# Optimization experiments

Hardware: AMD Instinct MI355X
Metric: run time of the kernel (lower is better)

Reference implementation:

```python
"""Bidirectional hybrid encoder block: Griffin-style gated parallel merge of an HGRN2 bidirectional gated linear recurrence and a QK-normalised GQA with 2-D axial rotary positions, between a macaron pair of half-step SwiGLU FFNs. 16 learned meta tokens are prepended before the first layer and dropped at the end.

Inputs: x (BATCH, SEQ, D_MODEL) float32 plus the learned parameters built in setup_inputs().
Output: (BATCH, SEQ, D_MODEL).
"""
import jax, jax.numpy as jnp
from jax import lax

D_MODEL = 1024
BATCH = 1
SEQ = 16384
DEPTH = 1

N_META = 16
GRID_W = 64
CHUNK = 128
Q_BLOCK = 128
EPS = 1e-6
HG_HEADS = 4
HG_K = 128
HG_V = 128
HG_KW = HG_HEADS * HG_K
HG_VW = HG_HEADS * HG_V
AT_HEADS = 8
AT_KV_HEADS = 2
AT_HD = 64
AT_GROUP = AT_HEADS // AT_KV_HEADS
AT_W = AT_HEADS * AT_HD
AT_KVW = AT_KV_HEADS * AT_HD
ROPE_THETA = 10000.0
ROPE_AXIS = AT_HD // 2
D_FF = 2816
IN_SIZES = (HG_KW, HG_VW, HG_KW, HG_KW, HG_VW, AT_W, AT_KVW, AT_KVW, D_MODEL, D_MODEL)
D_IN = sum(IN_SIZES)


def rms_norm(x, w):
    xf = x.astype(jnp.float32)
    y = xf * lax.rsqrt(jnp.mean(xf * xf, axis=-1, keepdims=True) + EPS)
    return (y * w.astype(jnp.float32)).astype(x.dtype)


def swiglu(x, w_gate, w_up, w_down):
    return (jax.nn.silu(x @ w_gate) * (x @ w_up)) @ w_down


def split_cols(z, sizes):
    outs = []
    start = 0
    for s in sizes:
        outs.append(z[..., start:start + s])
        start += s
    return outs


def axial_rope_tables(n_real):
    rows = n_real // GRID_W
    row = jnp.repeat(jnp.arange(rows, dtype=jnp.float32), GRID_W)
    col = jnp.tile(jnp.arange(GRID_W, dtype=jnp.float32), rows)
    zeros = jnp.zeros((N_META,), jnp.float32)
    row = jnp.concatenate([zeros, row])
    col = jnp.concatenate([zeros, col])
    inv = ROPE_THETA ** (-jnp.arange(0, ROPE_AXIS, 2, dtype=jnp.float32) / ROPE_AXIS)
    ang = jnp.concatenate([row[:, None] * inv, col[:, None] * inv], axis=-1)
    return jnp.cos(ang), jnp.sin(ang)


def apply_rope(x, cos, sin):
    xf = x.astype(jnp.float32).reshape(x.shape[:-1] + (AT_HD // 2, 2))
    x1, x2 = xf[..., 0], xf[..., 1]
    c = cos[None, :, None, :]
    s = sin[None, :, None, :]
    out = jnp.stack([x1 * c - x2 * s, x1 * s + x2 * c], axis=-1).reshape(x.shape)
    return out.astype(x.dtype)


def attend(qb, k, v):
    s = jnp.einsum('bkgqd,bksd->bkgqs', qb, k, preferred_element_type=jnp.float32) * (AT_HD ** -0.5)
    p = jax.nn.softmax(s, axis=-1)
    return jnp.einsum('bkgqs,bksd->bkgqd', p.astype(v.dtype), v)


def axial_gqa(zq, zk, zv, q_norm_w, k_norm_w, cos, sin):
    B, L, _ = zq.shape
    q = rms_norm(zq.reshape(B, L, AT_HEADS, AT_HD), q_norm_w)
    k = rms_norm(zk.reshape(B, L, AT_KV_HEADS, AT_HD), k_norm_w)
    v = zv.reshape(B, L, AT_KV_HEADS, AT_HD)
    q = apply_rope(q, cos, sin)
    k = apply_rope(k, cos, sin)
    q = q.transpose(0, 2, 1, 3).reshape(B, AT_KV_HEADS, AT_GROUP, L, AT_HD)
    k = k.transpose(0, 2, 1, 3)
    v = v.transpose(0, 2, 1, 3)
    n_real = L - N_META
    n_blk = n_real // Q_BLOCK
    o_meta = attend(q[:, :, :, :N_META], k, v)
    q_real = jnp.moveaxis(q[:, :, :, N_META:].reshape(B, AT_KV_HEADS, AT_GROUP, n_blk, Q_BLOCK, AT_HD), 3, 0)
    o_real = lax.map(lambda qb: attend(qb, k, v), q_real)
    o_real = jnp.moveaxis(o_real, 0, 3).reshape(B, AT_KV_HEADS, AT_GROUP, n_real, AT_HD)
    o = jnp.concatenate([o_meta, o_real], axis=3)
    return o.transpose(0, 3, 1, 2, 4).reshape(B, L, AT_W)


def gla_chunked(q, k, v, logf):
    B, T, H, K = q.shape
    n = T // CHUNK
    def to_chunks(a):
        return a.reshape(B, n, CHUNK, H, a.shape[-1]).transpose(1, 0, 3, 2, 4)
    mask = jnp.tril(jnp.ones((CHUNK, CHUNK), dtype=bool))

    def step(S, xs):
        qc, kc, vc, lc = xs
        b = jnp.cumsum(lc, axis=2)
        o_inter = jnp.einsum('bhck,bhkv->bhcv', qc * jnp.exp(b), S)
        diff = jnp.where(mask[None, None, :, :, None], b[:, :, :, None, :] - b[:, :, None, :, :], -jnp.inf)
        attn = jnp.einsum('bhtk,bhsk,bhtsk->bhts', qc, kc, jnp.exp(diff))
        o_intra = jnp.einsum('bhts,bhsv->bhtv', attn, vc)
        b_last = b[:, :, -1:, :]
        S_new = jnp.exp(b_last[:, :, 0, :])[..., None] * S + jnp.einsum('bhsk,bhsv->bhkv', kc * jnp.exp(b_last - b), vc)
        return S_new, o_inter + o_intra

    S0 = jnp.zeros((B, H, K, v.shape[-1]), jnp.float32)
    _, o = lax.scan(step, S0, (to_chunks(q), to_chunks(k), to_chunks(v), to_chunks(logf)))
    return o.transpose(1, 0, 3, 2, 4).reshape(B, T, H, v.shape[-1])


def hgrn2_bidir(zq, zi, zf_f, zf_b, zg, lb_f, lb_b, out_norm_w):
    B, L, _ = zq.shape
    q = jax.nn.silu(zq.astype(jnp.float32)).reshape(B, L, HG_HEADS, HG_K)
    v = zi.astype(jnp.float32).reshape(B, L, HG_HEADS, HG_V)

    def gates(zf, lb):
        lb = lb.reshape(HG_HEADS, HG_K)
        kk = (1.0 - lb) * jax.nn.sigmoid(-zf.astype(jnp.float32).reshape(B, L, HG_HEADS, HG_K))
        return kk, jnp.log1p(-kk)

    k_f, lf_f = gates(zf_f, lb_f)
    k_b, lf_b = gates(zf_b, lb_b)
    n_pad = CHUNK - N_META
    pad = lambda a: jnp.pad(a, ((0, 0), (n_pad, 0), (0, 0), (0, 0)))
    flip = lambda a: jnp.flip(a, axis=1)
    q_p, v_p = pad(q), pad(v)
    o_fwd = gla_chunked(q_p, pad(k_f), v_p, pad(lf_f))
    o_bwd = flip(gla_chunked(flip(q_p), flip(pad(k_b)), flip(v_p), flip(pad(lf_b))))
    o = (o_fwd + o_bwd)[:, n_pad:]
    o = o * lax.rsqrt(jnp.mean(o * o, axis=-1, keepdims=True) + EPS) * out_norm_w.astype(jnp.float32).reshape(HG_HEADS, HG_V)
    o = o.reshape(B, L, HG_VW) * jax.nn.silu(zg.astype(jnp.float32))
    return o.astype(zq.dtype)


def setup_inputs(seed: int = 0) -> dict:
    key = jax.random.key(seed)
    ks = jax.random.split(key, 24)
    nrm = lambda k, shape, fan_in: jax.random.normal(k, shape, jnp.float32) * (fan_in ** -0.5)
    gain = lambda k, shape: 1.0 + 0.01 * jax.random.normal(k, shape, jnp.float32)
    return {
        'x': jax.random.normal(ks[0], (BATCH, SEQ, D_MODEL), jnp.float32),
        'meta_tokens': jax.random.normal(ks[1], (N_META, D_MODEL), jnp.float32),
        'ffn1_norm': gain(ks[2], (DEPTH, D_MODEL)),
        'ffn1_w_gate': nrm(ks[3], (DEPTH, D_MODEL, D_FF), D_MODEL),
        'ffn1_w_up': nrm(ks[4], (DEPTH, D_MODEL, D_FF), D_MODEL),
        'ffn1_w_down': nrm(ks[5], (DEPTH, D_FF, D_MODEL), D_FF),
        'mix_norm': gain(ks[6], (DEPTH, D_MODEL)),
        'w_in': nrm(ks[7], (DEPTH, D_MODEL, D_IN), D_MODEL),
        'hg_lb_fwd': 0.1 * jax.random.normal(ks[8], (DEPTH + 1, HG_KW), jnp.float32),
        'hg_lb_bwd': 0.1 * jax.random.normal(ks[9], (DEPTH + 1, HG_KW), jnp.float32),
        'hg_out_norm': gain(ks[10], (DEPTH, HG_VW)),
        'q_norm': gain(ks[11], (DEPTH, AT_HD)),
        'k_norm': gain(ks[12], (DEPTH, AT_HD)),
        'w_up_a': nrm(ks[13], (DEPTH, HG_VW, D_MODEL), HG_VW),
        'w_up_b': nrm(ks[14], (DEPTH, AT_W, D_MODEL), AT_W),
        'w_out': nrm(ks[15], (DEPTH, D_MODEL, D_MODEL), D_MODEL),
        'ffn2_norm': gain(ks[16], (DEPTH, D_MODEL)),
        'ffn2_w_gate': nrm(ks[17], (DEPTH, D_MODEL, D_FF), D_MODEL),
        'ffn2_w_up': nrm(ks[18], (DEPTH, D_MODEL, D_FF), D_MODEL),
        'ffn2_w_down': nrm(ks[19], (DEPTH, D_FF, D_MODEL), D_FF),
    }


def reference(x, meta_tokens, ffn1_norm, ffn1_w_gate, ffn1_w_up, ffn1_w_down, mix_norm, w_in, hg_lb_fwd, hg_lb_bwd, hg_out_norm, q_norm, k_norm, w_up_a, w_up_b, w_out, ffn2_norm, ffn2_w_gate, ffn2_w_up, ffn2_w_down):
    B, n_real, _ = x.shape
    meta = jnp.broadcast_to(meta_tokens.astype(x.dtype)[None], (B, N_META, D_MODEL))
    h = jnp.concatenate([meta, x], axis=1)
    cos, sin = axial_rope_tables(n_real)
    lb_fwd_all = jnp.cumsum(jax.nn.softmax(hg_lb_fwd.astype(jnp.float32), axis=0), axis=0)
    lb_bwd_all = jnp.cumsum(jax.nn.softmax(hg_lb_bwd.astype(jnp.float32), axis=0), axis=0)
    for layer in range(DEPTH):
        h = h + 0.5 * swiglu(rms_norm(h, ffn1_norm[layer]), ffn1_w_gate[layer], ffn1_w_up[layer], ffn1_w_down[layer])
        u = rms_norm(h, mix_norm[layer])
        z = u @ w_in[layer]
        zq_a, zi_a, zf_f, zf_b, zg_a, zq_b, zk_b, zv_b, zgate_a, zgate_b = split_cols(z, IN_SIZES)
        y_a = hgrn2_bidir(zq_a, zi_a, zf_f, zf_b, zg_a, lb_fwd_all[layer], lb_bwd_all[layer], hg_out_norm[layer])
        y_b = axial_gqa(zq_b, zk_b, zv_b, q_norm[layer], k_norm[layer], cos, sin)
        mixed = jax.nn.sigmoid(zgate_a) * (y_a @ w_up_a[layer]) + jax.nn.sigmoid(zgate_b) * (y_b @ w_up_b[layer])
        h = h + mixed @ w_out[layer]
        h = h + 0.5 * swiglu(rms_norm(h, ffn2_norm[layer]), ffn2_w_gate[layer], ffn2_w_up[layer], ffn2_w_down[layer])
    return h[:, N_META:]
```

## Files before the change

### kernel.hip

```cpp
#include <hip/hip_runtime.h>
#include <cstdio>
#include <cstdint>
#include <cmath>
namespace pg8 {
#define PG8_LAS __attribute__((address_space(3)))
typedef unsigned short bf16_t;
typedef short bf16x8 __attribute__((ext_vector_type(8)));
typedef float f32x4 __attribute__((ext_vector_type(4)));
typedef unsigned u32x4 __attribute__((ext_vector_type(4)));
constexpr int BM = 256, BK = 64, HALF = 128, HTB = HALF * BK * 2  , STAGE_BYTES = 8 * HTB, NXCD = 8, WGM = 8;

__host__ __device__ __forceinline__ int lds_byte(int r, int c) { const int st = (r >> 4) * 2 + (c >> 5), rr = r & 15, cc = c & 31, ob = rr * 64 + cc * 2; return st * 1024 + (ob ^ (((ob >> 9) & 1) << 5)); }
__host__ __device__ __forceinline__ void stage_rc(int b, int& R, int& C) { const int st = b / 1024, sb = b % 1024, swz = sb ^ (((sb >> 9) & 1) << 5); R = (st >> 1) * 16 + swz / 64; C = (st & 1) * 32 + (swz % 64) / 2; }
__host__ __device__ __forceinline__ int perm32(int rho) { const int n = rho >> 4, i = rho & 15; return 8 * (i >> 2) + 4 * n + (i & 3); }

struct Unit { int pm, pn, idx; };
struct Gemm { const bf16_t* A; const bf16_t* Bt; int M, N, K; };

struct StaticOrder {
    int nM, nN, nwg, G, c;
    __host__ __device__ void init(int M, int N, int G_, int c_) { nM = M / BM; nN = N / BM; nwg = nM * nN; G = G_; c = c_; }
    __host__ __device__ bool next(int i, Unit& u) const {
        const long L = (long)i * G + c; if (L >= nwg) return false;
        int wgid = (int)L; { const int q = nwg / NXCD, r = nwg % NXCD, xcd = wgid % NXCD, off = wgid / NXCD; wgid = (xcd < r ? xcd * (q + 1) : r * (q + 1) + (xcd - r) * q) + off; }
        const int nig = WGM * nN, gid = wgid / nig, fm = gid * WGM, gsz = (nM - fm) < WGM ? (nM - fm) : WGM;
        u.pm = fm + ((wgid % nig) % gsz); u.pn = (wgid % nig) / gsz; u.idx = i; return true;
    }
    __device__ __forceinline__ void a_ready(const Unit&) const {}
    __device__ __forceinline__ void done(const Unit&) const {}
};


constexpr int RS_UNITS = 8;
struct RsOrder : StaticOrder {
    const float* ssqp; PG8_LAS float* tab;
    __device__ __forceinline__ void prefill() const {
        const int tid = threadIdx.x, row = tid >> 1, hf = tid & 1;
        f32x4 a[RS_UNITS], b[RS_UNITS]; bool ok[RS_UNITS]; Unit u0; next(0, u0);
#pragma unroll
        for (int i = 0; i < RS_UNITS; ++i) { Unit u; ok[i] = next(i, u); if (!ok[i]) u = u0;
            const f32x4* p = (const f32x4*)(ssqp + (size_t)(u.pm * BM + row) * 16 + hf * 8); a[i] = p[0]; b[i] = p[1]; }
#pragma unroll
        for (int i = 0; i < RS_UNITS; ++i) {
            float s = ((a[i][0] + a[i][1]) + (a[i][2] + a[i][3])) + ((b[i][0] + b[i][1]) + (b[i][2] + b[i][3]));
            s += __shfl_xor(s, 1);
            if (hf == 0 && ok[i]) tab[i * BM + row] = rsqrtf(s * (1.0f / 1024.0f) + 1e-6f);
        }
        __syncthreads();
    }
    __device__ __forceinline__ void a_ready(const Unit&) const {}
};

typedef float f32x2_cv __attribute__((ext_vector_type(2))); typedef __bf16 bf16x2_cv __attribute__((ext_vector_type(2)));
__device__ __forceinline__ unsigned cvt_pk_bf16(float lo, float hi) { f32x2_cv v = {lo, hi}; bf16x2_cv b = __builtin_convertvector(v, bf16x2_cv); return __builtin_bit_cast(unsigned, b); }
typedef float f32x2 __attribute__((ext_vector_type(2)));
typedef unsigned u32x2 __attribute__((ext_vector_type(2)));
__device__ __forceinline__ float bf_lo(unsigned w) { return __uint_as_float(w << 16); }
__device__ __forceinline__ float bf_hi(unsigned w) { return __uint_as_float(w & 0xffff0000u); }
__device__ __forceinline__ float fast_sigmoid(float v) { return __builtin_amdgcn_rcpf(1.0f + __expf(-v)); }
__device__ __forceinline__ float fast_silu(float v) { return v * __builtin_amdgcn_rcpf(1.0f + __expf(-v)); }
constexpr float RMS_EPS = 1e-6f;
__device__ __forceinline__ float rstd_from(const float* ssqp, int row) {
    const f32x4* p = (const f32x4*)(ssqp + (size_t)row * 16);
    const f32x4 a = p[0], b = p[1], c = p[2], d = p[3];
    const float s = (((a[0] + a[1]) + (a[2] + a[3])) + ((b[0] + b[1]) + (b[2] + b[3]))) + (((c[0] + c[1]) + (c[2] + c[3])) + ((d[0] + d[1]) + (d[2] + d[3])));
    return rsqrtf(s * (1.0f / 1024.0f) + RMS_EPS);
}

struct EpiSwiglu {
    static constexpr bool PERM = true, AFTER_DRAIN = false, KEEP_ACC = false;
    bf16_t* O; const PG8_LAS float* tab; int ldo;
    __device__ __forceinline__ void operator()(const f32x4 (&acc)[2][2][4][2], const Unit& u, int wr, int wc, int fr, int fq) const {
        const int row0 = u.pm * BM + wr * 64 + fr, col0 = u.pn * HALF + wc * 32 + 8 * fq;
#pragma unroll
        for (int ai = 0; ai < 2; ++ai)
#pragma unroll
            for (int m = 0; m < 4; ++m) {
                const int row = row0 + ai * HALF + m * 16; const float rs = tab[u.idx * BM + ai * HALF + wr * 64 + m * 16 + fr];
                float o[8];
#pragma unroll
                for (int n = 0; n < 2; ++n)
#pragma unroll
                    for (int i = 0; i < 4; ++i) { const float g = acc[ai][0][m][n][i] * rs, up = acc[ai][1][m][n][i] * rs; o[4 * n + i] = fast_silu(g) * up; }
                u32x4 w; w.x = cvt_pk_bf16(o[0], o[1]); w.y = cvt_pk_bf16(o[2], o[3]); w.z = cvt_pk_bf16(o[4], o[5]); w.w = cvt_pk_bf16(o[6], o[7]);
                *(u32x4*)(O + (size_t)row * ldo + col0) = w;
            }
    }
};

struct EpiRes {
    static constexpr bool PERM = false, AFTER_DRAIN = false, KEEP_ACC = false;
    const float* base32; const bf16_t* base16; float* out32; bf16_t* hb; float* ssqp; float scale;
    __device__ __forceinline__ void operator()(const f32x4 (&acc)[2][2][4][2], const Unit& u, int wr, int wc, int fr, int fq) const {
        const int row0 = u.pm * BM + wr * 64 + fr, col0 = u.pn * BM + wc * 32 + 4 * fq;
#pragma unroll
        for (int ai = 0; ai < 2; ++ai)
#pragma unroll
            for (int m = 0; m < 4; ++m) {
                const int row = row0 + ai * HALF + m * 16; const size_t off = (size_t)row * 1024 + col0; float ss = 0.f;
                f32x4 b[2][2];
#pragma unroll
                for (int bj = 0; bj < 2; ++bj)
#pragma unroll
                    for (int n = 0; n < 2; ++n) {
                        if (base32) b[bj][n] = *(const f32x4*)(base32 + off + bj * HALF + n * 16);
                        else { const u32x2 w = *(const u32x2*)(base16 + off + bj * HALF + n * 16); b[bj][n] = (f32x4){bf_lo(w.x), bf_hi(w.x), bf_lo(w.y), bf_hi(w.y)}; }
                    }
#pragma unroll
                for (int bj = 0; bj < 2; ++bj)
#pragma unroll
                    for (int n = 0; n < 2; ++n) {
                        const f32x4 v = b[bj][n] + acc[ai][bj][m][n] * scale;
                        if (out32) *(f32x4*)(out32 + off + bj * HALF + n * 16) = v;
                        if (hb) { u32x2 w; w.x = cvt_pk_bf16(v[0], v[1]); w.y = cvt_pk_bf16(v[2], v[3]); *(u32x2*)(hb + off + bj * HALF + n * 16) = w; }
                        ss += (v[0] * v[0] + v[1] * v[1]) + (v[2] * v[2] + v[3] * v[3]);
                    }
                if (ssqp) { ss += __shfl_xor(ss, 16); ss += __shfl_xor(ss, 32); if (fq == 0) ssqp[(size_t)row * 16 + u.pn * 4 + wc] = ss; }
            }
    }
};

template <int CTRL> __device__ __forceinline__ float dpp_addf(float v) { return v + __builtin_bit_cast(float, __builtin_amdgcn_update_dpp(0, __builtin_bit_cast(int, v), CTRL, 0xf, 0xf, false)); }
struct EpiResT {
    static constexpr bool PERM = false, AFTER_DRAIN = true, KEEP_ACC = false;
    static constexpr int TP = 260;
    const bf16_t* base16; float* out32; bf16_t* hb; float* ssqp; float scale;
    __device__ __forceinline__ void operator()(const f32x4 (&)[2][2][4][2], const Unit&, int, int, int, int) const {}
    __device__ __forceinline__ void fused(const f32x4 (&acc)[2][2][4][2], const Unit& u, int wr, int wc, int fr, int fq, PG8_LAS unsigned char* lds, int wid, int lane) const {
        PG8_LAS float* T = (PG8_LAS float*)lds;
        const int tid = wid * 64 + lane, rr = tid >> 5, cc = (tid & 31) * 8;
#pragma unroll
        for (int ai = 0; ai < 2; ++ai) {
            const size_t g0 = (size_t)(u.pm * BM + ai * HALF + rr) * 1024 + u.pn * BM + cc;
            u32x4 bq[8];
#pragma unroll
            for (int i = 0; i < 8; ++i) bq[i] = *(const u32x4*)(base16 + g0 + (size_t)(16 * i) * 1024);
#pragma unroll
            for (int bj = 0; bj < 2; ++bj)
#pragma unroll
                for (int m = 0; m < 4; ++m)
#pragma unroll
                    for (int n = 0; n < 2; ++n) *(PG8_LAS f32x4*)(T + (wr * 64 + 16 * m + fr) * TP + bj * HALF + wc * 32 + 16 * n + 4 * fq) = acc[ai][bj][m][n];
            __syncthreads();
#pragma unroll
            for (int i = 0; i < 8; ++i) {
                const f32x4 a0 = *(const PG8_LAS f32x4*)(T + (rr + 16 * i) * TP + cc), a1 = *(const PG8_LAS f32x4*)(T + (rr + 16 * i) * TP + cc + 4);
                const u32x4 w = bq[i]; const size_t g = g0 + (size_t)(16 * i) * 1024;
                const f32x4 v0 = (f32x4){bf_lo(w.x), bf_hi(w.x), bf_lo(w.y), bf_hi(w.y)} + a0 * scale, v1 = (f32x4){bf_lo(w.z), bf_hi(w.z), bf_lo(w.w), bf_hi(w.w)} + a1 * scale;
                if (out32) { *(f32x4*)(out32 + g) = v0; *(f32x4*)(out32 + g + 4) = v1; }
                if (hb) { u32x4 o; o.x = cvt_pk_bf16(v0[0], v0[1]); o.y = cvt_pk_bf16(v0[2], v0[3]); o.z = cvt_pk_bf16(v1[0], v1[1]); o.w = cvt_pk_bf16(v1[2], v1[3]); *(u32x4*)(hb + g) = o; }
                if (ssqp) {
                    float ss = ((v0[0] * v0[0] + v0[1] * v0[1]) + (v0[2] * v0[2] + v0[3] * v0[3])) + ((v1[0] * v1[0] + v1[1] * v1[1]) + (v1[2] * v1[2] + v1[3] * v1[3]));
                    ss = dpp_addf<0xB1>(ss); ss = dpp_addf<0x4E>(ss); ss = dpp_addf<0x141>(ss);
                    if ((tid & 7) == 0) ssqp[(size_t)(u.pm * BM + ai * HALF + rr + 16 * i) * 16 + u.pn * 4 + ((tid & 31) >> 3)] = ss;
                }
            }
            __syncthreads();
        }
    }
};

struct EpiMix {
    static constexpr bool PERM = true, AFTER_DRAIN = false, KEEP_ACC = false;
    const PG8_LAS float* tab;
    bf16_t *HQ, *HV, *ZFF, *ZFB, *HG;
    bf16_t *QO; bf16_t *KB, *VB;
    bf16_t *GA, *GB;
    const float *qnw, *knw; const f32x2* ropeR; const f32x2* ropeC; float c2; const float *omlf, *omlb;
    template <int ACT>
    __device__ __forceinline__ void ew_store(const f32x4 (&acc)[2][2][4][2], const Unit& u, bf16_t* dst, int pitch, int row0, int col0, int wr, int fr, const float* oml = nullptr) const {
        float om[2][8];
        if (ACT == 3) {
#pragma unroll
            for (int bj = 0; bj < 2; ++bj) { const f32x4 a = *(const f32x4*)(oml + col0 + bj * HALF), b = *(const f32x4*)(oml + col0 + bj * HALF + 4); om[bj][0] = a[0]; om[bj][1] = a[1]; om[bj][2] = a[2]; om[bj][3] = a[3]; om[bj][4] = b[0]; om[bj][5] = b[1]; om[bj][6] = b[2]; om[bj][7] = b[3]; }
        }
#pragma unroll
        for (int ai = 0; ai < 2; ++ai)
#pragma unroll
            for (int m = 0; m < 4; ++m) {
                const int row = row0 + ai * HALF + m * 16; const float rs = tab[u.idx * BM + ai * HALF + wr * 64 + m * 16 + fr];
#pragma unroll
                for (int bj = 0; bj < 2; ++bj) {
                    float o[8];
#pragma unroll
                    for (int n = 0; n < 2; ++n)
#pragma unroll
                        for (int i = 0; i < 4; ++i) { const float v = acc[ai][bj][m][n][i] * rs;
                            if (ACT == 3) o[4 * n + i] = __builtin_amdgcn_logf(1.0f - om[bj][4 * n + i] * __builtin_amdgcn_rcpf(1.0f + __builtin_amdgcn_exp2f(v * 1.4426950408889634f)));
                            else o[4 * n + i] = (ACT == 0) ? v : ((ACT == 1) ? fast_silu(v) : fast_sigmoid(v)); }
                    u32x4 w; w.x = cvt_pk_bf16(o[0], o[1]); w.y = cvt_pk_bf16(o[2], o[3]); w.z = cvt_pk_bf16(o[4], o[5]); w.w = cvt_pk_bf16(o[6], o[7]);
                    *(u32x4*)(dst + (size_t)row * pitch + col0 + bj * HALF) = w;
                }
            }
    }
    __device__ __forceinline__ void operator()(const f32x4 (&acc)[2][2][4][2], const Unit& u, int wr, int wc, int fr, int fq) const {
        const int row0 = u.pm * BM + wr * 64 + fr; const int pn = u.pn;
        if (pn >= 13) {
            const int col0 = (pn - 13) * HALF + wc * 32 + 8 * fq;
#pragma unroll
            for (int ai = 0; ai < 2; ++ai)
#pragma unroll
                for (int m = 0; m < 4; ++m) {
                    const int row = row0 + ai * HALF + m * 16; const float rs = tab[u.idx * BM + ai * HALF + wr * 64 + m * 16 + fr];
                    float sb[8], ra[8];
#pragma unroll
                    for (int n = 0; n < 2; ++n)
#pragma unroll
                        for (int i = 0; i < 4; ++i) sb[4 * n + i] = fmaxf(fast_sigmoid(acc[ai][1][m][n][i] * rs), 1e-30f);
                    u32x4 wb; wb.x = cvt_pk_bf16(sb[0], sb[1]); wb.y = cvt_pk_bf16(sb[2], sb[3]); wb.z = cvt_pk_bf16(sb[4], sb[5]); wb.w = cvt_pk_bf16(sb[6], sb[7]);
                    const float gbr[8] = {bf_lo(wb.x), bf_hi(wb.x), bf_lo(wb.y), bf_hi(wb.y), bf_lo(wb.z), bf_hi(wb.z), bf_lo(wb.w), bf_hi(wb.w)};
#pragma unroll
                    for (int n = 0; n < 2; ++n)
#pragma unroll
                        for (int i = 0; i < 4; ++i) ra[4 * n + i] = fast_sigmoid(acc[ai][0][m][n][i] * rs) * __builtin_amdgcn_rcpf(gbr[4 * n + i]);
                    u32x4 wa; wa.x = cvt_pk_bf16(ra[0], ra[1]); wa.y = cvt_pk_bf16(ra[2], ra[3]); wa.z = cvt_pk_bf16(ra[4], ra[5]); wa.w = cvt_pk_bf16(ra[6], ra[7]);
                    *(u32x4*)(GA + (size_t)row * 1024 + col0) = wa; *(u32x4*)(GB + (size_t)row * 1024 + col0) = wb;
                }
        } else if (pn < 10) {
            bf16_t* dst; int pitch, ct, act; const float* oml = nullptr;
            if (pn < 2) { dst = HQ; pitch = 512; ct = pn; act = 1; }
            else if (pn < 4) { dst = HV; pitch = 512; ct = pn - 2; act = 0; }
            else if (pn < 6) { dst = ZFF; pitch = 512; ct = pn - 4; act = 3; oml = omlf; }
            else if (pn < 8) { dst = ZFB; pitch = 512; ct = pn - 6; act = 3; oml = omlb; }
            else { dst = HG; pitch = 512; ct = pn - 8; act = 1; }
            const int col0 = ct * BM + wc * 32 + 8 * fq;
            if (act == 0) ew_store<0>(acc, u, dst, pitch, row0, col0, wr, fr); else if (act == 1) ew_store<1>(acc, u, dst, pitch, row0, col0, wr, fr); else if (act == 2) ew_store<2>(acc, u, dst, pitch, row0, col0, wr, fr); else ew_store<3>(acc, u, dst, pitch, row0, col0, wr, fr, oml);
        } else {
            const bool isv = (pn == 12) && (wc >= 2);
            const bool isq = (pn < 12);
            bf16_t* dst; int pitch, hcol;
            if (isq) { dst = QO; pitch = 512; hcol = (4 * (pn - 10) + wc) * 64; }
            else if (!isv) { dst = KB; pitch = 128; hcol = wc * 64; }
            else { dst = VB; pitch = 128; hcol = (wc - 2) * 64; }
            const float* nw = isq ? qnw : knw; const float osc = isq ? c2 : 1.0f;
            float wgt[2][8];
#pragma unroll
            for (int bj = 0; bj < 2; ++bj)
#pragma unroll
                for (int j = 0; j < 8; ++j) wgt[bj][j] = nw[32 * bj + 8 * fq + j] * osc;
#pragma unroll
            for (int ai = 0; ai < 2; ++ai)
#pragma unroll
                for (int m = 0; m < 4; ++m) {
                    const int row = row0 + ai * HALF + m * 16; const float rs = tab[u.idx * BM + ai * HALF + wr * 64 + m * 16 + fr];
                    float x[2][8]; float ss = 0.f;
#pragma unroll
                    for (int bj = 0; bj < 2; ++bj)
#pragma unroll
                        for (int n = 0; n < 2; ++n)
#pragma unroll
                            for (int i = 0; i < 4; ++i) { const float v = acc[ai][bj][m][n][i] * rs; x[bj][4 * n + i] = v; ss += v * v; }
                    if (!isv) {
                        ss += __shfl_xor(ss, 16); ss += __shfl_xor(ss, 32);
                        const float rn = rsqrtf(ss * (1.0f / 64.0f) + RMS_EPS);
                        const int rpos = row >> 6, cpos = row & 63;
#pragma unroll
                        for (int bj = 0; bj < 2; ++bj) {
                            const f32x2* tab = (bj == 0 ? ropeR + rpos * 16 : ropeC + cpos * 16) + 4 * fq;
#pragma unroll
                            for (int pr = 0; pr < 4; ++pr) {
                                const f32x2 cs = tab[pr];
                                const float a = x[bj][2 * pr] * rn * wgt[bj][2 * pr], b = x[bj][2 * pr + 1] * rn * wgt[bj][2 * pr + 1];
                                x[bj][2 * pr] = a * cs.x - b * cs.y; x[bj][2 * pr + 1] = a * cs.y + b * cs.x;
                            }
                        }
                    }
#pragma unroll
                    for (int bj = 0; bj < 2; ++bj) {
                        u32x4 w; w.x = cvt_pk_bf16(x[bj][0], x[bj][1]); w.y = cvt_pk_bf16(x[bj][2], x[bj][3]); w.z = cvt_pk_bf16(x[bj][4], x[bj][5]); w.w = cvt_pk_bf16(x[bj][6], x[bj][7]);
                        *(u32x4*)(dst + (size_t)row * pitch + hcol + 32 * bj + 8 * fq) = w;
                    }
                }
        }
    }
};

struct EpiUp {
    static constexpr bool PERM = true, AFTER_DRAIN = false, KEEP_ACC = true;
    const bf16_t *R, *GB; bf16_t* MX;
    __device__ __forceinline__ bool keep(const Unit& u) const { return u.pn < 4; }
    __device__ __forceinline__ void operator()(f32x4 (&acc)[2][2][4][2], const Unit& u, int wr, int wc, int fr, int fq) const {
        const int z = (u.pn >= 4) ? 1 : 0; const int pm = u.pm - 64 * z, pn = u.pn - 4 * z;
        const bf16_t* G = z ? GB : R;
        const int row0 = pm * BM + wr * 64 + fr, col0 = pn * BM + wc * 32 + 8 * fq;
        u32x4 gq[16];
#define UP_OFF(it) ((size_t)(row0 + ((it) >> 3) * HALF + (((it) >> 1) & 3) * 16) * 1024 + col0 + ((it) & 1) * HALF)
#pragma unroll
        for (int it = 0; it < 4; ++it) gq[it] = *(const u32x4*)(G + UP_OFF(it));
#pragma unroll
        for (int it = 0; it < 16; ++it) {
            const int ai = it >> 3, m = (it >> 1) & 3, bj = it & 1;
            const u32x4 g = gq[it];
            if (it + 4 < 16) gq[it + 4] = *(const u32x4*)(G + UP_OFF(it + 4));
            const f32x4 g0 = {bf_lo(g.x), bf_hi(g.x), bf_lo(g.y), bf_hi(g.y)}, g1 = {bf_lo(g.z), bf_hi(g.z), bf_lo(g.w), bf_hi(g.w)};
            const f32x4 o0 = acc[ai][bj][m][0] * g0, o1 = acc[ai][bj][m][1] * g1;
            if (!z) { acc[ai][bj][m][0] = o0; acc[ai][bj][m][1] = o1; }
            else { u32x4 w; w.x = cvt_pk_bf16(o0[0], o0[1]); w.y = cvt_pk_bf16(o0[2], o0[3]); w.z = cvt_pk_bf16(o1[0], o1[1]); w.w = cvt_pk_bf16(o1[2], o1[3]);
                *(u32x4*)(MX + UP_OFF(it)) = w; }
        }
#undef UP_OFF
    }
};
struct UpOrder {
    StaticOrder so;
    __device__ void init(int G_, int c_) { so.init(16384, 1024, G_, c_); }
    __device__ bool next(int i, Unit& u) const {
        const int rounds = (so.nwg + so.G - 1) / so.G; if (i >= 2 * rounds) return false;
        Unit t; if (!so.next(i >> 1, t)) return false;
        const int z = i & 1; u.pm = t.pm + 64 * z; u.pn = t.pn + 4 * z; u.idx = i; return true;
    }
    __device__ __forceinline__ void a_ready(const Unit&) const {}
    __device__ __forceinline__ void done(const Unit&) const {}
};
template <class Epi, class Sched, bool ALIGN_EPI = false, bool SP2 = false>
__device__ __forceinline__ void gemm_phase(PG8_LAS unsigned char* lds, const Gemm g, const Sched& S, const Epi& E) {
    int tid_ = threadIdx.x; asm volatile("" : "+v"(tid_));
    const int tid = tid_, wid = __builtin_amdgcn_readfirstlane(tid >> 6), lane = tid & 63, wr = wid >> 2, wc = wid & 3, fr = lane & 15, fq = lane >> 4;
    const int K = g.K, nt = K / BK;
    unsigned voffA[2], voffB[2];
#pragma unroll
    for (int i = 0; i < 2; ++i) { int R, C; stage_rc(tid * 16 + i * 8192, R, C); const int Rb = Epi::PERM ? ((R & ~31) + perm32(R & 31)) : R;
        voffA[i] = (unsigned)(R * K + C) * 2u; voffB[i] = (unsigned)(Rb * K + C) * 2u; }
    const size_t kstep = (size_t)(BK * 2);
    const size_t hstep = (size_t)HALF * K * 2;
    const size_t tstep = 2 * hstep;
    const unsigned ldsw = (unsigned)wid * 1024u;
    const int aoff = lds_byte(wr * 64 + fr, fq * 8), boff = lds_byte(wc * 32 + fr, fq * 8);
#define PG8_SA(b, h) (((b) * 2 + (h)) * HTB)
#define PG8_SB(b, h) ((4 + (b) * 2 + (h)) * HTB)
#define PG8_STAGE(bufoff, gbase, voff) do { _Pragma("unroll") for (int _i = 0; _i < 2; ++_i) \
        __builtin_amdgcn_global_load_lds((const unsigned*)((const char*)(gbase) + (voff)[_i]), (PG8_LAS unsigned*)(lds + (bufoff) + ldsw + _i * 8192), 16, 0, 0); } while (0)
#define PG8_LDA(dst, b, h) do { _Pragma("unroll") for (int m = 0; m < 4; ++m) _Pragma("unroll") for (int k = 0; k < 2; ++k) dst[m][k] = *(const PG8_LAS bf16x8*)(lds + PG8_SA(b, h) + aoff + m * 2048 + k * 1024); } while (0)
#define PG8_LDB(dst, b, h) do { _Pragma("unroll") for (int n = 0; n < 2; ++n) _Pragma("unroll") for (int k = 0; k < 2; ++k) dst[n][k] = *(const PG8_LAS bf16x8*)(lds + PG8_SB(b, h) + boff + n * 2048 + k * 1024); } while (0)
#define PG8_MMA(ai, bj, At, Bt) do { __builtin_amdgcn_s_setprio(1); _Pragma("unroll") for (int m = 0; m < 4; ++m) _Pragma("unroll") for (int n = 0; n < 2; ++n) _Pragma("unroll") for (int k = 0; k < 2; ++k) \
        acc[ai][bj][m][n] = __builtin_amdgcn_mfma_f32_16x16x32_bf16(Bt[n][k], At[m][k], acc[ai][bj][m][n], 0, 0, 0); __builtin_amdgcn_s_setprio(0); } while (0)
#define PG8_WAIT_V(n) asm volatile("s_waitcnt vmcnt(" #n ")" ::: "memory")
#define PG8_WAIT_L(n) asm volatile("s_waitcnt lgkmcnt(" #n ")" ::: "memory")
#define PG8_BAR __builtin_amdgcn_s_barrier()
#define PG8_SCHED __builtin_amdgcn_sched_barrier(0)
    Unit cur, nxt; int ui = 0;
    if (!S.next(0, cur)) return;
    f32x4 acc[2][2][4][2];
#pragma unroll
    for (int a = 0; a < 2; ++a)
#pragma unroll
        for (int b = 0; b < 2; ++b)
#pragma unroll
            for (int m = 0; m < 4; ++m)
#pragma unroll
                for (int n = 0; n < 2; ++n) acc[a][b][m][n] = (f32x4){0.f, 0.f, 0.f, 0.f};
    bf16x8 At[4][2], B0[2][2], B1[2][2];
    const char* cA = (const char*)g.A + (size_t)cur.pm * tstep; const char* cB = (const char*)g.Bt + (size_t)cur.pn * tstep;
    S.a_ready(cur);
    if constexpr (SP2) {
        PG8_STAGE(PG8_SB(0, 0), cB, voffB); PG8_STAGE(PG8_SB(0, 1), cB + hstep, voffB); PG8_STAGE(PG8_SA(0, 0), cA, voffA); PG8_STAGE(PG8_SA(0, 1), cA + hstep, voffA);
        if (wr == 1) PG8_BAR;
        PG8_WAIT_V(2); PG8_BAR;
        PG8_STAGE(PG8_SB(1, 0), cB + kstep, voffB); PG8_STAGE(PG8_SB(1, 1), cB + hstep + kstep, voffB);
        PG8_WAIT_V(4); PG8_BAR;
    } else {
        PG8_STAGE(PG8_SB(0, 0), cB, voffB); PG8_STAGE(PG8_SA(0, 0), cA, voffA); PG8_STAGE(PG8_SB(0, 1), cB + hstep, voffB); PG8_STAGE(PG8_SA(0, 1), cA + hstep, voffA);
        if (wr == 1) PG8_BAR;
        PG8_WAIT_V(4); PG8_BAR;
        PG8_STAGE(PG8_SB(1, 0), cB + kstep, voffB); PG8_STAGE(PG8_SA(1, 0), cA + kstep, voffA); PG8_STAGE(PG8_SB(1, 1), cB + hstep + kstep, voffB);
        PG8_WAIT_V(6); PG8_BAR;
    }
    for (;;) {
        const bool has_next = S.next(ui + 1, nxt);
        const char* nA = has_next ? (const char*)g.A + (size_t)nxt.pm * tstep : cA; const char* nB = has_next ? (const char*)g.Bt + (size_t)nxt.pn * tstep : cB;
        for (int t = 0; t < nt; t += 2) {
            const bool last = (t == nt - 2);
            const char* a1 = cA + (size_t)(t + 1) * kstep;
            const char* a2 = last ? nA : cA + (size_t)(t + 2) * kstep; const char* b2 = last ? nB : cB + (size_t)(t + 2) * kstep;
            const char* a3 = a2 + kstep; const char* b3 = b2 + kstep;
            if (last && has_next) S.a_ready(nxt);
            const bool fin = SP2 && last && !has_next;
#define PG8_WVF(nn, nf) do { if (fin) { PG8_WAIT_V(nf); } else { PG8_WAIT_V(nn); } } while (0)
            if constexpr (SP2) {
            PG8_LDB(B0, 0, 0); PG8_LDB(B1, 0, 1); PG8_SCHED; PG8_LDA(At, 0, 0); PG8_STAGE(PG8_SA(1, 0), a1, voffA); PG8_STAGE(PG8_SA(1, 1), a1 + hstep, voffA);
            PG8_WAIT_V(8); PG8_WAIT_L(0); PG8_BAR; PG8_MMA(0, 0, At, B0); PG8_MMA(0, 1, At, B1); PG8_BAR; PG8_SCHED;
            PG8_LDA(At, 0, 1); if (!fin) { PG8_STAGE(PG8_SB(0, 0), b2, voffB); PG8_STAGE(PG8_SB(0, 1), b2 + hstep, voffB); }
            PG8_WVF(6, 2); PG8_WAIT_L(0); PG8_BAR; PG8_MMA(1, 0, At, B0); PG8_MMA(1, 1, At, B1); PG8_BAR; PG8_SCHED;
            PG8_LDB(B0, 1, 0); PG8_LDB(B1, 1, 1); PG8_SCHED; PG8_LDA(At, 1, 0); if (!fin) { PG8_STAGE(PG8_SA(0, 0), a2, voffA); PG8_STAGE(PG8_SA(0, 1), a2 + hstep, voffA); }
            PG8_WVF(8, 0); PG8_WAIT_L(0); PG8_BAR; PG8_MMA(0, 0, At, B0); PG8_MMA(0, 1, At, B1); PG8_BAR; PG8_SCHED;
            PG8_LDA(At, 1, 1); if (!fin) { PG8_STAGE(PG8_SB(1, 0), b3, voffB); PG8_STAGE(PG8_SB(1, 1), b3 + hstep, voffB); }
            PG8_WVF(6, 0); PG8_WAIT_L(0); PG8_BAR; PG8_MMA(1, 0, At, B0); PG8_MMA(1, 1, At, B1); PG8_BAR; PG8_SCHED;
            } else {
            PG8_LDB(B0, 0, 0); PG8_SCHED; PG8_LDA(At, 0, 0); PG8_STAGE(PG8_SA(1, 1), a1 + hstep, voffA);
            PG8_WAIT_L(8); PG8_BAR; PG8_WAIT_L(0); PG8_MMA(0, 0, At, B0); PG8_BAR; PG8_SCHED;
            PG8_LDB(B1, 0, 1); PG8_STAGE(PG8_SB(0, 0), b2, voffB);
            PG8_BAR; PG8_WAIT_L(0); PG8_MMA(0, 1, At, B1); PG8_BAR;
            PG8_LDA(At, 0, 1); PG8_STAGE(PG8_SA(0, 0), a2, voffA);
            PG8_BAR; PG8_WAIT_L(0); PG8_MMA(1, 0, At, B0); PG8_BAR; PG8_SCHED;
            PG8_STAGE(PG8_SB(0, 1), b2 + hstep, voffB);
            PG8_WAIT_V(6); PG8_BAR; PG8_MMA(1, 1, At, B1); PG8_BAR;
            PG8_LDB(B0, 1, 0); PG8_SCHED; PG8_LDA(At, 1, 0); PG8_STAGE(PG8_SA(0, 1), a2 + hstep, voffA);
            PG8_WAIT_L(8); PG8_BAR; PG8_WAIT_L(0); PG8_MMA(0, 0, At, B0); PG8_BAR; PG8_SCHED;
            PG8_LDB(B1, 1, 1); PG8_STAGE(PG8_SB(1, 0), b3, voffB);
            PG8_BAR; PG8_WAIT_L(0); PG8_MMA(0, 1, At, B1); PG8_BAR;
            PG8_LDA(At, 1, 1); PG8_STAGE(PG8_SA(1, 0), a3, voffA);
            PG8_BAR; PG8_WAIT_L(0); PG8_MMA(1, 0, At, B0); PG8_BAR; PG8_SCHED;
            PG8_STAGE(PG8_SB(1, 1), b3 + hstep, voffB);
            PG8_WAIT_V(6); PG8_BAR; PG8_MMA(1, 1, At, B1); PG8_BAR;
            }
        }
        if constexpr (ALIGN_EPI) { if (wr == 0) PG8_BAR; }
        if constexpr (!Epi::AFTER_DRAIN) { E(acc, cur, wr, wc, fr, fq); S.done(cur); }
        bool keep_acc = false; if constexpr (Epi::KEEP_ACC) keep_acc = E.keep(cur);
        if (!has_next) break;
        if (!keep_acc)
#pragma unroll
        for (int a = 0; a < 2; ++a)
#pragma unroll
            for (int b = 0; b < 2; ++b)
#pragma unroll
                for (int m = 0; m < 4; ++m)
#pragma unroll
                    for (int n = 0; n < 2; ++n) acc[a][b][m][n] = (f32x4){0.f, 0.f, 0.f, 0.f};
        cur = nxt; cA = nA; cB = nB; ++ui;
        if constexpr (ALIGN_EPI) { if (wr == 1) PG8_BAR; }
    }
    PG8_WAIT_V(0);
    if constexpr (!ALIGN_EPI) { if (wr == 0) PG8_BAR; }
    PG8_BAR;
    if constexpr (Epi::AFTER_DRAIN) { E.fused(acc, cur, wr, wc, fr, fq, lds, wid, lane); S.done(cur); }
#undef PG8_SA
#undef PG8_SB
#undef PG8_STAGE
#undef PG8_LDA
#undef PG8_LDB
#undef PG8_MMA
#undef PG8_WAIT_V
#undef PG8_WAIT_L
#undef PG8_BAR
#undef PG8_SCHED
#undef PG8_WVF
}
}
namespace attn_body {
using bf16=unsigned short;
__device__ __forceinline__ unsigned short f2bf16(float f){unsigned u=__builtin_bit_cast(unsigned,f);return (unsigned short)((u+0x7fffu+((u>>16)&1u))>>16);}
using bf16x8=__attribute__((ext_vector_type(8)))short;
using s16x4=__attribute__((ext_vector_type(4)))short;
using f32x16=__attribute__((ext_vector_type(16)))float;
using u32x4=__attribute__((ext_vector_type(4)))unsigned;
constexpr int D=64,QP=512,KP=128;
constexpr int NW=8,QBLK=32,QB=QBLK*NW,KVBLK=64;
constexpr int NT=258;
constexpr int ATTN_UNIT_ROWS=QB;
__device__ __forceinline__ int crow(int r,int hi){return (r&3)+8*(r>>2)+4*hi;}
#define SBAR() __builtin_amdgcn_sched_barrier(0)
__device__ __forceinline__ void cmask(f32x16&p0,f32x16&p1,int jb){
  const float NEG=-INFINITY;
  if(jb==2){
    #pragma unroll
    for(int r=8;r<16;++r)p0[r]=NEG;
    #pragma unroll
    for(int r=0;r<16;++r)p1[r]=NEG;
  } else if(jb==3){
    #pragma unroll
    for(int r=0;r<16;++r){p0[r]=NEG;p1[r]=NEG;}
  }
}

constexpr int NSLOT=3, SLOTB=8192;
constexpr int LDS_K=0, LDS_V=NSLOT*SLOTB, LDS_WS=2*NSLOT*SLOTB, LDS_OST=LDS_WS+NW*64*4, LDS_BYTES=LDS_OST+NW*4096;
constexpr float C2=0.125f*1.4426950408889634f;
__device__ __forceinline__ void glds16(const void*gsrc,unsigned lds_dst){unsigned keep;
  asm volatile("s_mov_b32 %0, m0\n\ts_mov_b32 m0, %2\n\ts_nop 0\n\tglobal_load_lds_dwordx4 %1, off\n\ts_mov_b32 m0, %0":"=&s"(keep):"v"(gsrc),"s"(lds_dst):"memory");}
__device__ __forceinline__ float max3f(float a,float b,float c){float r;asm("v_max3_f32 %0, %1, %2, %3":"=v"(r):"v"(a),"v"(b),"v"(c));return r;}
__device__ __forceinline__ float max2f(float a,float b){float r;asm("v_max_f32_e32 %0, %1, %2":"=v"(r):"v"(a),"v"(b));return r;}
__device__ __forceinline__ float fadd_s(float a,float b){float r;asm("v_add_f32_e32 %0, %1, %2":"=v"(r):"v"(a),"v"(b));return r;}
__device__ __forceinline__ float fsub_s(float a,float b){float r;asm("v_sub_f32_e32 %0, %1, %2":"=v"(r):"v"(a),"v"(b));return r;}
typedef float f32x2_t __attribute__((ext_vector_type(2))); typedef __bf16 bf16x2_t __attribute__((ext_vector_type(2)));
__device__ __forceinline__ unsigned cvtpk_s(float lo,float hi){f32x2_t v={lo,hi};bf16x2_t b=__builtin_convertvector(v,bf16x2_t);return __builtin_bit_cast(unsigned,b);}
#define WAIT_BAR(N) asm volatile("s_waitcnt vmcnt(" #N ") lgkmcnt(0)\n\ts_barrier":::"memory")

__device__ __forceinline__ void qkt(f32x16&p0,f32x16&p1,const char*Kslot,const bf16x8*qr,const f32x16&negm,int r32,int hi){
  const char*kb=Kslot+hi*1024+r32*16;
  #pragma unroll
  for(int d0=0;d0<4;++d0){
    const bf16x8 b0=*reinterpret_cast<const bf16x8*>(kb+d0*2048);
    const bf16x8 b1=*reinterpret_cast<const bf16x8*>(kb+d0*2048+512);
    if(d0==0){p0=__builtin_amdgcn_mfma_f32_32x32x16_bf16(b0,qr[0],negm,0,0,0);p1=__builtin_amdgcn_mfma_f32_32x32x16_bf16(b1,qr[0],negm,0,0,0);}
    else{p0=__builtin_amdgcn_mfma_f32_32x32x16_bf16(b0,qr[d0],p0,0,0,0);p1=__builtin_amdgcn_mfma_f32_32x32x16_bf16(b1,qr[d0],p1,0,0,0);}}
}
typedef __attribute__((address_space(3))) const char* lds_cptr;
typedef short v4i16_t __attribute__((ext_vector_type(4)));
__device__ __forceinline__ void kload8(bf16x8*kf,lds_cptr kp){
  kf[0]=*(const __attribute__((address_space(3))) bf16x8*)(kp);      kf[1]=*(const __attribute__((address_space(3))) bf16x8*)(kp+512);
  kf[2]=*(const __attribute__((address_space(3))) bf16x8*)(kp+2048); kf[3]=*(const __attribute__((address_space(3))) bf16x8*)(kp+2560);
  kf[4]=*(const __attribute__((address_space(3))) bf16x8*)(kp+4096); kf[5]=*(const __attribute__((address_space(3))) bf16x8*)(kp+4608);
  kf[6]=*(const __attribute__((address_space(3))) bf16x8*)(kp+6144); kf[7]=*(const __attribute__((address_space(3))) bf16x8*)(kp+6656);
}
__device__ __forceinline__ void kload2(bf16x8*kf,lds_cptr kp,int j){ kf[2*j]=*(const __attribute__((address_space(3))) bf16x8*)(kp+j*2048); kf[2*j+1]=*(const __attribute__((address_space(3))) bf16x8*)(kp+j*2048+512); }
__device__ __forceinline__ s16x4 vtr(lds_cptr p){ return __builtin_bit_cast(s16x4,__builtin_amdgcn_ds_read_tr16_b64_v4i16((__attribute__((address_space(3))) v4i16_t*)p)); }
__device__ __forceinline__ float rowmax(const f32x16&p0,const f32x16&p1){
  float a=max3f(p0[0],p0[1],p1[0]),b=max3f(p0[2],p0[3],p1[1]);a=max3f(a,p1[2],p1[3]);
  #pragma unroll
  for(int r=4;r<16;r+=4){a=max3f(a,p0[r],p0[r+1]);b=max3f(b,p0[r+2],p0[r+3]);a=max3f(a,p1[r],p1[r+1]);b=max3f(b,p1[r+2],p1[r+3]);}
  const float m=max2f(a,b);
  auto rr=__builtin_amdgcn_permlane32_swap(__float_as_uint(m),__float_as_uint(m),false,false);
  return max2f(__uint_as_float(rr[0]),__uint_as_float(rr[1]));
}
__device__ __forceinline__ void pv(f32x16*o,int vb,bf16x8 pa0,bf16x8 pa1,bf16x8 pa2,bf16x8 pa3){
  #pragma unroll
  for(int d0=0;d0<2;++d0){s16x4 lo[4],hi[4];
    #pragma unroll
    for(int ks=0;ks<4;++ks){
      asm volatile("ds_read_b64_tr_b16 %0,%1 offset:%c2":"=&v"(lo[ks]):"v"(vb),"i"(d0*4096+ks*1024):"memory");
      asm volatile("ds_read_b64_tr_b16 %0,%1 offset:%c2":"=&v"(hi[ks]):"v"(vb),"i"(d0*4096+ks*1024+512):"memory");}
    asm volatile("s_waitcnt lgkmcnt(0)":::"memory");SBAR();
    #define PK(k) (bf16x8){lo[k][0],lo[k][1],lo[k][2],lo[k][3],hi[k][0],hi[k][1],hi[k][2],hi[k][3]}
    o[d0]=__builtin_amdgcn_mfma_f32_32x32x16_bf16(pa0,PK(0),o[d0],0,0,0);
    o[d0]=__builtin_amdgcn_mfma_f32_32x32x16_bf16(pa1,PK(1),o[d0],0,0,0);
    o[d0]=__builtin_amdgcn_mfma_f32_32x32x16_bf16(pa2,PK(2),o[d0],0,0,0);
    o[d0]=__builtin_amdgcn_mfma_f32_32x32x16_bf16(pa3,PK(3),o[d0],0,0,0);
    #undef PK
  }
}

#ifndef ATTN_STORE16
#define ATTN_STORE16(p,v) (*(u32x4*)(p)=(v))
#endif
template<int THRL> __device__ __forceinline__ void attn_unit(int h,int qb,const bf16*Q,const bf16*__restrict__ K,const bf16*__restrict__ V,bf16*O,char*shm){
  int tid_=threadIdx.x; asm volatile("":"+v"(tid_));
  const int tid=tid_,lane=tid&63,r32=lane&31,hi=lane>>5; const int wid=__builtin_amdgcn_readfirstlane(tid>>6);
  const int q0=qb*QB; const int kvh=h>>2;
  const bf16*Qw=Q+(long)(q0+wid*QBLK)*QP+h*D;
  const bf16*Kh=K+kvh*D,*Vh=V+kvh*D;
  const unsigned lds0=(unsigned)(uintptr_t)shm;
  float*wsf=(float*)(shm+LDS_WS)+wid*64;
  const bf16*ksrc=Kh+(long)lane*KP+wid*8;
  const bf16*vsrc=Vh+(long)(16*(wid&3)+(lane>>2))*KP+(wid>>2)*32+(lane&3)*8;
  const unsigned kdst=lds0+LDS_K+wid*1024, vdst=lds0+LDS_V+wid*1024;
  #define DMA_K(t,slot) glds16(ksrc+(long)(t)*KVBLK*KP,(unsigned)__builtin_amdgcn_readfirstlane(kdst+(slot)))
  #define DMA_V(t,slot) glds16(vsrc+(long)(t)*KVBLK*KP,(unsigned)__builtin_amdgcn_readfirstlane(vdst+(slot)))
  const int vb0=(int)(lds0+LDS_V)+((lane>>4)&1)*32+(lane&3)*8+(4*hi+((lane&15)>>2))*64;
  const char*Kbase=shm+LDS_K; bf16x8 kf[8];
  const lds_cptr shm3=(lds_cptr)shm; const lds_cptr kp0=shm3+LDS_K+hi*1024+r32*16; const lds_cptr vp0=shm3+LDS_V+((lane>>4)&1)*32+(lane&3)*8+(4*hi+((lane&15)>>2))*64;
  DMA_K(0,0);DMA_V(0,0);DMA_K(1,SLOTB);
  bf16x8 qr[4];
  #pragma unroll
  for(int d0=0;d0<4;++d0)qr[d0]=*reinterpret_cast<const bf16x8*>(&Qw[(long)r32*QP+d0*16+hi*8]);
  float mhat=0.f,l_reg=0.f;f32x16 o[2];o[0]=f32x16{};o[1]=f32x16{};f32x16 negm=f32x16{};asm volatile("":"+v"(negm));
  #define CMASK(P0,P1,t) do{int jb_=(t)-(NT-4); if(jb_>=2)cmask(P0,P1,jb_);}while(0)
  bool resc=false;
  #define START(P0,P1) do{ const float rm=rowmax(P0,P1); resc=false; \
    { const float dl=rm; mhat=fadd_s(mhat,dl); \
      _Pragma("unroll") for(int r=0;r<16;++r){P0[r]=fsub_s(P0[r],dl);P1[r]=fsub_s(P1[r],dl);} \
      _Pragma("unroll") for(int r=0;r<16;++r)negm[r]=-mhat; asm volatile("":"+v"(negm)); } \
    _Pragma("unroll") for(int r=0;r<16;++r)P0[r]=__builtin_amdgcn_exp2f(P0[r]); }while(0)
  #define RESC() do{ if(resc){ asm volatile("s_waitcnt lgkmcnt(0)":::"memory"); \
      _Pragma("unroll") for(int d_=0;d_<2;++d_) _Pragma("unroll") for(int r=0;r<16;++r)o[d_][r]*=wsf[crow(r,hi)]; } }while(0)
  f32x16 pA0,pA1,pB0,pB1;
  int sl_prev=0,sl_cur=0,sl_next=SLOTB;
  #define ROT() do{sl_prev=sl_cur;sl_cur=sl_next;sl_next=(sl_next==(NSLOT-1)*SLOTB)?0:sl_next+SLOTB;}while(0)
  DMA_K(2,2*SLOTB);
  WAIT_BAR(3);
  qkt(pA0,pA1,Kbase,qr,negm,r32,hi);asm volatile("s_nop 15\n\ts_nop 7":"+v"(pA0),"+v"(pA1));CMASK(pA0,pA1,0);
  START(pA0,pA1);
  _Pragma("unroll") for(int r=0;r<16;++r)pA1[r]=__builtin_amdgcn_exp2f(pA1[r]);
  WAIT_BAR(0);
  DMA_K(3,0);DMA_V(1,SLOTB);
  ROT();
  kload8(kf,kp0+sl_cur);
  WAIT_BAR(2);
  s16x4 vlo[8],vhi[8]; u32x4 pw0,pw1,pw2,pw3;
  #define PKW(P,B) cvtpk_s(P[B],P[B+1])
  #define PAF(k) __builtin_bit_cast(bf16x8,pw##k)
  #define VFR(i) (bf16x8){vlo[i][0],vlo[i][1],vlo[i][2],vlo[i][3],vhi[i][0],vhi[i][1],vhi[i][2],vhi[i][3]}
  #define PIN(x) asm volatile("":"+v"(x))
  #define MX3(a,b,c) __builtin_fmaxf(__builtin_fmaxf((a),(b)),(c))
  #define GAPA(MF,A0,A1,A2,A3,W0,W1,PW) do{ MF; sacc+=A0; sacc+=A1; sacc+=A2; sacc+=A3; PIN(sacc); W0; W1; PIN(PW); SBAR(); }while(0)
  #define EX(v) __builtin_amdgcn_exp2f(v)
  #define GAPB(MF,X,B) do{ MF; X[B]=EX(X[B]); X[B+1]=EX(X[B+1]); X[B+2]=EX(X[B+2]); X[B+3]=EX(X[B+3]); PIN(X); SBAR(); }while(0)
  #define VRD(i) do{ vlo[i]=vtr(vp_+(((i)>>2)*4096+((i)&3)*1024)); vhi[i]=vtr(vp_+(((i)>>2)*4096+((i)&3)*1024+512)); }while(0)
  #define KRD(G,j) do{ if(G){ kload2(kf,kp0+sl_next,j); SBAR(); } }while(0)
  #define STEP(C0,C1,P0,P1,t,GK,GV,GL) do{ SBAR(); \
    const lds_cptr vp_=vp0+sl_prev; \
    VRD(0); SBAR(); float sacc=(P0[0]+P0[1]); \
    GAPA(C0=__builtin_amdgcn_mfma_f32_32x32x16_bf16(kf[0],qr[0],negm,0,0,0), P0[2],P0[3],P0[4],P0[5],     pw0[0]=PKW(P0,0), pw0[1]=PKW(P0,2), pw0); \
    VRD(4); SBAR(); GAPA(C1=__builtin_amdgcn_mfma_f32_32x32x16_bf16(kf[1],qr[0],negm,0,0,0), P0[6],P0[7],P0[8],P0[9],     pw0[2]=PKW(P0,4), pw0[3]=PKW(P0,6), pw0); \
    VRD(1); SBAR(); GAPA(C0=__builtin_amdgcn_mfma_f32_32x32x16_bf16(kf[2],qr[1],C0,0,0,0),   P0[10],P0[11],P0[12],P0[13], pw1[0]=PKW(P0,8), pw1[1]=PKW(P0,10), pw1); \
    VRD(5); SBAR(); GAPA(C1=__builtin_amdgcn_mfma_f32_32x32x16_bf16(kf[3],qr[1],C1,0,0,0),   P0[14],P0[15],P1[0],P1[1],   pw1[2]=PKW(P0,12),pw1[3]=PKW(P0,14), pw1); \
    VRD(2); SBAR(); GAPA(C0=__builtin_amdgcn_mfma_f32_32x32x16_bf16(kf[4],qr[2],C0,0,0,0),   P1[2],P1[3],P1[4],P1[5],     pw2[0]=PKW(P1,0), pw2[1]=PKW(P1,2), pw2); \
    VRD(6); SBAR(); GAPA(C1=__builtin_amdgcn_mfma_f32_32x32x16_bf16(kf[5],qr[2],C1,0,0,0),   P1[6],P1[7],P1[8],P1[9],     pw2[2]=PKW(P1,4), pw2[3]=PKW(P1,6), pw2); \
    VRD(3); SBAR(); GAPA(C0=__builtin_amdgcn_mfma_f32_32x32x16_bf16(kf[6],qr[3],C0,0,0,0),   P1[10],P1[11],P1[12],P1[13], pw3[0]=PKW(P1,8), pw3[1]=PKW(P1,10), pw3); \
    VRD(7); SBAR(); GAPA(C1=__builtin_amdgcn_mfma_f32_32x32x16_bf16(kf[7],qr[3],C1,0,0,0),   P1[14],P1[15],0.f,0.f,       pw3[2]=PKW(P1,12),pw3[3]=PKW(P1,14), pw3); \
    l_reg+=sacc; \
    if(GK){DMA_K((t)+3,sl_cur);} if(GV){DMA_V((t)+1,sl_next);} \
    CMASK(C0,C1,t); \
    { float a=MX3(C0[0],C0[1],C1[0]),b=MX3(C0[2],C0[3],C1[1]); a=MX3(a,C1[2],C1[3]); \
      _Pragma("unroll") for(int r=4;r<16;r+=4){a=MX3(a,C0[r],C0[r+1]);b=MX3(b,C0[r+2],C0[r+3]);a=MX3(a,C1[r],C1[r+1]);b=MX3(b,C1[r+2],C1[r+3]);} \
      float rm=__builtin_fmaxf(a,b); { auto rr=__builtin_amdgcn_permlane32_swap(__float_as_uint(rm),__float_as_uint(rm),false,false); rm=__builtin_fmaxf(__uint_as_float(rr[0]),__uint_as_float(rr[1])); } \
      resc=false; \
      if(__builtin_expect(__any(rm>(float)THRL),0)){ const float dl=__builtin_fmaxf(rm,0.f); mhat+=dl; \
        _Pragma("unroll") for(int r=0;r<16;++r){C0[r]-=dl;C1[r]-=dl;} \
        _Pragma("unroll") for(int r=0;r<16;++r)negm[r]=-mhat; asm volatile("":"+v"(negm)); \
        const float f=__builtin_amdgcn_exp2f(-dl); l_reg*=f; if(hi==0)wsf[r32]=f; resc=true; } } \
    SBAR(); \
    GAPB(o[0]=__builtin_amdgcn_mfma_f32_32x32x16_bf16(PAF(0),VFR(0),o[0],0,0,0), C0,0); \
    GAPB(o[1]=__builtin_amdgcn_mfma_f32_32x32x16_bf16(PAF(0),VFR(4),o[1],0,0,0), C0,4); \
    KRD(GL,0); GAPB(o[0]=__builtin_amdgcn_mfma_f32_32x32x16_bf16(PAF(1),VFR(1),o[0],0,0,0), C0,8); \
    KRD(GL,1); GAPB(o[1]=__builtin_amdgcn_mfma_f32_32x32x16_bf16(PAF(1),VFR(5),o[1],0,0,0), C0,12); \
    KRD(GL,2); GAPB(o[0]=__builtin_amdgcn_mfma_f32_32x32x16_bf16(PAF(2),VFR(2),o[0],0,0,0), C1,0); \
    KRD(GL,3); GAPB(o[1]=__builtin_amdgcn_mfma_f32_32x32x16_bf16(PAF(2),VFR(6),o[1],0,0,0), C1,4); \
    GAPB(o[0]=__builtin_amdgcn_mfma_f32_32x32x16_bf16(PAF(3),VFR(3),o[0],0,0,0), C1,8); \
    GAPB(o[1]=__builtin_amdgcn_mfma_f32_32x32x16_bf16(PAF(3),VFR(7),o[1],0,0,0), C1,12); \
    }while(0)
  int t=1;
  #undef CMASK
  #define CMASK(P0,P1,t) do{}while(0)
  for(;t+5<NT;t+=2){
    STEP(pB0,pB1,pA0,pA1,t,true,true,true);     WAIT_BAR(2); RESC(); ROT();
    STEP(pA0,pA1,pB0,pB1,t+1,true,true,true);   WAIT_BAR(2); RESC(); ROT();
  }
  #undef CMASK
  #define CMASK(P0,P1,t) do{int jb_=(t)-(NT-4); if(jb_>=2)cmask(P0,P1,jb_);}while(0)
  #define ENDW(tt) do{ if((tt)+3<NT){WAIT_BAR(2);} else if((tt)+2<NT){WAIT_BAR(1);} else {WAIT_BAR(0);} }while(0)
  for(;t+1<NT;t+=2){
    STEP(pB0,pB1,pA0,pA1,t,(t+3<NT),(t+1<NT),(t+1<NT));       ENDW(t);   RESC(); ROT();
    STEP(pA0,pA1,pB0,pB1,t+1,(t+4<NT),(t+2<NT),(t+2<NT));     ENDW(t+1); RESC(); ROT();
  }
  STEP(pB0,pB1,pA0,pA1,NT-1,false,false,false); RESC();
  { float sacc=pB0[0]+pB0[1]; _Pragma("unroll") for(int r=2;r<16;++r)sacc+=pB0[r]; _Pragma("unroll") for(int r=0;r<16;++r)sacc+=pB1[r]; l_reg+=sacc;
    pw0=(u32x4){PKW(pB0,0),PKW(pB0,2),PKW(pB0,4),PKW(pB0,6)};pw1=(u32x4){PKW(pB0,8),PKW(pB0,10),PKW(pB0,12),PKW(pB0,14)};pw2=(u32x4){PKW(pB1,0),PKW(pB1,2),PKW(pB1,4),PKW(pB1,6)};pw3=(u32x4){PKW(pB1,8),PKW(pB1,10),PKW(pB1,12),PKW(pB1,14)};
    SBAR(); pv(o,vb0+sl_cur,PAF(0),PAF(1),PAF(2),PAF(3)); }
  #undef PKW
  #undef PAF
  #undef VFR
  #undef PIN
  #undef MX3
  #undef GAPA
  #undef GAPB
  #undef EX
  #undef VRD
  #undef KRD
  #undef STEP
  #undef ENDW
  {auto rr=__builtin_amdgcn_permlane32_swap(__float_as_uint(l_reg),__float_as_uint(l_reg),false,false);l_reg=__uint_as_float(rr[0])+__uint_as_float(rr[1]);}
  if(hi==0)wsf[32+r32]=l_reg;asm volatile("s_waitcnt lgkmcnt(0)":::"memory");
  float rli[16];
  #pragma unroll
  for(int r=0;r<16;++r)rli[r]=__builtin_amdgcn_rcpf(wsf[32+crow(r,hi)]);
  bf16*Ow=O+(long)(q0+wid*QBLK)*QP+h*D;
  { bf16*stg=(bf16*)(shm+LDS_OST)+wid*2048;
    #pragma unroll
    for(int r=0;r<16;++r){const int orow=crow(r,hi);
      #pragma unroll
      for(int d0=0;d0<2;++d0)stg[orow*64+d0*32+r32]=f2bf16(o[d0][r]*rli[r]);}
    asm volatile("s_waitcnt lgkmcnt(0)":::"memory");
    #pragma unroll
    for(int i=0;i<4;++i){const int row=i*8+(lane>>3),ch=lane&7; const u32x4 v=*(const u32x4*)(stg+row*64+ch*8); ATTN_STORE16(Ow+(long)row*QP+ch*8,v);} }
  asm volatile("s_waitcnt lgkmcnt(0)\n\ts_barrier":::"memory");
  #undef DMA_K
  #undef DMA_V
  #undef CMASK
  #undef START
  #undef RESC
  #undef ROT
}
__device__ __forceinline__ void attn_unit_fixed(float mref,int h,int qb,const bf16*Q,const bf16*__restrict__ K,const bf16*__restrict__ V,bf16*O,char*shm){
  int tid_=threadIdx.x; asm volatile("":"+v"(tid_));
  const int tid=tid_,lane=tid&63,r32=lane&31,hi=lane>>5; const int wid=__builtin_amdgcn_readfirstlane(tid>>6);
  const int q0=qb*QB; const int kvh=h>>2;
  const bf16*Qw=Q+(long)(q0+wid*QBLK)*QP+h*D;
  const bf16*Kh=K+kvh*D,*Vh=V+kvh*D;
  const unsigned lds0=(unsigned)(uintptr_t)shm;
  float*wsf=(float*)(shm+LDS_WS)+wid*64;
  const bf16*ksrc=Kh+(long)lane*KP+wid*8;
  const bf16*vsrc=Vh+(long)(16*(wid&3)+(lane>>2))*KP+(wid>>2)*32+(lane&3)*8;
  const unsigned kdst=lds0+LDS_K+wid*1024, vdst=lds0+LDS_V+wid*1024;
  #define DMA_K(t,slot) glds16(ksrc+(long)(t)*KVBLK*KP,(unsigned)__builtin_amdgcn_readfirstlane(kdst+(slot)))
  #define DMA_V(t,slot) glds16(vsrc+(long)(t)*KVBLK*KP,(unsigned)__builtin_amdgcn_readfirstlane(vdst+(slot)))
  const int vb0=(int)(lds0+LDS_V)+((lane>>4)&1)*32+(lane&3)*8+(4*hi+((lane&15)>>2))*64;
  const char*Kbase=shm+LDS_K; bf16x8 kf[8];
  const lds_cptr shm3=(lds_cptr)shm; const lds_cptr kp0=shm3+LDS_K+hi*1024+r32*16; const lds_cptr vp0=shm3+LDS_V+((lane>>4)&1)*32+(lane&3)*8+(4*hi+((lane&15)>>2))*64;
  DMA_K(0,0);DMA_V(0,0);DMA_K(1,SLOTB);
  bf16x8 qr[4];
  #pragma unroll
  for(int d0=0;d0<4;++d0)qr[d0]=*reinterpret_cast<const bf16x8*>(&Qw[(long)r32*QP+d0*16+hi*8]);
  f32x16 o[2];o[0]=f32x16{};o[1]=f32x16{};float l_reg=0.f;f32x16 negm;
  #pragma unroll
  for(int r=0;r<16;++r)negm[r]=-mref;
  asm volatile("":"+v"(negm));
  #define CMASK(P0,P1,t) do{int jb_=(t)-(NT-4); if(jb_>=2)cmask(P0,P1,jb_);}while(0)
  #define START(P0,P1) do{ _Pragma("unroll") for(int r=0;r<16;++r)P0[r]=__builtin_amdgcn_exp2f(P0[r]); }while(0)
  f32x16 pA0,pA1,pB0,pB1;
  int sl_prev=0,sl_cur=0,sl_next=SLOTB;
  #define ROT() do{sl_prev=sl_cur;sl_cur=sl_next;sl_next=(sl_next==(NSLOT-1)*SLOTB)?0:sl_next+SLOTB;}while(0)
  DMA_K(2,2*SLOTB);
  WAIT_BAR(3);
  qkt(pA0,pA1,Kbase,qr,negm,r32,hi);asm volatile("s_nop 15\n\ts_nop 7":"+v"(pA0),"+v"(pA1));CMASK(pA0,pA1,0);
  START(pA0,pA1);
  _Pragma("unroll") for(int r=0;r<16;++r)pA1[r]=__builtin_amdgcn_exp2f(pA1[r]);
  WAIT_BAR(0);
  DMA_K(3,0);DMA_V(1,SLOTB);
  ROT();
  kload8(kf,kp0+sl_cur);
  WAIT_BAR(2);
  s16x4 vlo[8],vhi[8]; u32x4 pw0,pw1,pw2,pw3;
  #define PKW(P,B) cvtpk_s(P[B],P[B+1])
  #define PAF(k) __builtin_bit_cast(bf16x8,pw##k)
  #define VFR(i) (bf16x8){vlo[i][0],vlo[i][1],vlo[i][2],vlo[i][3],vhi[i][0],vhi[i][1],vhi[i][2],vhi[i][3]}
  #define PIN(x) asm volatile("":"+v"(x))
  #define MX3(a,b,c) __builtin_fmaxf(__builtin_fmaxf((a),(b)),(c))
  #define GAPA(MF,A0,A1,A2,A3,W0,W1,PW) do{ MF; sacc+=A0; sacc+=A1; sacc+=A2; sacc+=A3; PIN(sacc); W0; W1; PIN(PW); SBAR(); }while(0)
  #define EX(v) __builtin_amdgcn_exp2f(v)
  #define GAPB(MF,X,B) do{ MF; X[B]=EX(X[B]); X[B+1]=EX(X[B+1]); X[B+2]=EX(X[B+2]); X[B+3]=EX(X[B+3]); PIN(X); SBAR(); }while(0)
  #define VRD(i) do{ vlo[i]=vtr(vp_+(((i)>>2)*4096+((i)&3)*1024)); vhi[i]=vtr(vp_+(((i)>>2)*4096+((i)&3)*1024+512)); }while(0)
  #define KRD(G,j) do{ if(G){ kload2(kf,kp0+sl_next,j); SBAR(); } }while(0)
  #define STEP(C0,C1,P0,P1,t,GK,GV,GL) do{ SBAR(); \
    if(GK){DMA_K((t)+3,sl_cur);} if(GV){DMA_V((t)+1,sl_next);} \
    const lds_cptr vp_=vp0+sl_prev; \
    VRD(0); SBAR(); float sacc=(P0[0]+P0[1]); \
    GAPA(C0=__builtin_amdgcn_mfma_f32_32x32x16_bf16(kf[0],qr[0],negm,0,0,0), P0[2],P0[3],P0[4],P0[5],     pw0[0]=PKW(P0,0), pw0[1]=PKW(P0,2), pw0); \
    VRD(4); SBAR(); GAPA(C1=__builtin_amdgcn_mfma_f32_32x32x16_bf16(kf[1],qr[0],negm,0,0,0), P0[6],P0[7],P0[8],P0[9],     pw0[2]=PKW(P0,4), pw0[3]=PKW(P0,6), pw0); \
    VRD(1); SBAR(); GAPA(C0=__builtin_amdgcn_mfma_f32_32x32x16_bf16(kf[2],qr[1],C0,0,0,0),   P0[10],P0[11],P0[12],P0[13], pw1[0]=PKW(P0,8), pw1[1]=PKW(P0,10), pw1); \
    VRD(5); SBAR(); GAPA(C1=__builtin_amdgcn_mfma_f32_32x32x16_bf16(kf[3],qr[1],C1,0,0,0),   P0[14],P0[15],P1[0],P1[1],   pw1[2]=PKW(P0,12),pw1[3]=PKW(P0,14), pw1); \
    VRD(2); SBAR(); GAPA(C0=__builtin_amdgcn_mfma_f32_32x32x16_bf16(kf[4],qr[2],C0,0,0,0),   P1[2],P1[3],P1[4],P1[5],     pw2[0]=PKW(P1,0), pw2[1]=PKW(P1,2), pw2); \
    VRD(6); SBAR(); GAPA(C1=__builtin_amdgcn_mfma_f32_32x32x16_bf16(kf[5],qr[2],C1,0,0,0),   P1[6],P1[7],P1[8],P1[9],     pw2[2]=PKW(P1,4), pw2[3]=PKW(P1,6), pw2); \
    VRD(3); SBAR(); GAPA(C0=__builtin_amdgcn_mfma_f32_32x32x16_bf16(kf[6],qr[3],C0,0,0,0),   P1[10],P1[11],P1[12],P1[13], pw3[0]=PKW(P1,8), pw3[1]=PKW(P1,10), pw3); \
    VRD(7); SBAR(); GAPA(C1=__builtin_amdgcn_mfma_f32_32x32x16_bf16(kf[7],qr[3],C1,0,0,0),   P1[14],P1[15],0.f,0.f,       pw3[2]=PKW(P1,12),pw3[3]=PKW(P1,14), pw3); \
    l_reg+=sacc; \
    CMASK(C0,C1,t); \
    SBAR(); \
    GAPB(o[0]=__builtin_amdgcn_mfma_f32_32x32x16_bf16(PAF(0),VFR(0),o[0],0,0,0), C0,0); \
    GAPB(o[1]=__builtin_amdgcn_mfma_f32_32x32x16_bf16(PAF(0),VFR(4),o[1],0,0,0), C0,4); \
    KRD(GL,0); GAPB(o[0]=__builtin_amdgcn_mfma_f32_32x32x16_bf16(PAF(1),VFR(1),o[0],0,0,0), C0,8); \
    KRD(GL,1); GAPB(o[1]=__builtin_amdgcn_mfma_f32_32x32x16_bf16(PAF(1),VFR(5),o[1],0,0,0), C0,12); \
    KRD(GL,2); GAPB(o[0]=__builtin_amdgcn_mfma_f32_32x32x16_bf16(PAF(2),VFR(2),o[0],0,0,0), C1,0); \
    KRD(GL,3); GAPB(o[1]=__builtin_amdgcn_mfma_f32_32x32x16_bf16(PAF(2),VFR(6),o[1],0,0,0), C1,4); \
    GAPB(o[0]=__builtin_amdgcn_mfma_f32_32x32x16_bf16(PAF(3),VFR(3),o[0],0,0,0), C1,8); \
    GAPB(o[1]=__builtin_amdgcn_mfma_f32_32x32x16_bf16(PAF(3),VFR(7),o[1],0,0,0), C1,12); \
    }while(0)
  int t=1;
  #undef CMASK
  #define CMASK(P0,P1,t) do{}while(0)
  for(;t+5<NT;t+=2){
    STEP(pB0,pB1,pA0,pA1,t,true,true,true);     WAIT_BAR(2); ROT();
    STEP(pA0,pA1,pB0,pB1,t+1,true,true,true);   WAIT_BAR(2); ROT();
  }
  #undef CMASK
  #define CMASK(P0,P1,t) do{int jb_=(t)-(NT-4); if(jb_>=2)cmask(P0,P1,jb_);}while(0)
  #define ENDW(tt) do{ if((tt)+3<NT){WAIT_BAR(2);} else if((tt)+2<NT){WAIT_BAR(1);} else {WAIT_BAR(0);} }while(0)
  for(;t+1<NT;t+=2){
    STEP(pB0,pB1,pA0,pA1,t,(t+3<NT),(t+1<NT),(t+1<NT));       ENDW(t);   ROT();
    STEP(pA0,pA1,pB0,pB1,t+1,(t+4<NT),(t+2<NT),(t+2<NT));     ENDW(t+1); ROT();
  }
  STEP(pB0,pB1,pA0,pA1,NT-1,false,false,false);
  {
    pw0=(u32x4){PKW(pB0,0),PKW(pB0,2),PKW(pB0,4),PKW(pB0,6)};pw1=(u32x4){PKW(pB0,8),PKW(pB0,10),PKW(pB0,12),PKW(pB0,14)};pw2=(u32x4){PKW(pB1,0),PKW(pB1,2),PKW(pB1,4),PKW(pB1,6)};pw3=(u32x4){PKW(pB1,8),PKW(pB1,10),PKW(pB1,12),PKW(pB1,14)};
    { float sacc=pB0[0]+pB0[1]; _Pragma("unroll") for(int r=2;r<16;++r)sacc+=pB0[r]; _Pragma("unroll") for(int r=0;r<16;++r)sacc+=pB1[r]; l_reg+=sacc; }
    SBAR(); pv(o,vb0+sl_cur,PAF(0),PAF(1),PAF(2),PAF(3)); }
  #undef PKW
  #undef PAF
  #undef VFR
  #undef PIN
  #undef MX3
  #undef GAPA
  #undef GAPB
  #undef EX
  #undef VRD
  #undef KRD
  #undef STEP
  #undef ENDW
  {auto rr=__builtin_amdgcn_permlane32_swap(__float_as_uint(l_reg),__float_as_uint(l_reg),false,false);l_reg=__uint_as_float(rr[0])+__uint_as_float(rr[1]);}
  if(hi==0)wsf[32+r32]=l_reg;asm volatile("s_waitcnt lgkmcnt(0)":::"memory");
  float rli[16];
  #pragma unroll
  for(int r=0;r<16;++r)rli[r]=__builtin_amdgcn_rcpf(wsf[32+crow(r,hi)]);
  bf16*Ow=O+(long)(q0+wid*QBLK)*QP+h*D;
  { bf16*stg=(bf16*)(shm+LDS_OST)+wid*2048;
    #pragma unroll
    for(int r=0;r<16;++r){const int orow=crow(r,hi);
      #pragma unroll
      for(int d0=0;d0<2;++d0)stg[orow*64+d0*32+r32]=f2bf16(o[d0][r]*rli[r]);}
    asm volatile("s_waitcnt lgkmcnt(0)":::"memory");
    #pragma unroll
    for(int i=0;i<4;++i){const int row=i*8+(lane>>3),ch=lane&7; const u32x4 v=*(const u32x4*)(stg+row*64+ch*8); ATTN_STORE16(Ow+(long)row*QP+ch*8,v);} }
  asm volatile("s_waitcnt lgkmcnt(0)\n\ts_barrier":::"memory");
  #undef DMA_K
  #undef DMA_V
  #undef CMASK
  #undef START
  #undef ROT
}


__device__ __forceinline__ void attn_unit_fixed2(float mref,int h,int qb,const bf16*Q,const bf16*__restrict__ K,const bf16*__restrict__ V,bf16*O,char*shm){
  constexpr int NT=257;
  int tid_=threadIdx.x; asm volatile("":"+v"(tid_));
  const int tid=tid_,lane=tid&63,r32=lane&31,hi=lane>>5; const int wid=__builtin_amdgcn_readfirstlane(tid>>6);
  const int q0=qb*QB; const int kvh=h>>2;
  constexpr int NS2=4, LDS_V2=NS2*SLOTB, LDS_WS2=2*NS2*SLOTB, LDS_OST2=LDS_WS2+NW*64*4;
  const bf16*Qw=Q+(long)(q0+wid*QBLK)*QP+h*D;
  const bf16*Kh=K+kvh*D,*Vh=V+kvh*D;
  const unsigned lds0=(unsigned)(uintptr_t)shm;
  float*wsf=(float*)(shm+LDS_WS2)+wid*64;
  const bf16*ksrc=Kh+(long)lane*KP+wid*8;
  const bf16*vsrc=Vh+(long)(16*(wid&3)+(lane>>2))*KP+(wid>>2)*32+(lane&3)*8;
  const unsigned kdst=lds0+LDS_K+wid*1024, vdst=lds0+LDS_V2+wid*1024;
  #define DMA_K(t,slot) glds16(ksrc+(long)(t)*KVBLK*KP,(unsigned)__builtin_amdgcn_readfirstlane(kdst+(slot)))
  #define DMA_V(t,slot) glds16(vsrc+(long)(t)*KVBLK*KP,(unsigned)__builtin_amdgcn_readfirstlane(vdst+(slot)))
  const int vb0=(int)(lds0+LDS_V2)+((lane>>4)&1)*32+(lane&3)*8+(4*hi+((lane&15)>>2))*64;
  const char*Kbase=shm+LDS_K; bf16x8 kf[8];
  const lds_cptr shm3=(lds_cptr)shm; const lds_cptr kp0=shm3+LDS_K+hi*1024+r32*16; const lds_cptr vp0=shm3+LDS_V2+((lane>>4)&1)*32+(lane&3)*8+(4*hi+((lane&15)>>2))*64;
  DMA_K(0,0);DMA_V(0,0);DMA_K(1,SLOTB);
  bf16x8 qr[4];
  #pragma unroll
  for(int d0=0;d0<4;++d0)qr[d0]=*reinterpret_cast<const bf16x8*>(&Qw[(long)r32*QP+d0*16+hi*8]);
  f32x16 o[2];o[0]=f32x16{};o[1]=f32x16{};float l_reg=0.f;f32x16 negm;
  #pragma unroll
  for(int r=0;r<16;++r)negm[r]=-mref;
  asm volatile("":"+v"(negm));
  #define CMASK(P0,P1,t) do{ if((t)==NT-1)cmask(P0,P1,2); }while(0)
  #define START(P0,P1) do{ _Pragma("unroll") for(int r=0;r<16;++r)P0[r]=__builtin_amdgcn_exp2f(P0[r]); }while(0)
  f32x16 pA0,pA1,pB0,pB1;
  int sl_prev=0,sl_cur=0,sl_next=SLOTB;
  #define ROT() do{sl_prev=sl_cur;sl_cur=sl_next;sl_next=(sl_next==(NS2-1)*SLOTB)?0:sl_next+SLOTB;}while(0)
  DMA_K(2,2*SLOTB);DMA_K(3,3*SLOTB);DMA_V(1,SLOTB);
  WAIT_BAR(5);
  qkt(pA0,pA1,Kbase,qr,negm,r32,hi);asm volatile("s_nop 15\n\ts_nop 7":"+v"(pA0),"+v"(pA1));CMASK(pA0,pA1,0);
  START(pA0,pA1);
  _Pragma("unroll") for(int r=0;r<16;++r)pA1[r]=__builtin_amdgcn_exp2f(pA1[r]);
  WAIT_BAR(0);
  ROT();
  kload8(kf,kp0+sl_cur);
  asm volatile("s_waitcnt lgkmcnt(0)\n\ts_barrier":::"memory");
  s16x4 vlo[8],vhi[8]; u32x4 pw0,pw1,pw2,pw3;
  #define PKW(P,B) cvtpk_s(P[B],P[B+1])
  #define PAF(k) __builtin_bit_cast(bf16x8,pw##k)
  #define VFR(i) (bf16x8){vlo[i][0],vlo[i][1],vlo[i][2],vlo[i][3],vhi[i][0],vhi[i][1],vhi[i][2],vhi[i][3]}
  #define PIN(x) asm volatile("":"+v"(x))
  #define MX3(a,b,c) __builtin_fmaxf(__builtin_fmaxf((a),(b)),(c))
  #define GAPA(MF,A0,A1,A2,A3,W0,W1,PW) do{ MF; sacc+=A0; sacc+=A1; sacc+=A2; sacc+=A3; PIN(sacc); W0; W1; PIN(PW); SBAR(); }while(0)
  #define EX(v) __builtin_amdgcn_exp2f(v)
  #define GAPB(MF,X,B) do{ MF; X[B]=EX(X[B]); X[B+1]=EX(X[B+1]); X[B+2]=EX(X[B+2]); X[B+3]=EX(X[B+3]); PIN(X); SBAR(); }while(0)
  #define VRD(i) do{ vlo[i]=vtr(vp_+(((i)>>2)*4096+((i)&3)*1024)); vhi[i]=vtr(vp_+(((i)>>2)*4096+((i)&3)*1024+512)); }while(0)
  #define KRD(G,j) do{ if(G){ kload2(kf,kp0+sl_next,j); SBAR(); } }while(0)
  #define STEP(C0,C1,P0,P1,t,GK,GV,GL) do{ SBAR(); \
    if(GK){DMA_K((t)+3,sl_prev);} if(GV){DMA_V((t)+1,sl_next);} \
    const lds_cptr vp_=vp0+sl_prev; \
    VRD(0); SBAR(); float sacc=(P0[0]+P0[1]); \
    GAPA(C0=__builtin_amdgcn_mfma_f32_32x32x16_bf16(kf[0],qr[0],negm,0,0,0), P0[2],P0[3],P0[4],P0[5],     pw0[0]=PKW(P0,0), pw0[1]=PKW(P0,2), pw0); \
    VRD(4); SBAR(); GAPA(C1=__builtin_amdgcn_mfma_f32_32x32x16_bf16(kf[1],qr[0],negm,0,0,0), P0[6],P0[7],P0[8],P0[9],     pw0[2]=PKW(P0,4), pw0[3]=PKW(P0,6), pw0); \
    VRD(1); SBAR(); GAPA(C0=__builtin_amdgcn_mfma_f32_32x32x16_bf16(kf[2],qr[1],C0,0,0,0),   P0[10],P0[11],P0[12],P0[13], pw1[0]=PKW(P0,8), pw1[1]=PKW(P0,10), pw1); \
    VRD(5); SBAR(); GAPA(C1=__builtin_amdgcn_mfma_f32_32x32x16_bf16(kf[3],qr[1],C1,0,0,0),   P0[14],P0[15],P1[0],P1[1],   pw1[2]=PKW(P0,12),pw1[3]=PKW(P0,14), pw1); \
    VRD(2); SBAR(); GAPA(C0=__builtin_amdgcn_mfma_f32_32x32x16_bf16(kf[4],qr[2],C0,0,0,0),   P1[2],P1[3],P1[4],P1[5],     pw2[0]=PKW(P1,0), pw2[1]=PKW(P1,2), pw2); \
    VRD(6); SBAR(); GAPA(C1=__builtin_amdgcn_mfma_f32_32x32x16_bf16(kf[5],qr[2],C1,0,0,0),   P1[6],P1[7],P1[8],P1[9],     pw2[2]=PKW(P1,4), pw2[3]=PKW(P1,6), pw2); \
    VRD(3); SBAR(); GAPA(C0=__builtin_amdgcn_mfma_f32_32x32x16_bf16(kf[6],qr[3],C0,0,0,0),   P1[10],P1[11],P1[12],P1[13], pw3[0]=PKW(P1,8), pw3[1]=PKW(P1,10), pw3); \
    VRD(7); SBAR(); GAPA(C1=__builtin_amdgcn_mfma_f32_32x32x16_bf16(kf[7],qr[3],C1,0,0,0),   P1[14],P1[15],0.f,0.f,       pw3[2]=PKW(P1,12),pw3[3]=PKW(P1,14), pw3); \
    l_reg+=sacc; \
    CMASK(C0,C1,t); \
    SBAR(); \
    GAPB(o[0]=__builtin_amdgcn_mfma_f32_32x32x16_bf16(PAF(0),VFR(0),o[0],0,0,0), C0,0); \
    GAPB(o[1]=__builtin_amdgcn_mfma_f32_32x32x16_bf16(PAF(0),VFR(4),o[1],0,0,0), C0,4); \
    KRD(GL,0); GAPB(o[0]=__builtin_amdgcn_mfma_f32_32x32x16_bf16(PAF(1),VFR(1),o[0],0,0,0), C0,8); \
    KRD(GL,1); GAPB(o[1]=__builtin_amdgcn_mfma_f32_32x32x16_bf16(PAF(1),VFR(5),o[1],0,0,0), C0,12); \
    KRD(GL,2); GAPB(o[0]=__builtin_amdgcn_mfma_f32_32x32x16_bf16(PAF(2),VFR(2),o[0],0,0,0), C1,0); \
    KRD(GL,3); GAPB(o[1]=__builtin_amdgcn_mfma_f32_32x32x16_bf16(PAF(2),VFR(6),o[1],0,0,0), C1,4); \
    GAPB(o[0]=__builtin_amdgcn_mfma_f32_32x32x16_bf16(PAF(3),VFR(3),o[0],0,0,0), C1,8); \
    GAPB(o[1]=__builtin_amdgcn_mfma_f32_32x32x16_bf16(PAF(3),VFR(7),o[1],0,0,0), C1,12); \
    }while(0)
  int t=1;
  #undef CMASK
  #define CMASK(P0,P1,t) do{}while(0)
  for(;t+5<NT;t+=2){
    STEP(pB0,pB1,pA0,pA1,t,true,true,true);     ROT();
    STEP(pA0,pA1,pB0,pB1,t+1,true,true,true);   WAIT_BAR(0); ROT();
  }
  #undef CMASK
  #define CMASK(P0,P1,t) do{ if((t)==NT-1)cmask(P0,P1,2); }while(0)
  for(;t+1<NT;t+=2){
    STEP(pB0,pB1,pA0,pA1,t,(t+3<NT),(t+1<NT),(t+1<NT));       ROT();
    STEP(pA0,pA1,pB0,pB1,t+1,(t+4<NT),(t+2<NT),(t+2<NT));     WAIT_BAR(0); ROT();
  }
  {
    pw0=(u32x4){PKW(pA0,0),PKW(pA0,2),PKW(pA0,4),PKW(pA0,6)};pw1=(u32x4){PKW(pA0,8),PKW(pA0,10),PKW(pA0,12),PKW(pA0,14)};pw2=(u32x4){PKW(pA1,0),PKW(pA1,2),PKW(pA1,4),PKW(pA1,6)};pw3=(u32x4){PKW(pA1,8),PKW(pA1,10),PKW(pA1,12),PKW(pA1,14)};
    { float sacc=pA0[0]+pA0[1]; _Pragma("unroll") for(int r=2;r<16;++r)sacc+=pA0[r]; _Pragma("unroll") for(int r=0;r<16;++r)sacc+=pA1[r]; l_reg+=sacc; }
    SBAR(); pv(o,vb0+sl_prev,PAF(0),PAF(1),PAF(2),PAF(3)); }
  #undef PKW
  #undef PAF
  #undef VFR
  #undef PIN
  #undef MX3
  #undef GAPA
  #undef GAPB
  #undef EX
  #undef VRD
  #undef KRD
  #undef STEP
  {auto rr=__builtin_amdgcn_permlane32_swap(__float_as_uint(l_reg),__float_as_uint(l_reg),false,false);l_reg=__uint_as_float(rr[0])+__uint_as_float(rr[1]);}
  if(hi==0)wsf[32+r32]=l_reg;asm volatile("s_waitcnt lgkmcnt(0)":::"memory");
  float rli[16];
  #pragma unroll
  for(int r=0;r<16;++r)rli[r]=__builtin_amdgcn_rcpf(wsf[32+crow(r,hi)]);
  bf16*Ow=O+(long)(q0+wid*QBLK)*QP+h*D;
  { bf16*stg=(bf16*)(shm+LDS_OST2)+wid*2048;
    #pragma unroll
    for(int r=0;r<16;++r){const int orow=crow(r,hi);
      #pragma unroll
      for(int d0=0;d0<2;++d0)stg[orow*64+d0*32+r32]=f2bf16(o[d0][r]*rli[r]);}
    asm volatile("s_waitcnt lgkmcnt(0)":::"memory");
    #pragma unroll
    for(int i=0;i<4;++i){const int row=i*8+(lane>>3),ch=lane&7; const u32x4 v=*(const u32x4*)(stg+row*64+ch*8); ATTN_STORE16(Ow+(long)row*QP+ch*8,v);} }
  asm volatile("s_waitcnt lgkmcnt(0)\n\ts_barrier":::"memory");
  #undef DMA_K
  #undef DMA_V
  #undef CMASK
  #undef START
  #undef ROT
}


constexpr int ATTN_LDS_BYTES=LDS_BYTES;
struct AttnTensors { const bf16* Q; const bf16* K; const bf16* V; bf16* O; const float* qgain; const float* kgain; };
template<int THRL=8> __device__ __forceinline__ void attn_phase(char*lds,const AttnTensors&T,int vcu,int G){
  float gq=__builtin_fabsf(T.qgain[threadIdx.x&63]),gk=__builtin_fabsf(T.kgain[threadIdx.x&63]);
  #pragma unroll
  for(int o=1;o<64;o<<=1){gq=__builtin_fmaxf(gq,__shfl_xor(gq,o));gk=__builtin_fmaxf(gk,__shfl_xor(gk,o));}
  const float mref=__uint_as_float(__builtin_amdgcn_readfirstlane(__float_as_uint(C2*64.0f*gq*gk*1.001f+0.01f)));
  const bool fixed=mref<48.0f;
  const bool bal=(G==256);
  for(int k=0;;++k){
    int h,qb;
    if(bal){ if(k>=2)break; h=vcu>>5; qb=(vcu&31)+32*k; }
    else { const int u=vcu+k*G; if(u>=512)break; h=u>>6; qb=u&63; }
    if(fixed) attn_unit_fixed2(mref,h,qb,T.Q,T.K,T.V,T.O,lds); else attn_unit<THRL>(h,qb,T.Q,T.K,T.V,T.O,lds);
  }
}
#undef SBAR
#undef WAIT_BAR
}

constexpr int NWAVES = 8;
#ifndef MK_N_LAUNCHES
#define MK_N_LAUNCHES 1
#endif
constexpr int N_PHASES = 11;
constexpr int N_LAUNCHES = MK_N_LAUNCHES;
static_assert(N_LAUNCHES == 1 || N_LAUNCHES == N_PHASES, "MK_N_LAUNCHES is 1 or 11");

constexpr int M = 16384, DM = 1024, NMETA = 16, DFF = 2816, NGU = 2 * DFF, NIN = 5376;
constexpr int HGW = 512;
constexpr int HROWS = M + 128;

constexpr size_t MiB = 1u << 20;
constexpr size_t WS_CTL = 0, CTL_ZERO_BYTES = 1 * MiB;
constexpr size_t WS_MISC = 1 * MiB;
constexpr size_t MISC_ROPER = 0, MISC_ROPEC = 32768, MISC_OMLF = 40960, MISC_OMLB = 43008, MISC_METAB = 45056, MISC_SSQ0M = 77824, MISC_ACTM = 78848, MISC_H1M = 168960, MISC_H1MB = 234496,
                 MISC_SSQM = 267264, MISC_DF = 271360, MISC_DB = 535552, MISC_END = 799744;
static_assert(MISC_END <= 2 * MiB, "misc");
constexpr size_t WS_SSQ0 = 3 * MiB, WS_SSQ1 = 4 * MiB, WS_SSQ2 = 5 * MiB;
constexpr size_t WS_W = 6 * MiB;
constexpr size_t W_GU1 = 0, W_D1 = 11534336, W_IN = 17301504, W_UP = 28311552, W_OUT = 30408704, W_GU2 = 32505856, W_D2 = 44040192, W_END = 49807360;
constexpr size_t WS_HB = WS_W + W_END;
constexpr size_t WS_Z = WS_HB + (size_t)M * DM * 2;
constexpr size_t Z_HQ = 0, Z_QO = 16908288, Z_HV = 33685504, Z_ZFF = 50593792, Z_ZFB = 67502080, Z_HG = 84410368, Z_KB = 101318656, Z_VB = 105545728, Z_GA = 109772800, Z_GB = 143327232, Z_END = 176881664;
constexpr size_t WS_END = WS_Z + Z_END;
static_assert(Z_QO == Z_HQ + (size_t)HROWS * HGW * 2 && Z_HV == Z_QO + (size_t)M * HGW * 2 && Z_ZFF == Z_HV + (size_t)HROWS * HGW * 2 && Z_KB == Z_HG + (size_t)HROWS * HGW * 2 && Z_GA == Z_VB + (size_t)HROWS * 128 * 2 &&
              Z_END == Z_GB + (size_t)M * DM * 2 && WS_END <= 268435456 && (size_t)M * DFF * 2 <= Z_END && (size_t)M * DM * 2 <= Z_ZFB - Z_HV, "d_ws map");
constexpr int CW_TMO = 0, CW_CODE = 1, CW_BAR = 4096;

constexpr int RING_OFF = 0, RING_BYTES = 131072;
constexpr int HL_QH = 0, HL_KH = 32768, HL_VT = 65536, HL_ST = 100352, HL_TOT = 135168, HL_ER = 143360, HL_SSQ = 143872, HL_END = 144896;
constexpr int HL_PITCH = 272;
constexpr int OX_PITCH = 132;
constexpr int RS_OFF = 144896;
constexpr int LDSCTL_OFF = 153088, MISC_OFF = LDSCTL_OFF + 320;
constexpr int LDS_BYTES = 154112;
static_assert(HL_END <= RS_OFF && RS_OFF + pg8::RS_UNITS * 1024 <= LDSCTL_OFF && (M / 256) * (NGU / 256) <= pg8::RS_UNITS * 256 && RING_BYTES <= RS_OFF && MISC_OFF + 128 <= LDS_BYTES && 128 * OX_PITCH * 4 <= HL_ST, "LDS map");

#define GAS __attribute__((address_space(1)))
#define LAS __attribute__((address_space(3)))
typedef unsigned short bf16;
typedef unsigned v4u __attribute__((ext_vector_type(4)));
typedef float f32x4 __attribute__((ext_vector_type(4)));
typedef float f32x2 __attribute__((ext_vector_type(2)));
typedef float f32x16 __attribute__((ext_vector_type(16)));
typedef short bf16x8 __attribute__((ext_vector_type(8)));
typedef short s16x4 __attribute__((ext_vector_type(4)));
typedef GAS unsigned gu32;
#define RLX_AGENT __ATOMIC_RELAXED, __HIP_MEMORY_SCOPE_AGENT
#define LDS_WAIT() asm volatile("s_waitcnt lgkmcnt(0)" ::: "memory")
#define VM_WAIT() asm volatile("s_waitcnt vmcnt(0)" ::: "memory")
__device__ __forceinline__ unsigned f2bf(float f) { unsigned u = __builtin_bit_cast(unsigned, f); return (u + 0x7fffu + ((u >> 16) & 1u)) >> 16; }
typedef float f32x2_hw __attribute__((ext_vector_type(2))); typedef __bf16 bf16x2_hw __attribute__((ext_vector_type(2)));
__device__ __forceinline__ unsigned pk2(float lo, float hi) { f32x2_hw v = {lo, hi}; bf16x2_hw b = __builtin_convertvector(v, bf16x2_hw); return __builtin_bit_cast(unsigned, b); }
__device__ __forceinline__ float bf2f(unsigned short b) { return __uint_as_float((unsigned)b << 16); }
__device__ __forceinline__ float wave_sum(float v) {
#pragma unroll
    for (int o = 1; o < 64; o <<= 1) v += __shfl_xor(v, o);
    return v;
}
#define XB_TMO      128
#define XB_XCNT(j)  (256  + 64 * (j))
#define XB_XSUB(j)  (1280 + 64 * (j))
#define XB_XGEN(j)  (2304 + 64 * (j))
#define XB_TOP      3328
#define XB_TOPGEN   3392
#define XCD_BAR_WORDS 3456
#define XB_SPIN_CAP (1u << 18)

__device__ __forceinline__ unsigned xb_ld(unsigned* p)              { return __hip_atomic_load(p, __ATOMIC_RELAXED, __HIP_MEMORY_SCOPE_AGENT); }
__device__ __forceinline__ unsigned xb_add(unsigned* p, unsigned v) { return __hip_atomic_fetch_add(p, v, __ATOMIC_RELAXED, __HIP_MEMORY_SCOPE_AGENT); }
__device__ __forceinline__ unsigned xb_xcc_id() { return (unsigned)__builtin_amdgcn_s_getreg((3 << 11) | 20) & 0xFu; }
#define XB_SPIN(cond, bar) do { unsigned _sp = 0; while (cond) { __builtin_amdgcn_s_sleep(1); \
    if ((++_sp & 255u) == 0u) { if (xb_ld(&(bar)[XB_TMO])) break; if (_sp > XB_SPIN_CAP) { atomicAdd(&(bar)[XB_TMO], 1u); break; } } } } while (0)

struct XcdBarrier {
    unsigned* bar; unsigned x;
    volatile LAS unsigned* st;
};

__device__ __forceinline__ XcdBarrier xcd_barrier_post(unsigned* bar, volatile LAS unsigned* st) {
    XcdBarrier b; b.bar = bar; b.x = xb_xcc_id(); b.st = st;
    if (threadIdx.x == 0) (void)xb_add(&bar[XB_XCNT(b.x)], 1u);
    return b;
}
__device__ __forceinline__ void xcd_barrier_complete(unsigned* bar, unsigned x, unsigned& nloc, unsigned& nx) {
    const unsigned G = gridDim.x * gridDim.y * gridDim.z;
    unsigned sum, cnt, mine, sp = 0u;
    for (;;) {
        sum = 0u; cnt = 0u; mine = 0u;
#pragma unroll
        for (unsigned j = 0; j < 16; ++j) { const unsigned c = xb_ld(&bar[XB_XCNT(j)]); sum += c; cnt += (c > 0u) ? 1u : 0u; mine = (j == x) ? c : mine; }
        if (sum == G) break;
        __builtin_amdgcn_s_sleep(1);
        if ((++sp & 255u) == 0u) { if (xb_ld(&bar[XB_TMO])) break; if (sp > XB_SPIN_CAP) { atomicAdd(&bar[XB_TMO], 1u); break; } }
    }
    nloc = mine > 0u ? mine : 1u; nx = cnt > 0u ? cnt : 1u;
}

__device__ __forceinline__ void xcd_barrier(const XcdBarrier& b) {
    asm volatile("s_waitcnt vmcnt(0)" ::: "memory");
    __syncthreads();
    if (threadIdx.x == 0) {
        unsigned* bar = b.bar;
        __builtin_amdgcn_s_waitcnt(0);
        unsigned nloc = b.st[0], nx = b.st[1];
        if (nloc == 0u) { xcd_barrier_complete(bar, b.x, nloc, nx); b.st[0] = nloc; b.st[1] = nx; }
        const unsigned old = xb_add(&bar[XB_XSUB(b.x)], 1u);
        const unsigned gen = old / nloc;
        if (old + 1u == (gen + 1u) * nloc) {
            __builtin_amdgcn_fence(__ATOMIC_RELEASE, "agent");
            asm volatile("s_waitcnt vmcnt(0)" ::: "memory");
            const unsigned og = xb_add(&bar[XB_TOP], 1u);
            const unsigned tg = og / nx;
            if (og + 1u == (tg + 1u) * nx) xb_add(&bar[XB_TOPGEN], 1u);
            else XB_SPIN(xb_ld(&bar[XB_TOPGEN]) == tg, bar);
            __builtin_amdgcn_fence(__ATOMIC_ACQUIRE, "agent");
            xb_add(&bar[XB_XGEN(b.x)], 1u);
            asm volatile("s_waitcnt vmcnt(0)" ::: "memory");
        } else {
            XB_SPIN(xb_ld(&bar[XB_XGEN(b.x)]) == gen, bar);
            __builtin_amdgcn_fence(__ATOMIC_ACQUIRE, "agent");
            asm volatile("s_waitcnt vmcnt(0)" ::: "memory");
        }
    }
    __syncthreads();
}

struct Frame {
    LAS unsigned char* lds;
    volatile LAS unsigned* MISC;
    gu32* ctl;
    int wave;
    int vcu, G;
    const float* in[20]; float* out; unsigned char* ws;
};
#define WSP(T, off) ((T*)(F.ws + (off)))

__device__ __forceinline__ int win_rowmap(int n) {
    if (n >= 2560 && n < 3072) { const int cq = n - 2560, hd = cq >> 6, d = cq & 63; return 256 * (10 + (hd >> 2)) + 128 * (d >> 5) + 32 * (hd & 3) + (d & 31); }
    if (n >= 3072 && n < 3328) { const int c = n - 3072, hh = c >> 6, d = c & 63; return 3072 + 128 * (d >> 5) + 32 * hh + (d & 31); }
    if (n >= 3328) { const int c = n - 3328, z = c >> 10, cc = c & 1023; return 3328 + 256 * (cc >> 7) + 128 * z + (cc & 127); }
    return n;
}
template <int KIND>
__device__ __forceinline__ void p0_transpose_item(const float* W, int K, int N, bf16* WT, int row_off, const float* kscale, LAS float* scr, int item, int lane) {
    const int nblk = N / 32, kb = item / nblk, nb = item % nblk, k0 = 64 * kb, n0 = 32 * nb;
    float wv[32];
#pragma unroll
    for (int i = 0; i < 32; ++i) { const int kk = 2 * i + (lane >> 5); wv[i] = W[(size_t)(k0 + kk) * N + n0 + (lane & 31)]; }
#pragma unroll
    for (int i = 0; i < 32; ++i) { const int kk = 2 * i + (lane >> 5); const float sc = kscale ? kscale[k0 + kk] : 1.0f; scr[kk * 33 + (lane & 31)] = wv[i] * sc; }
    LDS_WAIT(); asm volatile("" ::: "memory");
    const int c = lane & 7;
#pragma unroll
    for (int j = 0; j < 4; ++j) { const int n = (lane >> 3) + 8 * j; const LAS float* s = scr + (8 * c) * 33 + n;
        v4u o; o.x = pk2(s[0 * 33], s[1 * 33]); o.y = pk2(s[2 * 33], s[3 * 33]); o.z = pk2(s[4 * 33], s[5 * 33]); o.w = pk2(s[6 * 33], s[7 * 33]);
        const int nn = n0 + n; const int drow = (KIND == 0) ? row_off + nn : ((KIND == 1) ? 256 * (nn >> 7) + (nn & 127) + row_off : win_rowmap(nn));
        *(GAS v4u*)(WT + (size_t)drow * K + k0 + 8 * c) = o; }
    LDS_WAIT(); asm volatile("" ::: "memory");
}
__device__ __forceinline__ void row_to_bf16(int lane, const float* xrow, bf16* orow, float* ssq16) {
    const GAS f32x4* xr = (const GAS f32x4*)xrow + lane;
    f32x4 v[4]; float s = 0.f;
#pragma unroll
    for (int j = 0; j < 4; ++j) { v[j] = xr[64 * j]; s += (v[j].x * v[j].x + v[j].y * v[j].y) + (v[j].z * v[j].z + v[j].w * v[j].w); }
    s = wave_sum(s);
    GAS unsigned long long* o8 = (GAS unsigned long long*)orow + lane;
#pragma unroll
    for (int j = 0; j < 4; ++j) o8[64 * j] = (unsigned long long)pk2(v[j].x, v[j].y) | ((unsigned long long)pk2(v[j].z, v[j].w) << 32);
    if (lane < 16) ssq16[lane] = (lane == 0) ? s : 0.f;
}
__device__ __forceinline__ void sincos_d(double a, float& sn, float& cs) {
    const double TWO_PI = 6.283185307179586476925286766559;
    const double k = __builtin_rint(a / TWO_PI); const double x = a - k * TWO_PI;
    const double x2 = x * x; double ts = 1.0, tc = 1.0, ss = 1.0, cc = 1.0;
#pragma unroll
    for (int i = 1; i <= 13; ++i) { tc = -tc * x2 / (double)((2 * i - 1) * (2 * i)); ts = -ts * x2 / (double)((2 * i) * (2 * i + 1)); cc += tc; ss += ts; }
    sn = (float)(ss * x); cs = (float)cc;
}
constexpr int I_G = (DM / 64) * (DFF / 32), I_D = (DFF / 64) * (DM / 32), I_IN = (DM / 64) * (NIN / 32), I_U = (HGW / 64) * (DM / 32), I_O = (DM / 64) * (DM / 32);
constexpr int CV_FFN1 = 2 * I_G + I_D, CV_IN = CV_FFN1 + I_IN, CV_ALL = CV_IN + 2 * I_U + I_O + 2 * I_G + I_D;
__device__ __forceinline__ void convert_items(Frame& F, int it_lo, int it_hi, int wrank, int nw) {
    LAS float* scr = (LAS float*)(F.lds + RING_OFF + F.wave * 16384);
    const int lane = (int)threadIdx.x & 63;
    bf16* Wb = WSP(bf16, WS_W);
    for (int it = it_lo + wrank; it < it_hi; it += nw) {
        int r = it;
        if (r < I_G) { p0_transpose_item<1>(F.in[3], DM, DFF, Wb + W_GU1 / 2, 0, F.in[2], scr, r, lane); continue; } r -= I_G;
        if (r < I_G) { p0_transpose_item<1>(F.in[4], DM, DFF, Wb + W_GU1 / 2, 128, F.in[2], scr, r, lane); continue; } r -= I_G;
        if (r < I_D) { p0_transpose_item<0>(F.in[5], DFF, DM, Wb + W_D1 / 2, 0, nullptr, scr, r, lane); continue; } r -= I_D;
        if (r < I_IN) { p0_transpose_item<2>(F.in[7], DM, NIN, Wb + W_IN / 2, 0, F.in[6], scr, r, lane); continue; } r -= I_IN;
        if (r < I_U) { p0_transpose_item<0>(F.in[13], HGW, DM, Wb + W_UP / 2, 0, nullptr, scr, r, lane); continue; } r -= I_U;
        if (r < I_U) { p0_transpose_item<0>(F.in[14], HGW, DM, Wb + W_UP / 2, 1024, nullptr, scr, r, lane); continue; } r -= I_U;
        if (r < I_O) { p0_transpose_item<0>(F.in[15], DM, DM, Wb + W_OUT / 2, 0, nullptr, scr, r, lane); continue; } r -= I_O;
        if (r < I_G) { p0_transpose_item<1>(F.in[17], DM, DFF, Wb + W_GU2 / 2, 0, F.in[16], scr, r, lane); continue; } r -= I_G;
        if (r < I_G) { p0_transpose_item<1>(F.in[18], DM, DFF, Wb + W_GU2 / 2, 128, F.in[16], scr, r, lane); continue; } r -= I_G;
        p0_transpose_item<0>(F.in[19], DFF, DM, Wb + W_D2 / 2, 0, nullptr, scr, r, lane);
    }
}
__device__ __forceinline__ void convert_in_idle_slot(Frame& F, int nwg, int it_lo, int it_hi) {
    const int cut = nwg % F.G, c = (int)blockIdx.x;
    if (c < cut) return;
    convert_items(F, it_lo, it_hi, (c - cut) * NWAVES + F.wave, (F.G - cut) * NWAVES);
    __syncthreads();
}
__device__ __forceinline__ void stagger_short_share(Frame& F, int nwg, int sleeps) {
    const int cut = nwg % F.G; if (cut == 0 || (int)blockIdx.x < cut) return;
    for (int i = 0; i < sleeps; ++i) __builtin_amdgcn_s_sleep(127);
}
__device__ __forceinline__ void p0_prologue(Frame& F) {
    const int gw = F.vcu * NWAVES + F.wave, NGW = F.G * NWAVES;
    convert_items(F, 0, CV_FFN1, gw, NGW);
    {
        const int lane = (int)threadIdx.x & 63;
        for (int m0 = gw; m0 < M; m0 += 4 * NGW) {
            f32x4 v[4][4]; float sq[4];
#pragma unroll
            for (int q = 0; q < 4; ++q) { const int m = m0 + q * NGW; const GAS f32x4* xr = (const GAS f32x4*)(F.in[0] + (size_t)(m < M ? m : m0) * DM) + lane;
#pragma unroll
                for (int j = 0; j < 4; ++j) v[q][j] = xr[64 * j]; }
#pragma unroll
            for (int q = 0; q < 4; ++q) { float t = 0.f;
#pragma unroll
                for (int j = 0; j < 4; ++j) t += (v[q][j].x * v[q][j].x + v[q][j].y * v[q][j].y) + (v[q][j].z * v[q][j].z + v[q][j].w * v[q][j].w);
                sq[q] = wave_sum(t); }
#pragma unroll
            for (int q = 0; q < 4; ++q) { const int m = m0 + q * NGW; if (m < M) {
                GAS unsigned long long* o8 = (GAS unsigned long long*)(WSP(bf16, WS_HB) + (size_t)m * DM) + lane;
#pragma unroll
                for (int j = 0; j < 4; ++j) o8[64 * j] = (unsigned long long)pk2(v[q][j].x, v[q][j].y) | ((unsigned long long)pk2(v[q][j].z, v[q][j].w) << 32);
                if (lane < 16) (WSP(float, WS_SSQ0) + (size_t)m * 16)[lane] = (lane == 0) ? sq[q] : 0.f; } }
        }
    }
    if (gw < NMETA) row_to_bf16(((int)threadIdx.x & 63), F.in[1] + (size_t)gw * DM, WSP(bf16, WS_MISC + MISC_METAB) + (size_t)gw * DM, WSP(float, WS_MISC + MISC_SSQ0M) + gw * 16);
    const int gt = F.vcu * (NWAVES * 64) + (int)threadIdx.x;
    if (gt < 320 * 16) {
        const int pos = gt >> 4, j = gt & 15;
        const double inv = (double)exp2f(-(float)j * (13.287712379549449f / 16.0f));
        float sn, cs; sincos_d((double)(pos < 256 ? pos : pos - 256) * inv, sn, cs);
        f32x2* tab = (pos < 256) ? WSP(f32x2, WS_MISC + MISC_ROPER) + pos * 16 + j : WSP(f32x2, WS_MISC + MISC_ROPEC) + (pos - 256) * 16 + j;
        *tab = (f32x2){cs, sn};
    } else if (gt < 320 * 16 + 1024) {
        const int i = gt - 320 * 16, k = i & 511; const float* lb = (i < 512) ? F.in[8] : F.in[9];
        const float a0 = lb[k], a1 = lb[512 + k];
        (i < 512 ? WSP(float, WS_MISC + MISC_OMLF) : WSP(float, WS_MISC + MISC_OMLB))[k] = 1.0f / (1.0f + __expf(a0 - a1));
    }
}

template <int NG, int KS>
__device__ __forceinline__ void thin_job(const bf16* A, const bf16* Bt, const int (&brow)[NG], int K, LAS float* red, f32x4 (&acc)[NG], int wave, int lane) {
    const int kbeg = wave * KS * 32;
    const bf16* ap = A + (size_t)(lane & 15) * K + kbeg + 8 * (lane >> 4);
#pragma unroll
    for (int g = 0; g < NG; ++g) acc[g] = (f32x4){0.f, 0.f, 0.f, 0.f};
    bf16x8 af[KS];
#pragma unroll
    for (int s2 = 0; s2 < KS; ++s2) af[s2] = *(const GAS bf16x8*)(ap + 32 * s2);
#pragma unroll
    for (int g = 0; g < NG; ++g) {
        const bf16* bp = Bt + (size_t)(brow[g] + (lane & 15)) * K + kbeg + 8 * (lane >> 4);
        bf16x8 bfr[KS];
#pragma unroll
        for (int s2 = 0; s2 < KS; ++s2) bfr[s2] = *(const GAS bf16x8*)(bp + 32 * s2);
#pragma unroll
        for (int s2 = 0; s2 < KS; ++s2) acc[g] = __builtin_amdgcn_mfma_f32_16x16x32_bf16(af[s2], bfr[s2], acc[g], 0, 0, 0);
    }
#pragma unroll
    for (int g = 0; g < NG; ++g) *(LAS f32x4*)(red + ((wave * NG + g) * 64 + lane) * 4) = acc[g];
    __syncthreads();
    if (wave == 0) {
#pragma unroll
        for (int g = 0; g < NG; ++g) { f32x4 sum = acc[g];
#pragma unroll
            for (int w2 = 1; w2 < 8; ++w2) sum += *(const LAS f32x4*)(red + ((w2 * NG + g) * 64 + lane) * 4);
            acc[g] = sum; }
    }
    __syncthreads();
}
__device__ __forceinline__ int slack_first(int nwg, int G, int njobs) { const int cut = nwg % G; return (cut && G - cut >= njobs) ? cut : 0; }
__device__ __forceinline__ void meta_p1(Frame& F) {
    const int job = (int)blockIdx.x - slack_first((M / 256) * (NGU / 256), F.G, DFF / 32); if (job < 0 || job >= DFF / 32) return;
    const int j0 = 32 * job, j1 = j0 + 16, lane = (int)threadIdx.x & 63;
    const int brow[4] = {256 * (j0 >> 7) + (j0 & 127), 256 * (j0 >> 7) + (j0 & 127) + 128, 256 * (j1 >> 7) + (j1 & 127), 256 * (j1 >> 7) + (j1 & 127) + 128};
    f32x4 acc[4];
    thin_job<4, 4>(WSP(bf16, WS_MISC + MISC_METAB), WSP(bf16, WS_W + W_GU1), brow, DM, (LAS float*)(F.lds + RING_OFF), acc, F.wave, lane);
    if (F.wave != 0) return;
    const float* ssq = WSP(float, WS_MISC + MISC_SSQ0M); bf16* act = WSP(bf16, WS_MISC + MISC_ACTM);
#pragma unroll
    for (int r = 0; r < 4; ++r) { const int row = 4 * (lane >> 4) + r; const float rs = rsqrtf(ssq[row * 16] * (1.0f / 1024.0f) + pg8::RMS_EPS);
        act[(size_t)row * DFF + j0 + (lane & 15)] = (bf16)f2bf(pg8::fast_silu(acc[0][r] * rs) * (acc[1][r] * rs));
        act[(size_t)row * DFF + j1 + (lane & 15)] = (bf16)f2bf(pg8::fast_silu(acc[2][r] * rs) * (acc[3][r] * rs)); }
}
__device__ __forceinline__ void meta_p2(Frame& F) {
    const int job = (int)blockIdx.x; if (job >= DM / 16) return;
    const int c0 = 16 * job, lane = (int)threadIdx.x & 63;
    const int brow[1] = {c0};
    f32x4 acc[1];
    thin_job<1, 11>(WSP(bf16, WS_MISC + MISC_ACTM), WSP(bf16, WS_W + W_D1), brow, DFF, (LAS float*)(F.lds + RING_OFF), acc, F.wave, lane);
    if (F.wave != 0) return;
    float* h1 = WSP(float, WS_MISC + MISC_H1M); bf16* h1b = WSP(bf16, WS_MISC + MISC_H1MB); float* ssqm = WSP(float, WS_MISC + MISC_SSQM);
#pragma unroll
    for (int r = 0; r < 4; ++r) { const int row = 4 * (lane >> 4) + r; const size_t o = (size_t)row * DM + c0 + (lane & 15);
        const float v = F.in[1][o] + 0.5f * acc[0][r]; h1[o] = v; h1b[o] = (bf16)f2bf(v);
        float sq = v * v; sq += __shfl_xor(sq, 1); sq += __shfl_xor(sq, 2); sq += __shfl_xor(sq, 4); sq += __shfl_xor(sq, 8);
        if ((lane & 15) == 0) ssqm[row * 64 + job] = sq; }
}
__device__ __forceinline__ void meta_p3(Frame& F) {
    const int lane = (int)threadIdx.x & 63;
    bf16* HV = WSP(bf16, WS_Z + Z_HV); bf16* ZFF = WSP(bf16, WS_Z + Z_ZFF); bf16* KB = WSP(bf16, WS_Z + Z_KB); bf16* VB = WSP(bf16, WS_Z + Z_VB);
    if ((int)blockIdx.x == F.G - 1) {
        const v4u zero = {0u, 0u, 0u, 0u};
        for (int p = (int)threadIdx.x; p < 112 * 512 / 8; p += NWAVES * 64) { ((GAS v4u*)HV)[p] = zero; ((GAS v4u*)ZFF)[p] = zero; }
        for (int p = (int)threadIdx.x; p < 112 * 128 / 8; p += NWAVES * 64) { ((GAS v4u*)(KB + (size_t)(M + 16) * 128))[p] = zero; ((GAS v4u*)(VB + (size_t)(M + 16) * 128))[p] = zero; }
    }
    const int job = (int)blockIdx.x - slack_first((M / 256) * (NIN / 256), F.G, 20); if (job < 0 || job >= 20) return;
    int brow[4];
    if (job < 16) {
#pragma unroll
        for (int g = 0; g < 4; ++g) brow[g] = (job < 8 ? 512 : 1024) + 64 * (job & 7) + 16 * g;
    } else {
#pragma unroll
        for (int g = 0; g < 4; ++g) brow[g] = 3072 + 128 * (g >> 1) + 32 * (job - 16) + 16 * (g & 1);
    }
    f32x4 x[4];
    thin_job<4, 4>(WSP(bf16, WS_MISC + MISC_H1MB), WSP(bf16, WS_W + W_IN), brow, DM, (LAS float*)(F.lds + RING_OFF), x, F.wave, lane);
    if (F.wave != 0) return;
    float rs4[4];
    { const f32x4* p = (const f32x4*)(WSP(float, WS_MISC + MISC_SSQM) + (lane >> 2) * 64 + (lane & 3) * 16);
      const f32x4 a = p[0], b = p[1], c = p[2], d = p[3];
      float sq = (((a[0] + a[1]) + (a[2] + a[3])) + ((b[0] + b[1]) + (b[2] + b[3]))) + (((c[0] + c[1]) + (c[2] + c[3])) + ((d[0] + d[1]) + (d[2] + d[3])));
      sq += __shfl_xor(sq, 1); sq += __shfl_xor(sq, 2);
      const float rsv = rsqrtf(sq * (1.0f / 1024.0f) + pg8::RMS_EPS);
#pragma unroll
      for (int r = 0; r < 4; ++r) rs4[r] = __shfl(rsv, 4 * (4 * (lane >> 4) + r)); }
    if (job < 16) {
        bf16* dst = (job < 8 ? HV : ZFF) + 64 * (job & 7);
#pragma unroll
        for (int r = 0; r < 4; ++r) { const int row = 4 * (lane >> 4) + r;
#pragma unroll
            for (int g = 0; g < 4; ++g) { float v = x[g][r] * rs4[r];
                if (job >= 8) v = __builtin_amdgcn_logf(1.0f - WSP(float, WS_MISC + MISC_OMLF)[64 * (job & 7) + 16 * g + (lane & 15)] * __builtin_amdgcn_rcpf(1.0f + __builtin_amdgcn_exp2f(v * 1.4426950408889634f)));
                dst[(size_t)(112 + row) * HGW + 16 * g + (lane & 15)] = (bf16)f2bf(v); } }
    } else {
        const int hh = job - 16;
#pragma unroll
        for (int r = 0; r < 4; ++r) {
            const int row = 4 * (lane >> 4) + r; float v[4]; float ss = 0.f;
#pragma unroll
            for (int g = 0; g < 4; ++g) { v[g] = x[g][r] * rs4[r]; ss += v[g] * v[g]; }
            if (hh < 2) { ss += __shfl_xor(ss, 1); ss += __shfl_xor(ss, 2); ss += __shfl_xor(ss, 4); ss += __shfl_xor(ss, 8);
                const float rn = rsqrtf(ss * (1.0f / 64.0f) + pg8::RMS_EPS);
#pragma unroll
                for (int g = 0; g < 4; ++g) v[g] *= rn * F.in[12][16 * g + (lane & 15)]; }
            bf16* dst = (hh < 2 ? KB : VB) + (size_t)(M + row) * 128 + 64 * (hh & 1);
#pragma unroll
            for (int g = 0; g < 4; ++g) dst[16 * g + (lane & 15)] = (bf16)f2bf(v[g]);
        }
    }
}

typedef LAS const char* lds_cptr;
typedef short v4i16_t __attribute__((ext_vector_type(4)));
__device__ __forceinline__ s16x4 vtr(lds_cptr p) { return __builtin_bit_cast(s16x4, __builtin_amdgcn_ds_read_tr16_b64_v4i16((LAS v4i16_t*)p)); }
__device__ __forceinline__ int crow(int r, int hi) { return (r & 3) + 8 * (r >> 2) + 4 * hi; }
__device__ __forceinline__ int hg_img_off(int tb, int k, int seg) { return tb * 8192 + (k ^ ((k >> 4) & 1)) * 64 + ((seg ^ (k >> 2)) & 3) * 16; }
__device__ __forceinline__ bf16x8 trfrag(lds_cptr img, int tb, int ks, int lane) {
    const int k0 = 16 * ks + 8 * (lane >> 5) + ((lane & 15) >> 2), seg = ((lane >> 4) & 1) * 2 + ((lane & 3) >> 1), sub = (lane & 1) * 8;
    const s16x4 lo = vtr(img + hg_img_off(tb, k0, seg) + sub), hi = vtr(img + hg_img_off(tb, k0 + 4, seg) + sub);
    return (bf16x8){lo[0], lo[1], lo[2], lo[3], hi[0], hi[1], hi[2], hi[3]};
}
__device__ __forceinline__ bf16* hg_slot(Frame& F, int dir, int j, int h) { return (bf16*)F.out + ((size_t)((dir * 128 + (j - 1)) * 4 + h) << 14); }

typedef unsigned u32x2g __attribute__((ext_vector_type(2)));
__device__ __forceinline__ void hg_load8(const bf16* base  , int sg, int cq, u32x2g (&r)[8]) {
    const bf16* p = base + (size_t)(8 * sg) * HGW + 4 * cq;
#pragma unroll
    for (int i = 0; i < 8; ++i) r[i] = *(const GAS u32x2g*)(p + (size_t)i * HGW);
}
__device__ __forceinline__ float hg_elem(const u32x2g (&r)[8], int i, int c) { const unsigned w = (c < 2) ? r[i].x : r[i].y; return (c & 1) ? __uint_as_float(w & 0xffff0000u) : __uint_as_float(w << 16); }
__device__ __forceinline__ unsigned hg_raw(const u32x2g (&r)[8], int i, int c) { const unsigned w = (c < 2) ? r[i].x : r[i].y; return (c & 1) ? (w >> 16) : (w & 0xffffu); }
__device__ __forceinline__ f32x4 hg_gates8(const u32x2g (&z)[8], float (&kk)[4][8], LAS float* tot, int sg, int cq) {
    f32x4 run = {0.f, 0.f, 0.f, 0.f};
#pragma unroll
    for (int c = 0; c < 4; ++c)
#pragma unroll
        for (int i = 0; i < 8; ++i) { const float g = hg_elem(z, i, c); run[c] += g; kk[c][i] = 1.0f - __builtin_amdgcn_exp2f(g); }
    *(LAS f32x4*)(tot + sg * 128 + 4 * cq) = run;
    return run;
}
__device__ __forceinline__ void hg_prefix(const LAS float* tot, const f32x4 own, int sg, int cq, int dir, f32x4& pre, f32x4& ref, f32x4& all) {
    f32x4 lo = {0.f, 0.f, 0.f, 0.f}, hi = lo, pf = lo;
#pragma unroll
    for (int s2 = 0; s2 < 16; ++s2) { const f32x4 v = *(const LAS f32x4*)(tot + s2 * 128 + 4 * cq); const float m = (s2 < sg) ? 1.0f : 0.0f;
        if (s2 < 8) lo += v; else hi += v;
        pf[0] = __builtin_fmaf(v[0], m, pf[0]); pf[1] = __builtin_fmaf(v[1], m, pf[1]); pf[2] = __builtin_fmaf(v[2], m, pf[2]); pf[3] = __builtin_fmaf(v[3], m, pf[3]); }
    all = lo + hi;
    if (dir) { pre = all - pf - own; ref = hi; } else { pre = pf; ref = lo; }
}
__device__ __forceinline__ v4u hg_pack8(const float (&x)[8], int dir) {
    v4u w;
    if (!dir) { w.x = pk2(x[0], x[1]); w.y = pk2(x[2], x[3]); w.z = pk2(x[4], x[5]); w.w = pk2(x[6], x[7]); }
    else { w.x = pk2(x[7], x[6]); w.y = pk2(x[5], x[4]); w.z = pk2(x[3], x[2]); w.w = pk2(x[1], x[0]); }
    return w;
}
__device__ __forceinline__ v4u hg_pack8raw(const u32x2g (&r)[8], int c, int dir) {
    v4u w;
    if (!dir) { w.x = hg_raw(r, 0, c) | (hg_raw(r, 1, c) << 16); w.y = hg_raw(r, 2, c) | (hg_raw(r, 3, c) << 16); w.z = hg_raw(r, 4, c) | (hg_raw(r, 5, c) << 16); w.w = hg_raw(r, 6, c) | (hg_raw(r, 7, c) << 16); }
    else { w.x = hg_raw(r, 7, c) | (hg_raw(r, 6, c) << 16); w.y = hg_raw(r, 5, c) | (hg_raw(r, 4, c) << 16); w.z = hg_raw(r, 3, c) | (hg_raw(r, 2, c) << 16); w.w = hg_raw(r, 1, c) | (hg_raw(r, 0, c) << 16); }
    return w;
}
template <int DIR> __device__ __forceinline__ void hg_pass2_state(const float (&kk)[8], const u32x2g (&zr)[8], int cc, float pre, float B, float (&kx)[8]) {
    float b = pre;
#pragma unroll
    for (int ii = 0; ii < 8; ++ii) { constexpr int dummy = 0; (void)dummy; const int i = DIR ? 7 - ii : ii; const float k = kk[i]; b += hg_elem(zr, i, cc); kx[i] = k * __builtin_amdgcn_exp2f(B - b); }
}
template <int DIR> __device__ __forceinline__ void hg_pass2_out(const float (&kk)[8], const u32x2g (&zr)[8], const u32x2g (&qr)[8], int cc, float pre, float rref, float (&qx)[8], float (&kx)[8]) {
    float b = pre;
#pragma unroll
    for (int ii = 0; ii < 8; ++ii) { const int i = DIR ? 7 - ii : ii; const float k = kk[i]; b += hg_elem(zr, i, cc); const float e = b - rref;
        qx[i] = hg_elem(qr, i, cc) * __builtin_amdgcn_exp2f(fminf(e, 115.f)); kx[i] = k * __builtin_amdgcn_exp2f(fminf(-e, 115.f)); }
}
#define HG4_DECODE(s_, c_, h_, d_, nv_) int c_, h_, d_; bool nv_; \
        if ((s_) < 8) { c_ = (s_) >> 2; h_ = (s_) & 3; d_ = 0; nv_ = true; } \
        else if ((s_) < 1016) { const int q_ = (s_) - 8; c_ = 2 + (q_ >> 3); h_ = (q_ >> 1) & 3; d_ = q_ & 1; nv_ = (d_ == 0); } \
        else { c_ = 128; h_ = (s_) - 1016; d_ = 1; nv_ = true; }
#define HG4_ISSUE_LOADS(s_) do { HG4_DECODE(s_, cN_, hN_, dN_, nvN_); const size_t cb_ = ((size_t)128 * cN_) * HGW + hN_ * 128; \
        hg_load8(WSP(bf16, WS_Z + (dN_ ? Z_ZFB : Z_ZFF)) + cb_, sg, cq, zr); if (nvN_) hg_load8(WSP(bf16, WS_Z + Z_HV) + cb_, sg, cq, vr); } while (0)
__device__ __forceinline__ void hg_state_phase(Frame& F) {
    const int w = F.wave;
    LAS float* tot = (LAS float*)(F.lds + HL_TOT);
    if (F.vcu >= 255) return;
    u32x2g zr[8], vr[8];
    { const int tid = threadIdx.x, cq = tid & 31, sg = tid >> 5; HG4_ISSUE_LOADS(4 * F.vcu); }
#pragma unroll 1
    for (int blk = F.vcu; blk < 255; blk += F.G)
#pragma unroll 1
    for (int js = 0; js < 4; ++js) {
        const int st = 4 * blk + js;
        int tid_ = threadIdx.x; asm volatile("" : "+v"(tid_));
        const int tid = tid_, lane = tid & 63, r = lane & 31, hi = lane >> 5, cq = tid & 31, sg = tid >> 5;
        HG4_DECODE(st, c, h, dir, newv);
        float kk[4][8];
        const f32x4 own = hg_gates8(zr, kk, tot, sg, cq);
        if (newv) {
#pragma unroll
            for (int cc = 0; cc < 4; ++cc) *(LAS v4u*)(F.lds + HL_VT + (4 * cq + cc) * HL_PITCH + sg * 16) = hg_pack8raw(vr, cc, 0);
        }
        __syncthreads();
        f32x4 pre, ref, B; hg_prefix(tot, own, sg, cq, dir, pre, ref, B);
#pragma unroll
        for (int cc = 0; cc < 4; ++cc) {
            float kx[8];
            if (dir) hg_pass2_state<1>(kk[cc], zr, cc, pre[cc], B[cc], kx); else hg_pass2_state<0>(kk[cc], zr, cc, pre[cc], B[cc], kx);
            *(LAS v4u*)(F.lds + HL_QH + (4 * cq + cc) * HL_PITCH + sg * 16) = hg_pack8(kx, 0);
        }
        if (sg == 0) { f32x4 dd; dd[0] = __builtin_amdgcn_exp2f(B[0]); dd[1] = __builtin_amdgcn_exp2f(B[1]); dd[2] = __builtin_amdgcn_exp2f(B[2]); dd[3] = __builtin_amdgcn_exp2f(B[3]); *(f32x4*)(WSP(float, WS_MISC + (dir ? MISC_DB : MISC_DF)) + c * HGW + h * 128 + 4 * cq) = dd; }
        { const int sn = (js < 3) ? st + 1 : 4 * (blk + F.G); if (js < 3 || blk + F.G < 255) HG4_ISSUE_LOADS(sn); }
        __syncthreads();
        const int vb = w >> 1;
#pragma unroll
        for (int kbi = 0; kbi < 2; ++kbi) {
            const int kb = 2 * (w & 1) + kbi; f32x16 acc = {};
#pragma unroll
            for (int ks = 0; ks < 8; ++ks) {
                const bf16x8 a = *(const LAS bf16x8*)(F.lds + HL_VT + (32 * vb + r) * HL_PITCH + (16 * ks + 8 * hi) * 2);
                const bf16x8 bq = *(const LAS bf16x8*)(F.lds + HL_QH + (32 * kb + r) * HL_PITCH + (16 * ks + 8 * hi) * 2);
                acc = __builtin_amdgcn_mfma_f32_32x32x16_bf16(bq, a, acc, 0, 0, 0);
            }
            LAS unsigned char* ut = F.lds + HL_ST + (32 * vb + r) * HL_PITCH + (32 * kb + 4 * hi) * 2;
#pragma unroll
            for (int q4 = 0; q4 < 4; ++q4) { u32x2g w; w.x = pk2(acc[4 * q4], acc[4 * q4 + 1]); w.y = pk2(acc[4 * q4 + 2], acc[4 * q4 + 3]); *(LAS u32x2g*)(ut + 16 * q4) = w; }
        }
        __syncthreads();
        { bf16* slot = hg_slot(F, dir, dir ? c - 1 : c + 1, h);
#pragma unroll
          for (int j = 0; j < 4; ++j) { const int p = tid + 512 * j, v = p >> 4, k8 = (p & 15) * 8; *(GAS v4u*)(slot + (size_t)v * 128 + k8) = *(const LAS v4u*)(F.lds + HL_ST + v * HL_PITCH + k8 * 2); } }
    }
    __syncthreads();
}
#undef HG4_ISSUE_LOADS
#undef HG4_DECODE
__device__ __forceinline__ void hg_scan_phase(Frame& F) {
    if ((int)threadIdx.x >= 256) return;
    for (int task = F.vcu * 256 + (int)threadIdx.x; task < 65536; task += F.G * 256) {
        const int dir = task >> 15, h = (task >> 13) & 3, p = task & 8191, v = p >> 6, k = (p & 63) * 2;
        const float* dd = WSP(float, WS_MISC + (dir ? MISC_DB : MISC_DF)) + h * 128 + k;
        unsigned* base = (unsigned*)(hg_slot(F, dir, 1, h) + v * 128 + k);
        const size_t jstride = (size_t)4 * 8192;
        const int j0 = dir ? 127 : 1, step = dir ? -1 : 1;
        unsigned w0 = base[(size_t)(j0 - 1) * jstride]; float s0 = pg8::bf_lo(w0), s1 = pg8::bf_hi(w0);
#pragma unroll 1
        for (int n = 0; n < 127 - dir; n += 32) {
            unsigned wv[32]; f32x2 dv[32];
#pragma unroll
            for (int q = 0; q < 32; ++q) { const int j = j0 + step * (n + q + 1); const bool ok = (n + q) < 127 - dir; const int jj = ok ? j : j0;
                wv[q] = base[(size_t)(jj - 1) * jstride]; dv[q] = *(const f32x2*)(dd + (size_t)(jj - step) * HGW); }
#pragma unroll
            for (int q = 0; q < 32; ++q) { if ((n + q) < 127 - dir) { const int j = j0 + step * (n + q + 1);
                s0 = dv[q].x * s0 + pg8::bf_lo(wv[q]); s1 = dv[q].y * s1 + pg8::bf_hi(wv[q]);
                base[(size_t)(j - 1) * jstride] = pk2(s0, s1); } }
        }
    }
}
template <int CTRL> __device__ __forceinline__ float dpp_add(float v) { return v + __builtin_bit_cast(float, __builtin_amdgcn_update_dpp(0, __builtin_bit_cast(int, v), CTRL, 0xf, 0xf, false)); }
#define HG_ISSUE_LOADS(cN, hN, dirN) do { \
        const size_t cb_ = ((size_t)128 * (cN)) * HGW + (hN) * 128; \
        hg_load8(WSP(bf16, WS_Z + ((dirN) ? Z_ZFB : Z_ZFF)) + cb_, sg, cq, zr); \
        const bool hs_ = !((dirN) == 1 && (cN) == 128); const bf16* sl_ = hg_slot(F, (dirN), hs_ ? (cN) : 1, (hN)); \
        _Pragma("unroll") for (int j_ = 0; j_ < 4; ++j_) { const int p_ = tid + 512 * j_; sraw[j_] = *(const GAS v4u*)(sl_ + (size_t)(p_ >> 4) * 128 + (p_ & 15) * 8); } } while (0)
__device__ __forceinline__ void hg_out_phase(Frame& F, bf16* yabase) {
    const int w = F.wave, vh = w >> 2, tb = vh ? 3 - (w & 3) : (w & 3);
    LAS float* tot = (LAS float*)(F.lds + HL_TOT); LAS float* er = (LAS float*)(F.lds + HL_ER); LAS float* ssqx = (LAS float*)(F.lds + HL_SSQ); LAS float* ox = (LAS float*)(F.lds);
    const lds_cptr QH = (lds_cptr)(F.lds + HL_QH), KH = (lds_cptr)(F.lds + HL_KH);
    const int nun = (512 - F.vcu + F.G - 1) / F.G;
    if (nun <= 0) return;
    u32x2g zr[8]; v4u sraw[4];
    { const int tid = threadIdx.x, cq = tid & 31, sg = tid >> 5; HG_ISSUE_LOADS(1 + (F.vcu >> 2), F.vcu & 3, 0); }
    f32x16 of0 = {}, of1 = {};
#pragma unroll 1
    for (int st = 0; st < 2 * nun; ++st) {
        int tid_ = threadIdx.x; asm volatile("" : "+v"(tid_));
        const int tid = tid_, lane = tid & 63, r = lane & 31, hi = lane >> 5, cq = tid & 31, sg = tid >> 5;
        const int uid = F.vcu + (st >> 1) * F.G, c = 1 + (uid >> 2), h = uid & 3, dir = st & 1;
        const bool hasS = !(dir == 1 && c == 128);
        const int sgu = dir ? 15 - sg : sg;
        u32x2g qr[8], vr[8];
        { const size_t cb = ((size_t)128 * c) * HGW + h * 128; hg_load8(WSP(bf16, WS_Z + Z_HQ) + cb, sg, cq, qr); hg_load8(WSP(bf16, WS_Z + Z_HV) + cb, sg, cq, vr); }
        float kk[4][8];
        const f32x4 own = hg_gates8(zr, kk, tot, sg, cq);
#pragma unroll
        for (int cc = 0; cc < 4; ++cc) *(LAS v4u*)(F.lds + HL_VT + (4 * cq + cc) * HL_PITCH + sgu * 16) = hg_pack8raw(vr, cc, dir);
        __syncthreads();
        f32x4 pre, rref, ball; hg_prefix(tot, own, sg, cq, dir, pre, rref, ball);
#pragma unroll
        for (int cc = 0; cc < 4; ++cc) {
            float qx[8], kx[8];
            if (dir) hg_pass2_out<1>(kk[cc], zr, qr, cc, pre[cc], rref[cc], qx, kx); else hg_pass2_out<0>(kk[cc], zr, qr, cc, pre[cc], rref[cc], qx, kx);
            const int off = hg_img_off(sgu >> 2, 4 * cq + cc, sgu & 3);
            *(LAS v4u*)(F.lds + HL_QH + off) = hg_pack8(qx, dir); *(LAS v4u*)(F.lds + HL_KH + off) = hg_pack8(kx, dir);
        }
        if (sg == 0) { f32x4 ee; ee[0] = __builtin_amdgcn_exp2f(rref[0]); ee[1] = __builtin_amdgcn_exp2f(rref[1]); ee[2] = __builtin_amdgcn_exp2f(rref[2]); ee[3] = __builtin_amdgcn_exp2f(rref[3]); *(LAS f32x4*)(er + 4 * cq) = ee; }
        __syncthreads();
        if (hasS) {
#pragma unroll
            for (int j = 0; j < 4; ++j) { const int p = tid + 512 * j, v = p >> 4, k8 = (p & 15) * 8;
                const v4u sv = sraw[j];
                const f32x4 e0 = *(const LAS f32x4*)(er + k8), e1 = *(const LAS f32x4*)(er + k8 + 4); v4u o;
                o.x = pk2(pg8::bf_lo(sv.x) * e0[0], pg8::bf_hi(sv.x) * e0[1]); o.y = pk2(pg8::bf_lo(sv.y) * e0[2], pg8::bf_hi(sv.y) * e0[3]);
                o.z = pk2(pg8::bf_lo(sv.z) * e1[0], pg8::bf_hi(sv.z) * e1[1]); o.w = pk2(pg8::bf_lo(sv.w) * e1[2], pg8::bf_hi(sv.w) * e1[3]);
                *(LAS v4u*)(F.lds + HL_ST + v * HL_PITCH + k8 * 2) = o; }
        }
        if (st + 1 < 2 * nun) { const int uidn = F.vcu + ((st + 1) >> 1) * F.G; HG_ISSUE_LOADS(1 + (uidn >> 2), uidn & 3, (st + 1) & 1); }
        __syncthreads();
        f32x16 o0 = {}, o1 = {};
        bf16x8 qf[8];
#pragma unroll
        for (int ks = 0; ks < 8; ++ks) qf[ks] = trfrag(QH, tb, ks, lane);
        if (hasS) {
#pragma unroll
            for (int ks = 0; ks < 8; ++ks) {
                const bf16x8 a = qf[ks];
                const bf16x8 b0 = *(const LAS bf16x8*)(F.lds + HL_ST + (64 * vh + r) * HL_PITCH + (16 * ks + 8 * hi) * 2);
                const bf16x8 b1 = *(const LAS bf16x8*)(F.lds + HL_ST + (64 * vh + 32 + r) * HL_PITCH + (16 * ks + 8 * hi) * 2);
                o0 = __builtin_amdgcn_mfma_f32_32x32x16_bf16(a, b0, o0, 0, 0, 0); o1 = __builtin_amdgcn_mfma_f32_32x32x16_bf16(a, b1, o1, 0, 0, 0);
            }
        }
#pragma unroll 1
        for (int sb = 0; sb <= tb; ++sb) {
            f32x16 ct = {};
#pragma unroll
            for (int ks = 0; ks < 8; ++ks) { const bf16x8 a = trfrag(KH, sb, ks, lane); ct = __builtin_amdgcn_mfma_f32_32x32x16_bf16(a, qf[ks], ct, 0, 0, 0); }
            if (sb == tb) {
                int rr = r - 4 * hi; asm volatile("" : "+v"(rr));
#pragma unroll
                for (int g = 0; g < 16; ++g) if ((g & 3) + 8 * (g >> 2) > rr) ct[g] = 0.f;
            }
            v4u pw[2];
#pragma unroll
            for (int s2 = 0; s2 < 2; ++s2) { pw[s2].x = pk2(ct[8 * s2], ct[8 * s2 + 1]); pw[s2].y = pk2(ct[8 * s2 + 2], ct[8 * s2 + 3]); pw[s2].z = pk2(ct[8 * s2 + 4], ct[8 * s2 + 5]); pw[s2].w = pk2(ct[8 * s2 + 6], ct[8 * s2 + 7]); }
#pragma unroll
            for (int s2 = 0; s2 < 2; ++s2) {
                const bf16x8 pa = __builtin_bit_cast(bf16x8, pw[s2]);
                const LAS unsigned char* v0 = F.lds + HL_VT + (64 * vh + r) * HL_PITCH + (32 * sb + 16 * s2 + 4 * hi) * 2; const LAS unsigned char* v1 = v0 + 32 * HL_PITCH;
                const s16x4 a0 = *(const LAS s16x4*)v0, a1 = *(const LAS s16x4*)(v0 + 16), c0 = *(const LAS s16x4*)v1, c1 = *(const LAS s16x4*)(v1 + 16);
                o0 = __builtin_amdgcn_mfma_f32_32x32x16_bf16(pa, (bf16x8){a0[0], a0[1], a0[2], a0[3], a1[0], a1[1], a1[2], a1[3]}, o0, 0, 0, 0);
                o1 = __builtin_amdgcn_mfma_f32_32x32x16_bf16(pa, (bf16x8){c0[0], c0[1], c0[2], c0[3], c1[0], c1[1], c1[2], c1[3]}, o1, 0, 0, 0);
            }
        }
        __syncthreads();
        if (dir == 0) { of0 = o0; of1 = o1; }
        else {
            int lane2 = lane; asm volatile("" : "+v"(lane2)); const int r2 = lane2 & 31, hi2 = lane2 >> 5;
            int ub = (32 * tb + 4 * hi2) * OX_PITCH + 64 * vh + r2; asm volatile("" : "+v"(ub));
#pragma unroll
            for (int g = 0; g < 16; ++g) { const int cg = ((g & 3) + 8 * (g >> 2)) * OX_PITCH; ox[ub + cg] = o0[g]; ox[ub + cg + 32] = o1[g]; }
            int tid2 = tid; asm volatile("" : "+v"(tid2));
            v4u hgr[4];
            { const bf16* hgp = WSP(bf16, WS_Z + Z_HG) + ((size_t)128 * c + (tid2 >> 2)) * HGW + h * 128 + 32 * (tid2 & 3);
#pragma unroll
              for (int j = 0; j < 4; ++j) hgr[j] = *(const GAS v4u*)(hgp + 8 * j); }
            const float* ow = F.in[10] + h * 128 + 64 * vh + r2; const float w0 = ow[0], w1 = ow[32];
            __syncthreads();
            int tbase = 32 * tb + 4 * hi2; asm volatile("" : "+v"(tbase));
            { const int rb = (127 - tbase) * OX_PITCH + 64 * vh + r2;
              float sqv[16];
#pragma unroll
              for (int g = 0; g < 16; ++g) { const int cg = (g & 3) + 8 * (g >> 2);
                of0[g] += ox[rb - cg * OX_PITCH]; of1[g] += ox[rb - cg * OX_PITCH + 32];
                sqv[g] = of0[g] * of0[g] + of1[g] * of1[g]; }
#pragma unroll
              for (int g = 0; g < 16; ++g) { float sq = sqv[g]; sq = dpp_add<0xB1>(sq); sq = dpp_add<0x4E>(sq); sq = dpp_add<0x141>(sq); sq = dpp_add<0x140>(sq); sqv[g] = sq; }
              if ((r2 & 15) == 0) {
#pragma unroll
                for (int g = 0; g < 16; ++g) { const int cg = (g & 3) + 8 * (g >> 2); ssqx[(tbase + cg) * 4 + 2 * vh + (r2 >> 4)] = sqv[g]; } } }
            __syncthreads();
            { const int yb = tbase * OX_PITCH + 64 * vh + r2;
#pragma unroll
              for (int g = 0; g < 16; ++g) { const int cg = (g & 3) + 8 * (g >> 2);
                const f32x4 pp = *(const LAS f32x4*)(ssqx + (tbase + cg) * 4);
                const float rn = rsqrtf(((pp[0] + pp[1]) + (pp[2] + pp[3])) * (1.0f / 128.0f) + pg8::RMS_EPS);
                ox[yb + cg * OX_PITCH] = of0[g] * rn * w0; ox[yb + cg * OX_PITCH + 32] = of1[g] * rn * w1; } }
            __syncthreads();
            { const int t = tid2 >> 2, c0 = 32 * (tid2 & 3);
              bf16* ya = yabase + ((size_t)128 * c + t) * HGW + h * 128 + c0;
#pragma unroll
              for (int j = 0; j < 4; ++j) { const f32x4 y0 = *(const LAS f32x4*)(ox + t * OX_PITCH + c0 + 8 * j), y1 = *(const LAS f32x4*)(ox + t * OX_PITCH + c0 + 8 * j + 4); const v4u gq = hgr[j]; v4u o;
                  o.x = pk2(y0[0] * pg8::bf_lo(gq.x), y0[1] * pg8::bf_hi(gq.x)); o.y = pk2(y0[2] * pg8::bf_lo(gq.y), y0[3] * pg8::bf_hi(gq.y));
                  o.z = pk2(y1[0] * pg8::bf_lo(gq.z), y1[1] * pg8::bf_hi(gq.z)); o.w = pk2(y1[2] * pg8::bf_lo(gq.w), y1[3] * pg8::bf_hi(gq.w));
                  *(GAS v4u*)(ya + 8 * j) = o; } }
            __syncthreads();
        }
    }
}
#undef HG_ISSUE_LOADS

struct Args { const float* in[20]; float* out; unsigned char* ws; int ph_lo, ph_hi; };
__global__ void __launch_bounds__(NWAVES * 64, 2) mk_fwd(Args args) {
    extern __shared__ __attribute__((aligned(16))) unsigned char lds[];
    Frame F;
    F.lds = (LAS unsigned char*)lds;
    F.MISC = (volatile LAS unsigned*)(F.lds + MISC_OFF);
    F.wave = __builtin_amdgcn_readfirstlane((int)threadIdx.x >> 6);
    F.G = gridDim.x; { const int bx = blockIdx.x; F.vcu = (F.G % 8 == 0) ? (bx % 8) * (F.G / 8) + bx / 8 : bx; }
    F.ws = args.ws; F.out = args.out;
#pragma unroll
    for (int i = 0; i < 20; ++i) F.in[i] = args.in[i];
    F.ctl = (gu32*)(F.ws + WS_CTL);
    for (int u = (int)threadIdx.x; u < (LDS_BYTES - LDSCTL_OFF) / 4; u += NWAVES * 64) ((LAS unsigned*)(F.lds + LDSCTL_OFF))[u] = 0u;
    __syncthreads();
    XcdBarrier bar; bar.bar = (unsigned*)(F.ctl + CW_BAR); bar.x = 0; bar.st = nullptr;
    if (N_LAUNCHES == 1) bar = xcd_barrier_post((unsigned*)(F.ctl + CW_BAR), F.MISC + 8);
    const int lo = args.ph_lo, hi = args.ph_hi;
    bf16* Wb = WSP(bf16, WS_W); bf16* HB = WSP(bf16, WS_HB); bf16* ACT = WSP(bf16, WS_Z); bf16* MIXED = WSP(bf16, WS_Z + Z_HV);

#ifndef PHMASK
#define PHMASK 0x7ff
#endif
#define IN(k) (((PHMASK >> (k)) & 1) && lo <= (k) && (k) < hi)
#define SEAM(k) do { if ((k) + 1 < hi) xcd_barrier(bar); } while (0)
#define PH_GATEUP(W_off, SSQ_off) do { \
        pg8::Gemm g{HB, Wb + (W_off) / 2, M, NGU, DM}; pg8::RsOrder S; S.init(M, NGU, F.G, (int)blockIdx.x); S.ssqp = WSP(float, SSQ_off); S.tab = (LAS float*)(F.lds + RS_OFF); S.prefill(); \
        pg8::EpiSwiglu E{ACT, (const LAS float*)(F.lds + RS_OFF), DFF}; \
        pg8::gemm_phase<pg8::EpiSwiglu, pg8::RsOrder, true, true>(F.lds + RING_OFF, g, S, E); } while (0)
#define PH_RES(Aptr, W_off, Kdim, BASE32, BASE16, OUT32, HBOUT, SSQOUT, SCALE) do { \
        pg8::Gemm g{Aptr, Wb + (W_off) / 2, M, DM, Kdim}; pg8::StaticOrder S; S.init(M, DM, F.G, (int)blockIdx.x); \
        if (S.nwg <= F.G) { pg8::EpiResT E{BASE16, OUT32, HBOUT, SSQOUT, SCALE}; pg8::gemm_phase<pg8::EpiResT, pg8::StaticOrder, true, true>(F.lds + RING_OFF, g, S, E); }     \
        else { pg8::EpiRes E{BASE32, BASE16, OUT32, HBOUT, SSQOUT, SCALE}; pg8::gemm_phase<pg8::EpiRes, pg8::StaticOrder, true, true>(F.lds + RING_OFF, g, S, E); } } while (0)

#ifndef DUP_PHASE
#define DUP_PHASE -1
#endif
#define DUP(k) (DUP_PHASE == (k))
    if (IN(0)) { if (DUP(0)) { p0_prologue(F); xcd_barrier(bar); } p0_prologue(F); SEAM(0); }
    if (IN(1)) { if (DUP(1)) { meta_p1(F); PH_GATEUP(W_GU1, WS_SSQ0); xcd_barrier(bar); } meta_p1(F); convert_in_idle_slot(F, (M / 256) * (NGU / 256), CV_FFN1, CV_IN); PH_GATEUP(W_GU1, WS_SSQ0); SEAM(1); }
    if (IN(2)) { if (DUP(2)) { meta_p2(F); PH_RES(ACT, W_D1, DFF, (const float*)nullptr, HB, (float*)nullptr, HB, WSP(float, WS_SSQ1), 0.5f); xcd_barrier(bar); } meta_p2(F); PH_RES(ACT, W_D1, DFF, (const float*)nullptr, HB, (float*)nullptr, HB, WSP(float, WS_SSQ1), 0.5f); SEAM(2); }
#define PH_MIX() do { \
        meta_p3(F); \
        pg8::Gemm g{HB, Wb + W_IN / 2, M, NIN, DM}; pg8::RsOrder S; S.init(M, NIN, F.G, (int)blockIdx.x); S.ssqp = WSP(float, WS_SSQ1); S.tab = (LAS float*)(F.lds + RS_OFF); S.prefill(); \
        pg8::EpiMix E{(const LAS float*)(F.lds + RS_OFF), WSP(bf16, WS_Z + Z_HQ) + 128 * HGW, WSP(bf16, WS_Z + Z_HV) + 128 * HGW, WSP(bf16, WS_Z + Z_ZFF) + 128 * HGW, WSP(bf16, WS_Z + Z_ZFB) + 128 * HGW, WSP(bf16, WS_Z + Z_HG) + 128 * HGW, \
                      WSP(bf16, WS_Z + Z_QO), WSP(bf16, WS_Z + Z_KB), WSP(bf16, WS_Z + Z_VB), WSP(bf16, WS_Z + Z_GA), WSP(bf16, WS_Z + Z_GB), \
                      F.in[11], F.in[12], WSP(pg8::f32x2, WS_MISC + MISC_ROPER), WSP(pg8::f32x2, WS_MISC + MISC_ROPEC), attn_body::C2, WSP(float, WS_MISC + MISC_OMLF), WSP(float, WS_MISC + MISC_OMLB)}; \
        pg8::gemm_phase<pg8::EpiMix, pg8::RsOrder, true, true>(F.lds + RING_OFF, g, S, E); } while (0)
    if (IN(3)) { if (DUP(3)) { PH_MIX(); xcd_barrier(bar); } convert_in_idle_slot(F, (M / 256) * (NIN / 256), CV_IN, CV_ALL); PH_MIX(); SEAM(3); }
    if (IN(4)) { if (DUP(4)) { hg_state_phase(F); xcd_barrier(bar); } hg_state_phase(F); SEAM(4); }
    if (IN(5)) {
        if (DUP(5)) { const attn_body::AttnTensors ATd{WSP(bf16, WS_Z + Z_QO), WSP(bf16, WS_Z + Z_KB), WSP(bf16, WS_Z + Z_VB), Wb, F.in[11], F.in[12]}; attn_body::attn_phase<8>((char*)lds + RING_OFF, ATd, F.vcu, F.G); xcd_barrier(bar); }
        hg_scan_phase(F);
        const attn_body::AttnTensors AT{WSP(bf16, WS_Z + Z_QO), WSP(bf16, WS_Z + Z_KB), WSP(bf16, WS_Z + Z_VB), WSP(bf16, WS_Z + Z_QO), F.in[11], F.in[12]};
        attn_body::attn_phase<8>((char*)lds + RING_OFF, AT, F.vcu, F.G);
        SEAM(5);
    }
    if (IN(6)) { if (DUP(6)) { hg_out_phase(F, Wb); xcd_barrier(bar); } hg_out_phase(F, WSP(bf16, WS_Z + Z_HQ)); SEAM(6); }
    for (int rep7 = 0; rep7 < (DUP(7) ? 2 : 1); ++rep7)
    if (IN(7)) {
        if (rep7) xcd_barrier(bar);
        pg8::Gemm g{WSP(bf16, WS_Z + Z_HQ) + 128 * HGW, Wb + W_UP / 2, 2 * M, 2 * DM, HGW}; pg8::UpOrder S; S.init(F.G, (int)blockIdx.x);
        pg8::EpiUp E{WSP(bf16, WS_Z + Z_GA), WSP(bf16, WS_Z + Z_GB), MIXED};
        pg8::gemm_phase<pg8::EpiUp, pg8::UpOrder, true, true>(F.lds + RING_OFF, g, S, E);
        SEAM(7);
    }
    if (IN(8)) { PH_RES(MIXED, W_OUT, DM, (const float*)nullptr, HB, (float*)nullptr, HB, WSP(float, WS_SSQ2), 1.0f); SEAM(8); }
    if (IN(9)) { if (DUP(9)) { PH_GATEUP(W_GU2, WS_SSQ2); xcd_barrier(bar); } stagger_short_share(F, (M / 256) * (NGU / 256), 3); PH_GATEUP(W_GU2, WS_SSQ2); SEAM(9); }
    if (IN(10)) { PH_RES(ACT, W_D2, DFF, (const float*)nullptr, HB, F.out, (bf16*)nullptr, (float*)nullptr, 0.5f);
    }
#undef IN
#undef SEAM
}

extern "C" void kernel_launch(void* const* d_in, const int* in_sizes, int n_in, void* d_out, int out_size, void* d_ws, size_t ws_size, hipStream_t stream) {
    static int grid = 0;
    if (grid == 0) {
        if (n_in != 20 || in_sizes[0] != M * DM || out_size != M * DM || ws_size < WS_END) { fprintf(stderr, "kernel_launch: built for 20 inputs, x/out of %d floats, >= %zu bytes of workspace; got n_in %d, in0 %d, out %d, ws %zu; nothing launched\n", M * DM, (size_t)WS_END, n_in, n_in > 0 ? in_sizes[0] : -1, out_size, ws_size); grid = -1; return; }
        int dev = 0, cus = 0, per_cu = 0;
        if (hipGetDevice(&dev) != hipSuccess || hipDeviceGetAttribute(&cus, hipDeviceAttributeMultiprocessorCount, dev) != hipSuccess) { fprintf(stderr, "kernel_launch: device query failed\n"); grid = -1; return; }
        if (hipFuncSetAttribute((const void*)mk_fwd, hipFuncAttributeMaxDynamicSharedMemorySize, LDS_BYTES) != hipSuccess) { fprintf(stderr, "kernel_launch: hipFuncSetAttribute failed\n"); grid = -1; return; }
        if (hipOccupancyMaxActiveBlocksPerMultiprocessor(&per_cu, (const void*)mk_fwd, NWAVES * 64, LDS_BYTES) != hipSuccess || per_cu < 1) { fprintf(stderr, "kernel_launch: occupancy query reports %d workgroups per CU\n", per_cu); per_cu = 1; }
        (void)hipGetLastError();
        if (cus < DFF / 16) { fprintf(stderr, "kernel_launch: %d CUs; the meta-token side path deals one job per workgroup and needs >= %d workgroups; nothing launched\n", cus, DFF / 16); grid = -1; return; }
        grid = cus;
    }
    if (grid < 0) return;
    if (hipMemsetAsync((char*)d_ws + WS_CTL, 0, CTL_ZERO_BYTES, stream) != hipSuccess) { fprintf(stderr, "kernel_launch: memset failed\n"); return; }
    Args a{};
    for (int i = 0; i < 20; ++i) a.in[i] = (const float*)d_in[i];
    a.out = (float*)d_out; a.ws = (unsigned char*)d_ws;
    for (int li = 0; li < N_LAUNCHES; ++li) {
        a.ph_lo = (N_LAUNCHES == 1) ? 0 : li; a.ph_hi = (N_LAUNCHES == 1) ? N_PHASES : li + 1;
        hipLaunchKernelGGL(mk_fwd, dim3(grid), dim3(NWAVES * 64), LDS_BYTES, stream, a);
        const hipError_t le = hipPeekAtLastError();
        if (le != hipSuccess) { fprintf(stderr, "kernel_launch: launch %d failed: %s\n", li, hipGetErrorName(le)); break; }
    }
}
```

Baseline: 1.370 ms.

## Add XCD-local barriers, row-block permutation, and several epilogue and scheduling tweaks

Introduces an XCD-local barrier, used between phases when the grid is 256 workgroups. It first checks that each XCD holds exactly its own set of blocks, and falls back to the full grid barrier otherwise. The tile order gets a row-block permutation mode so that rows produced on one XCD are consumed by the same XCD after the local seams. Other changes: the accumulator zeroing and the next-tile computation move into the first k-step, base loads in the transposed residual epilogue are prefetched earlier, and the mix epilogue sigmoids use exp2/rcp with one fewer conversion. The barrier generation counters are now kept in LDS, and the control-zeroing region is shrunk. The local barriers depend on data locality assumptions being correct and add risk of wrong ordering if the permutation does not match the producers.

New measurement: 1.328 ms. 3.1% less time.

```diff
diff --git a/kernel.hip b/kernel.hip
--- a/kernel.hip
+++ b/kernel.hip
@@ -2,6 +2,9 @@
 #include <cstdio>
 #include <cstdint>
 #include <cmath>
+#ifndef USIL_MIX
+#define USIL_MIX 2
+#endif
 namespace pg8 {
 #define PG8_LAS __attribute__((address_space(3)))
 typedef unsigned short bf16_t;
@@ -18,13 +21,15 @@
 struct Gemm { const bf16_t* A; const bf16_t* Bt; int M, N, K; };
 
 struct StaticOrder {
-    int nM, nN, nwg, G, c;
-    __host__ __device__ void init(int M, int N, int G_, int c_) { nM = M / BM; nN = N / BM; nwg = nM * nN; G = G_; c = c_; }
+    int nM, nN, nwg, G, c, pmode;
+    __host__ __device__ void init(int M, int N, int G_, int c_) { nM = M / BM; nN = N / BM; nwg = nM * nN; G = G_; c = c_; pmode = 0; }
     __host__ __device__ bool next(int i, Unit& u) const {
         const long L = (long)i * G + c; if (L >= nwg) return false;
         int wgid = (int)L; { const int q = nwg / NXCD, r = nwg % NXCD, xcd = wgid % NXCD, off = wgid / NXCD; wgid = (xcd < r ? xcd * (q + 1) : r * (q + 1) + (xcd - r) * q) + off; }
-        const int nig = WGM * nN, gid = wgid / nig, fm = gid * WGM, gsz = (nM - fm) < WGM ? (nM - fm) : WGM;
-        u.pm = fm + ((wgid % nig) % gsz); u.pn = (wgid % nig) / gsz; u.idx = i; return true;
+        const int nig = WGM * nN, gid = wgid / nig, fm = gid * WGM, gsz = (nM % WGM == 0) ? WGM : ((nM - fm) < WGM ? (nM - fm) : WGM);
+        u.pm = fm + ((wgid % nig) % gsz); u.pn = (wgid % nig) / gsz; u.idx = i;
+        if (pmode) { const int j = u.pm & 7, gq = u.pm >> 3; u.pm = 4 * gq + (j & 3) + ((j & 4) ? 32 : 0); }
+        return true;
     }
     __device__ __forceinline__ void a_ready(const Unit&) const {}
     __device__ __forceinline__ void done(const Unit&) const {}
@@ -68,7 +73,7 @@
 }
 
 struct EpiSwiglu {
-    static constexpr bool PERM = true, AFTER_DRAIN = false, KEEP_ACC = false;
+    static constexpr bool PERM = true, AFTER_DRAIN = false, KEEP_ACC = false; static constexpr int USIL = 3;
     bf16_t* O; const PG8_LAS float* tab; int ldo;
     __device__ __forceinline__ void operator()(const f32x4 (&acc)[2][2][4][2], const Unit& u, int wr, int wc, int fr, int fq) const {
         const int row0 = u.pm * BM + wr * 64 + fr, col0 = u.pn * HALF + wc * 32 + 8 * fq;
@@ -89,7 +94,7 @@
 };
 
 struct EpiRes {
-    static constexpr bool PERM = false, AFTER_DRAIN = false, KEEP_ACC = false;
+    static constexpr bool PERM = false, AFTER_DRAIN = false, KEEP_ACC = false; static constexpr int USIL = 3;
     const float* base32; const bf16_t* base16; float* out32; bf16_t* hb; float* ssqp; float scale;
     __device__ __forceinline__ void operator()(const f32x4 (&acc)[2][2][4][2], const Unit& u, int wr, int wc, int fr, int fq) const {
         const int row0 = u.pm * BM + wr * 64 + fr, col0 = u.pn * BM + wc * 32 + 4 * fq;
@@ -122,19 +127,19 @@
 
 template <int CTRL> __device__ __forceinline__ float dpp_addf(float v) { return v + __builtin_bit_cast(float, __builtin_amdgcn_update_dpp(0, __builtin_bit_cast(int, v), CTRL, 0xf, 0xf, false)); }
 struct EpiResT {
-    static constexpr bool PERM = false, AFTER_DRAIN = true, KEEP_ACC = false;
+    static constexpr bool PERM = false, AFTER_DRAIN = true, KEEP_ACC = false; static constexpr int USIL = 3;
     static constexpr int TP = 260;
     const bf16_t* base16; float* out32; bf16_t* hb; float* ssqp; float scale;
     __device__ __forceinline__ void operator()(const f32x4 (&)[2][2][4][2], const Unit&, int, int, int, int) const {}
     __device__ __forceinline__ void fused(const f32x4 (&acc)[2][2][4][2], const Unit& u, int wr, int wc, int fr, int fq, PG8_LAS unsigned char* lds, int wid, int lane) const {
         PG8_LAS float* T = (PG8_LAS float*)lds;
         const int tid = wid * 64 + lane, rr = tid >> 5, cc = (tid & 31) * 8;
+        u32x4 bqa[2][8];
+#pragma unroll
+        for (int i = 0; i < 8; ++i) bqa[0][i] = *(const u32x4*)(base16 + (size_t)(u.pm * BM + rr) * 1024 + u.pn * BM + cc + (size_t)(16 * i) * 1024);
 #pragma unroll
         for (int ai = 0; ai < 2; ++ai) {
             const size_t g0 = (size_t)(u.pm * BM + ai * HALF + rr) * 1024 + u.pn * BM + cc;
-            u32x4 bq[8];
-#pragma unroll
-            for (int i = 0; i < 8; ++i) bq[i] = *(const u32x4*)(base16 + g0 + (size_t)(16 * i) * 1024);
 #pragma unroll
             for (int bj = 0; bj < 2; ++bj)
 #pragma unroll
@@ -142,10 +147,14 @@
 #pragma unroll
                     for (int n = 0; n < 2; ++n) *(PG8_LAS f32x4*)(T + (wr * 64 + 16 * m + fr) * TP + bj * HALF + wc * 32 + 16 * n + 4 * fq) = acc[ai][bj][m][n];
             __syncthreads();
+            if (ai == 0) {
+#pragma unroll
+                for (int i = 0; i < 8; ++i) bqa[1][i] = *(const u32x4*)(base16 + (size_t)(u.pm * BM + HALF + rr) * 1024 + u.pn * BM + cc + (size_t)(16 * i) * 1024);
+            }
 #pragma unroll
             for (int i = 0; i < 8; ++i) {
                 const f32x4 a0 = *(const PG8_LAS f32x4*)(T + (rr + 16 * i) * TP + cc), a1 = *(const PG8_LAS f32x4*)(T + (rr + 16 * i) * TP + cc + 4);
-                const u32x4 w = bq[i]; const size_t g = g0 + (size_t)(16 * i) * 1024;
+                const u32x4 w = bqa[ai][i]; const size_t g = g0 + (size_t)(16 * i) * 1024;
                 const f32x4 v0 = (f32x4){bf_lo(w.x), bf_hi(w.x), bf_lo(w.y), bf_hi(w.y)} + a0 * scale, v1 = (f32x4){bf_lo(w.z), bf_hi(w.z), bf_lo(w.w), bf_hi(w.w)} + a1 * scale;
                 if (out32) { *(f32x4*)(out32 + g) = v0; *(f32x4*)(out32 + g + 4) = v1; }
                 if (hb) { u32x4 o; o.x = cvt_pk_bf16(v0[0], v0[1]); o.y = cvt_pk_bf16(v0[2], v0[3]); o.z = cvt_pk_bf16(v1[0], v1[1]); o.w = cvt_pk_bf16(v1[2], v1[3]); *(u32x4*)(hb + g) = o; }
@@ -161,7 +170,7 @@
 };
 
 struct EpiMix {
-    static constexpr bool PERM = true, AFTER_DRAIN = false, KEEP_ACC = false;
+    static constexpr bool PERM = true, AFTER_DRAIN = false, KEEP_ACC = false; static constexpr int USIL = USIL_MIX;
     const PG8_LAS float* tab;
     bf16_t *HQ, *HV, *ZFF, *ZFB, *HG;
     bf16_t *QO; bf16_t *KB, *VB;
@@ -202,17 +211,13 @@
 #pragma unroll
                 for (int m = 0; m < 4; ++m) {
                     const int row = row0 + ai * HALF + m * 16; const float rs = tab[u.idx * BM + ai * HALF + wr * 64 + m * 16 + fr];
-                    float sb[8], ra[8];
+                    float sb[8], ra[8]; const float c1 = rs * -1.4426950408889634f;
 #pragma unroll
                     for (int n = 0; n < 2; ++n)
 #pragma unroll
-                        for (int i = 0; i < 4; ++i) sb[4 * n + i] = fmaxf(fast_sigmoid(acc[ai][1][m][n][i] * rs), 1e-30f);
+                        for (int i = 0; i < 4; ++i) { const float db = fminf(1.0f + __builtin_amdgcn_exp2f(acc[ai][1][m][n][i] * c1), 1e30f), da = 1.0f + __builtin_amdgcn_exp2f(acc[ai][0][m][n][i] * c1);
+                            sb[4 * n + i] = __builtin_amdgcn_rcpf(db); ra[4 * n + i] = db * __builtin_amdgcn_rcpf(da); }
                     u32x4 wb; wb.x = cvt_pk_bf16(sb[0], sb[1]); wb.y = cvt_pk_bf16(sb[2], sb[3]); wb.z = cvt_pk_bf16(sb[4], sb[5]); wb.w = cvt_pk_bf16(sb[6], sb[7]);
-                    const float gbr[8] = {bf_lo(wb.x), bf_hi(wb.x), bf_lo(wb.y), bf_hi(wb.y), bf_lo(wb.z), bf_hi(wb.z), bf_lo(wb.w), bf_hi(wb.w)};
-#pragma unroll
-                    for (int n = 0; n < 2; ++n)
-#pragma unroll
-                        for (int i = 0; i < 4; ++i) ra[4 * n + i] = fast_sigmoid(acc[ai][0][m][n][i] * rs) * __builtin_amdgcn_rcpf(gbr[4 * n + i]);
                     u32x4 wa; wa.x = cvt_pk_bf16(ra[0], ra[1]); wa.y = cvt_pk_bf16(ra[2], ra[3]); wa.z = cvt_pk_bf16(ra[4], ra[5]); wa.w = cvt_pk_bf16(ra[6], ra[7]);
                     *(u32x4*)(GA + (size_t)row * 1024 + col0) = wa; *(u32x4*)(GB + (size_t)row * 1024 + col0) = wb;
                 }
@@ -276,7 +281,7 @@
 };
 
 struct EpiUp {
-    static constexpr bool PERM = true, AFTER_DRAIN = false, KEEP_ACC = true;
+    static constexpr bool PERM = true, AFTER_DRAIN = false, KEEP_ACC = true; static constexpr int USIL = 3;
     const bf16_t *R, *GB; bf16_t* MX;
     __device__ __forceinline__ bool keep(const Unit& u) const { return u.pn < 4; }
     __device__ __forceinline__ void operator()(f32x4 (&acc)[2][2][4][2], const Unit& u, int wr, int wc, int fr, int fq) const {
@@ -341,14 +346,10 @@
     Unit cur, nxt; int ui = 0;
     if (!S.next(0, cur)) return;
     f32x4 acc[2][2][4][2];
-#pragma unroll
-    for (int a = 0; a < 2; ++a)
-#pragma unroll
-        for (int b = 0; b < 2; ++b)
-#pragma unroll
-            for (int m = 0; m < 4; ++m)
-#pragma unroll
-                for (int n = 0; n < 2; ++n) acc[a][b][m][n] = (f32x4){0.f, 0.f, 0.f, 0.f};
+    bool zero_acc = true;
+#define PG8_ZERO_ACC() do { _Pragma("unroll") for (int a = 0; a < 2; ++a) _Pragma("unroll") for (int b = 0; b < 2; ++b) _Pragma("unroll") for (int m = 0; m < 4; ++m) _Pragma("unroll") for (int n = 0; n < 2; ++n) acc[a][b][m][n] = (f32x4){0.f, 0.f, 0.f, 0.f}; } while (0)
+    constexpr bool UZ = SP2 && (Epi::USIL & 1) != 0, UN = SP2 && (Epi::USIL & 2) != 0;
+    if constexpr (!UZ) { PG8_ZERO_ACC(); zero_acc = false; }
     bf16x8 At[4][2], B0[2][2], B1[2][2];
     const char* cA = (const char*)g.A + (size_t)cur.pm * tstep; const char* cB = (const char*)g.Bt + (size_t)cur.pn * tstep;
     S.a_ready(cur);
@@ -366,8 +367,9 @@
         PG8_WAIT_V(6); PG8_BAR;
     }
     for (;;) {
-        const bool has_next = S.next(ui + 1, nxt);
-        const char* nA = has_next ? (const char*)g.A + (size_t)nxt.pm * tstep : cA; const char* nB = has_next ? (const char*)g.Bt + (size_t)nxt.pn * tstep : cB;
+        bool has_next = false; const char* nA = cA; const char* nB = cB;
+        if (!UN || nt <= 2) { has_next = S.next(ui + 1, nxt); nA = has_next ? (const char*)g.A + (size_t)nxt.pm * tstep : cA; nB = has_next ? (const char*)g.Bt + (size_t)nxt.pn * tstep : cB; }
+        if (!UZ || nt <= 2) { if (zero_acc) { PG8_ZERO_ACC(); zero_acc = false; } }
         for (int t = 0; t < nt; t += 2) {
             const bool last = (t == nt - 2);
             const char* a1 = cA + (size_t)(t + 1) * kstep;
@@ -378,6 +380,8 @@
 #define PG8_WVF(nn, nf) do { if (fin) { PG8_WAIT_V(nf); } else { PG8_WAIT_V(nn); } } while (0)
             if constexpr (SP2) {
             PG8_LDB(B0, 0, 0); PG8_LDB(B1, 0, 1); PG8_SCHED; PG8_LDA(At, 0, 0); PG8_STAGE(PG8_SA(1, 0), a1, voffA); PG8_STAGE(PG8_SA(1, 1), a1 + hstep, voffA);
+            if ((UZ || UN) && t == 0 && nt > 2) { PG8_SCHED; if constexpr (UZ) { if (zero_acc) { PG8_ZERO_ACC(); zero_acc = false; } }
+                if constexpr (UN) { has_next = S.next(ui + 1, nxt); nA = has_next ? (const char*)g.A + (size_t)nxt.pm * tstep : cA; nB = has_next ? (const char*)g.Bt + (size_t)nxt.pn * tstep : cB; } PG8_SCHED; }
             PG8_WAIT_V(8); PG8_WAIT_L(0); PG8_BAR; PG8_MMA(0, 0, At, B0); PG8_MMA(0, 1, At, B1); PG8_BAR; PG8_SCHED;
             PG8_LDA(At, 0, 1); if (!fin) { PG8_STAGE(PG8_SB(0, 0), b2, voffB); PG8_STAGE(PG8_SB(0, 1), b2 + hstep, voffB); }
             PG8_WVF(6, 2); PG8_WAIT_L(0); PG8_BAR; PG8_MMA(1, 0, At, B0); PG8_MMA(1, 1, At, B1); PG8_BAR; PG8_SCHED;
@@ -408,15 +412,7 @@
         if constexpr (!Epi::AFTER_DRAIN) { E(acc, cur, wr, wc, fr, fq); S.done(cur); }
         bool keep_acc = false; if constexpr (Epi::KEEP_ACC) keep_acc = E.keep(cur);
         if (!has_next) break;
-        if (!keep_acc)
-#pragma unroll
-        for (int a = 0; a < 2; ++a)
-#pragma unroll
-            for (int b = 0; b < 2; ++b)
-#pragma unroll
-                for (int m = 0; m < 4; ++m)
-#pragma unroll
-                    for (int n = 0; n < 2; ++n) acc[a][b][m][n] = (f32x4){0.f, 0.f, 0.f, 0.f};
+        zero_acc = !keep_acc;
         cur = nxt; cA = nA; cB = nB; ++ui;
         if constexpr (ALIGN_EPI) { if (wr == 1) PG8_BAR; }
     }
@@ -434,6 +430,7 @@
 #undef PG8_WAIT_L
 #undef PG8_BAR
 #undef PG8_SCHED
+#undef PG8_ZERO_ACC
 #undef PG8_WVF
 }
 }
@@ -948,7 +945,7 @@
 constexpr int HROWS = M + 128;
 
 constexpr size_t MiB = 1u << 20;
-constexpr size_t WS_CTL = 0, CTL_ZERO_BYTES = 1 * MiB;
+constexpr size_t WS_CTL = 0, CTL_ZERO_BYTES = 32768;
 constexpr size_t WS_MISC = 1 * MiB;
 constexpr size_t MISC_ROPER = 0, MISC_ROPEC = 32768, MISC_OMLF = 40960, MISC_OMLB = 43008, MISC_METAB = 45056, MISC_SSQ0M = 77824, MISC_ACTM = 78848, MISC_H1M = 168960, MISC_H1MB = 234496,
                  MISC_SSQM = 267264, MISC_DF = 271360, MISC_DB = 535552, MISC_END = 799744;
@@ -996,6 +993,7 @@
     return v;
 }
 #define XB_TMO      128
+#define XB_SEEN(j)  (160 + (j))
 #define XB_XCNT(j)  (256  + 64 * (j))
 #define XB_XSUB(j)  (1280 + 64 * (j))
 #define XB_XGEN(j)  (2304 + 64 * (j))
@@ -1003,6 +1001,7 @@
 #define XB_TOPGEN   3392
 #define XCD_BAR_WORDS 3456
 #define XB_SPIN_CAP (1u << 18)
+static_assert((size_t)(CW_BAR + XCD_BAR_WORDS) * 4 <= CTL_ZERO_BYTES, "barrier words inside the zeroed prefix");
 
 __device__ __forceinline__ unsigned xb_ld(unsigned* p)              { return __hip_atomic_load(p, __ATOMIC_RELAXED, __HIP_MEMORY_SCOPE_AGENT); }
 __device__ __forceinline__ unsigned xb_add(unsigned* p, unsigned v) { return __hip_atomic_fetch_add(p, v, __ATOMIC_RELAXED, __HIP_MEMORY_SCOPE_AGENT); }
@@ -1017,7 +1016,7 @@
 
 __device__ __forceinline__ XcdBarrier xcd_barrier_post(unsigned* bar, volatile LAS unsigned* st) {
     XcdBarrier b; b.bar = bar; b.x = xb_xcc_id(); b.st = st;
-    if (threadIdx.x == 0) (void)xb_add(&bar[XB_XCNT(b.x)], 1u);
+    if (threadIdx.x == 0) { (void)__hip_atomic_fetch_or(&bar[XB_SEEN(b.x)], 1u << (blockIdx.x & 7u), __ATOMIC_RELAXED, __HIP_MEMORY_SCOPE_AGENT); (void)xb_add(&bar[XB_XCNT(b.x)], 1u); }
     return b;
 }
 __device__ __forceinline__ void xcd_barrier_complete(unsigned* bar, unsigned x, unsigned& nloc, unsigned& nx) {
@@ -1042,21 +1041,19 @@
         __builtin_amdgcn_s_waitcnt(0);
         unsigned nloc = b.st[0], nx = b.st[1];
         if (nloc == 0u) { xcd_barrier_complete(bar, b.x, nloc, nx); b.st[0] = nloc; b.st[1] = nx; }
+        __builtin_amdgcn_fence(__ATOMIC_ACQUIRE, "agent");
         const unsigned old = xb_add(&bar[XB_XSUB(b.x)], 1u);
-        const unsigned gen = old / nloc;
+        const unsigned gen = b.st[4], tg = b.st[5]; b.st[4] = gen + 1u; b.st[5] = tg + 1u;
         if (old + 1u == (gen + 1u) * nloc) {
             __builtin_amdgcn_fence(__ATOMIC_RELEASE, "agent");
             asm volatile("s_waitcnt vmcnt(0)" ::: "memory");
             const unsigned og = xb_add(&bar[XB_TOP], 1u);
-            const unsigned tg = og / nx;
             if (og + 1u == (tg + 1u) * nx) xb_add(&bar[XB_TOPGEN], 1u);
             else XB_SPIN(xb_ld(&bar[XB_TOPGEN]) == tg, bar);
-            __builtin_amdgcn_fence(__ATOMIC_ACQUIRE, "agent");
             xb_add(&bar[XB_XGEN(b.x)], 1u);
             asm volatile("s_waitcnt vmcnt(0)" ::: "memory");
         } else {
             XB_SPIN(xb_ld(&bar[XB_XGEN(b.x)]) == gen, bar);
-            __builtin_amdgcn_fence(__ATOMIC_ACQUIRE, "agent");
             asm volatile("s_waitcnt vmcnt(0)" ::: "memory");
         }
     }
@@ -1073,6 +1070,41 @@
 };
 #define WSP(T, off) ((T*)(F.ws + (off)))
 
+__device__ __forceinline__ void xcd_barrier_local(const XcdBarrier& b) {
+    asm volatile("s_waitcnt vmcnt(0)" ::: "memory");
+    __syncthreads();
+    bool full = false;
+    if (threadIdx.x == 0) {
+        unsigned* bar = b.bar;
+        __builtin_amdgcn_s_waitcnt(0);
+        unsigned ok = b.st[2];
+        if (ok == 0u) {
+            const unsigned G = gridDim.x; unsigned good = (G % 8u == 0u && b.st[0] == G / 8u) ? 1u : 0u, all = 0u;
+#pragma unroll
+            for (unsigned j = 0; j < 16; ++j) { const unsigned m = xb_ld(&bar[XB_SEEN(j)]); if (m & (m - 1u)) good = 0u; if (all & m) good = 0u; all |= m; }
+            if (all != 0xffu) good = 0u;
+            ok = good ? 1u : 2u; b.st[2] = ok;
+        }
+        if (ok == 1u) {
+            const unsigned nloc = b.st[0];
+            __builtin_amdgcn_fence(__ATOMIC_ACQUIRE, "agent");
+            const unsigned old = xb_add(&bar[XB_XSUB(b.x)], 1u);
+            const unsigned gen = b.st[4]; b.st[4] = gen + 1u;
+            if (old + 1u == (gen + 1u) * nloc) {
+                xb_add(&bar[XB_XGEN(b.x)], 1u);
+                asm volatile("s_waitcnt vmcnt(0)" ::: "memory");
+            } else {
+                XB_SPIN(xb_ld(&bar[XB_XGEN(b.x)]) == gen, bar);
+                asm volatile("s_waitcnt vmcnt(0)" ::: "memory");
+            }
+        } else full = true;
+    }
+    full = __builtin_amdgcn_readfirstlane((int)full) != 0;
+    if (threadIdx.x == 0) b.st[3] = full ? 1u : 0u;
+    __syncthreads();
+    if (b.st[3]) xcd_barrier(b);
+}
+
 __device__ __forceinline__ int win_rowmap(int n) {
     if (n >= 2560 && n < 3072) { const int cq = n - 2560, hd = cq >> 6, d = cq & 63; return 256 * (10 + (hd >> 2)) + 128 * (d >> 5) + 32 * (hd & 3) + (d & 31); }
     if (n >= 3072 && n < 3328) { const int c = n - 3072, hh = c >> 6, d = c & 63; return 3072 + 128 * (d >> 5) + 32 * hh + (d & 31); }
@@ -1082,16 +1114,20 @@
 template <int KIND>
 __device__ __forceinline__ void p0_transpose_item(const float* W, int K, int N, bf16* WT, int row_off, const float* kscale, LAS float* scr, int item, int lane) {
     const int nblk = N / 32, kb = item / nblk, nb = item % nblk, k0 = 64 * kb, n0 = 32 * nb;
-    float wv[32];
-#pragma unroll
-    for (int i = 0; i < 32; ++i) { const int kk = 2 * i + (lane >> 5); wv[i] = W[(size_t)(k0 + kk) * N + n0 + (lane & 31)]; }
-#pragma unroll
-    for (int i = 0; i < 32; ++i) { const int kk = 2 * i + (lane >> 5); const float sc = kscale ? kscale[k0 + kk] : 1.0f; scr[kk * 33 + (lane & 31)] = wv[i] * sc; }
+    constexpr int TP = 66;
+    const int kr = lane >> 3, nq = lane & 7;
+    f32x4 wv[8];
+#pragma unroll
+    for (int i = 0; i < 8; ++i) wv[i] = *(const GAS f32x4*)(W + (size_t)(k0 + 8 * i + kr) * N + n0 + 4 * nq);
+#pragma unroll
+    for (int i = 0; i < 8; ++i) { const int kk = 8 * i + kr; const float sc = kscale ? kscale[k0 + kk] : 1.0f; LAS float* d = scr + (4 * nq) * TP + kk;
+        d[0] = wv[i][0] * sc; d[TP] = wv[i][1] * sc; d[2 * TP] = wv[i][2] * sc; d[3 * TP] = wv[i][3] * sc; }
     LDS_WAIT(); asm volatile("" ::: "memory");
     const int c = lane & 7;
 #pragma unroll
-    for (int j = 0; j < 4; ++j) { const int n = (lane >> 3) + 8 * j; const LAS float* s = scr + (8 * c) * 33 + n;
-        v4u o; o.x = pk2(s[0 * 33], s[1 * 33]); o.y = pk2(s[2 * 33], s[3 * 33]); o.z = pk2(s[4 * 33], s[5 * 33]); o.w = pk2(s[6 * 33], s[7 * 33]);
+    for (int j = 0; j < 4; ++j) { const int n = (lane >> 3) + 8 * j; const LAS f32x2* s2 = (const LAS f32x2*)(scr + n * TP + 8 * c);
+        const f32x2 a = s2[0], b = s2[1], e = s2[2], f = s2[3];
+        v4u o; o.x = pk2(a[0], a[1]); o.y = pk2(b[0], b[1]); o.z = pk2(e[0], e[1]); o.w = pk2(f[0], f[1]);
         const int nn = n0 + n; const int drow = (KIND == 0) ? row_off + nn : ((KIND == 1) ? 256 * (nn >> 7) + (nn & 127) + row_off : win_rowmap(nn));
         *(GAS v4u*)(WT + (size_t)drow * K + k0 + 8 * c) = o; }
     LDS_WAIT(); asm volatile("" ::: "memory");
@@ -1163,9 +1199,16 @@
                 sq[q] = wave_sum(t); }
 #pragma unroll
             for (int q = 0; q < 4; ++q) { const int m = m0 + q * NGW; if (m < M) {
-                GAS unsigned long long* o8 = (GAS unsigned long long*)(WSP(bf16, WS_HB) + (size_t)m * DM) + lane;
-#pragma unroll
-                for (int j = 0; j < 4; ++j) o8[64 * j] = (unsigned long long)pk2(v[q][j].x, v[q][j].y) | ((unsigned long long)pk2(v[q][j].z, v[q][j].w) << 32);
+                bf16* orow = WSP(bf16, WS_HB) + (size_t)m * DM;
+#pragma unroll
+                for (int jp = 0; jp < 2; ++jp) {
+                    const unsigned a0 = pk2(v[q][2 * jp].x, v[q][2 * jp].y), a1 = pk2(v[q][2 * jp].z, v[q][2 * jp].w), b0 = pk2(v[q][2 * jp + 1].x, v[q][2 * jp + 1].y), b1 = pk2(v[q][2 * jp + 1].z, v[q][2 * jp + 1].w);
+                    const bool odd = lane & 1;
+                    const unsigned s0 = odd ? a0 : b0, s1 = odd ? a1 : b1;
+                    const unsigned r0 = (unsigned)__builtin_amdgcn_update_dpp(0, (int)s0, 0xB1, 0xf, 0xf, false), r1 = (unsigned)__builtin_amdgcn_update_dpp(0, (int)s1, 0xB1, 0xf, 0xf, false);
+                    v4u o; o.x = odd ? r0 : a0; o.y = odd ? r1 : a1; o.z = odd ? b0 : r0; o.w = odd ? b1 : r1;
+                    *(GAS v4u*)(orow + (2 * jp + (lane & 1)) * 256 + 8 * (lane >> 1)) = o;
+                }
                 if (lane < 16) (WSP(float, WS_SSQ0) + (size_t)m * 16)[lane] = (lane == 0) ? sq[q] : 0.f; } }
         }
     }
@@ -1215,8 +1258,7 @@
     __syncthreads();
 }
 __device__ __forceinline__ int slack_first(int nwg, int G, int njobs) { const int cut = nwg % G; return (cut && G - cut >= njobs) ? cut : 0; }
-__device__ __forceinline__ void meta_p1(Frame& F) {
-    const int job = (int)blockIdx.x - slack_first((M / 256) * (NGU / 256), F.G, DFF / 32); if (job < 0 || job >= DFF / 32) return;
+__device__ __forceinline__ void meta_p1_job(Frame& F, int job) {
     const int j0 = 32 * job, j1 = j0 + 16, lane = (int)threadIdx.x & 63;
     const int brow[4] = {256 * (j0 >> 7) + (j0 & 127), 256 * (j0 >> 7) + (j0 & 127) + 128, 256 * (j1 >> 7) + (j1 & 127), 256 * (j1 >> 7) + (j1 & 127) + 128};
     f32x4 acc[4];
@@ -1227,6 +1269,16 @@
     for (int r = 0; r < 4; ++r) { const int row = 4 * (lane >> 4) + r; const float rs = rsqrtf(ssq[row * 16] * (1.0f / 1024.0f) + pg8::RMS_EPS);
         act[(size_t)row * DFF + j0 + (lane & 15)] = (bf16)f2bf(pg8::fast_silu(acc[0][r] * rs) * (acc[1][r] * rs));
         act[(size_t)row * DFF + j1 + (lane & 15)] = (bf16)f2bf(pg8::fast_silu(acc[2][r] * rs) * (acc[3][r] * rs)); }
+}
+__device__ __forceinline__ void meta_p1(Frame& F) {
+    const int nwg = (M / 256) * (NGU / 256), cut = nwg % F.G, ns = F.G - cut;
+    if (cut && 2 * ns >= DFF / 32) {
+#pragma unroll 1
+        for (int job = (int)blockIdx.x - cut; job >= 0 && job < DFF / 32; job += ns) meta_p1_job(F, job);
+        return;
+    }
+    const int job = (int)blockIdx.x - slack_first(nwg, F.G, DFF / 32); if (job < 0 || job >= DFF / 32) return;
+    meta_p1_job(F, job);
 }
 __device__ __forceinline__ void meta_p2(Frame& F) {
     const int job = (int)blockIdx.x; if (job >= DM / 16) return;
@@ -1245,12 +1297,14 @@
 __device__ __forceinline__ void meta_p3(Frame& F) {
     const int lane = (int)threadIdx.x & 63;
     bf16* HV = WSP(bf16, WS_Z + Z_HV); bf16* ZFF = WSP(bf16, WS_Z + Z_ZFF); bf16* KB = WSP(bf16, WS_Z + Z_KB); bf16* VB = WSP(bf16, WS_Z + Z_VB);
-    if ((int)blockIdx.x == F.G - 1) {
+    const int first3 = slack_first((M / 256) * (NIN / 256), F.G, 20); const bool grp0 = (F.G == 256) && (first3 > 0) && (first3 % 8 == 0) && (first3 + 8 * 20 < F.G);
+    if ((int)blockIdx.x == (grp0 ? first3 + 8 * 20 : F.G - 1)) {
         const v4u zero = {0u, 0u, 0u, 0u};
         for (int p = (int)threadIdx.x; p < 112 * 512 / 8; p += NWAVES * 64) { ((GAS v4u*)HV)[p] = zero; ((GAS v4u*)ZFF)[p] = zero; }
         for (int p = (int)threadIdx.x; p < 112 * 128 / 8; p += NWAVES * 64) { ((GAS v4u*)(KB + (size_t)(M + 16) * 128))[p] = zero; ((GAS v4u*)(VB + (size_t)(M + 16) * 128))[p] = zero; }
     }
-    const int job = (int)blockIdx.x - slack_first((M / 256) * (NIN / 256), F.G, 20); if (job < 0 || job >= 20) return;
+    int job = (int)blockIdx.x - first3; if (grp0) job = (job >= 0 && (job & 7) == 0) ? job >> 3 : -1;
+    if (job < 0 || job >= 20) return;
     int brow[4];
     if (job < 16) {
 #pragma unroll
@@ -1340,22 +1394,26 @@
     else { w.x = pk2(x[7], x[6]); w.y = pk2(x[5], x[4]); w.z = pk2(x[3], x[2]); w.w = pk2(x[1], x[0]); }
     return w;
 }
-__device__ __forceinline__ v4u hg_pack8raw(const u32x2g (&r)[8], int c, int dir) {
+__device__ __forceinline__ v4u hg_pack8raw(const u32x2g (&r)[8], int c, int  ) {
+    const unsigned sel = (c & 1) ? 0x07060302u : 0x05040100u;
     v4u w;
-    if (!dir) { w.x = hg_raw(r, 0, c) | (hg_raw(r, 1, c) << 16); w.y = hg_raw(r, 2, c) | (hg_raw(r, 3, c) << 16); w.z = hg_raw(r, 4, c) | (hg_raw(r, 5, c) << 16); w.w = hg_raw(r, 6, c) | (hg_raw(r, 7, c) << 16); }
-    else { w.x = hg_raw(r, 7, c) | (hg_raw(r, 6, c) << 16); w.y = hg_raw(r, 5, c) | (hg_raw(r, 4, c) << 16); w.z = hg_raw(r, 3, c) | (hg_raw(r, 2, c) << 16); w.w = hg_raw(r, 1, c) | (hg_raw(r, 0, c) << 16); }
+#define HG_W(i) ((c < 2) ? r[i].x : r[i].y)
+    w.x = __builtin_amdgcn_perm(HG_W(1), HG_W(0), sel); w.y = __builtin_amdgcn_perm(HG_W(3), HG_W(2), sel); w.z = __builtin_amdgcn_perm(HG_W(5), HG_W(4), sel); w.w = __builtin_amdgcn_perm(HG_W(7), HG_W(6), sel);
+#undef HG_W
     return w;
 }
-template <int DIR> __device__ __forceinline__ void hg_pass2_state(const float (&kk)[8], const u32x2g (&zr)[8], int cc, float pre, float B, float (&kx)[8]) {
-    float b = pre;
-#pragma unroll
-    for (int ii = 0; ii < 8; ++ii) { constexpr int dummy = 0; (void)dummy; const int i = DIR ? 7 - ii : ii; const float k = kk[i]; b += hg_elem(zr, i, cc); kx[i] = k * __builtin_amdgcn_exp2f(B - b); }
-}
-template <int DIR> __device__ __forceinline__ void hg_pass2_out(const float (&kk)[8], const u32x2g (&zr)[8], const u32x2g (&qr)[8], int cc, float pre, float rref, float (&qx)[8], float (&kx)[8]) {
-    float b = pre;
-#pragma unroll
-    for (int ii = 0; ii < 8; ++ii) { const int i = DIR ? 7 - ii : ii; const float k = kk[i]; b += hg_elem(zr, i, cc); const float e = b - rref;
-        qx[i] = hg_elem(qr, i, cc) * __builtin_amdgcn_exp2f(fminf(e, 115.f)); kx[i] = k * __builtin_amdgcn_exp2f(fminf(-e, 115.f)); }
+template <int DIR> __device__ __forceinline__ void hg_pass2_state(const float (&kk)[8], int cc, float pre, float B, float own, float (&kx)[8]) {
+    float G = __builtin_amdgcn_exp2f(B - pre - own);
+#pragma unroll
+    for (int ii = 7; ii >= 0; --ii) { const int i = DIR ? 7 - ii : ii; kx[i] = kk[i] * G; G = __builtin_fmaf(-G, kk[i], G); }
+}
+template <int DIR> __device__ __forceinline__ void hg_pass2_out(const float (&kk)[8], const u32x2g (&qr)[8], int cc, float pre, float rref, float own, float (&qx)[8], float (&kx)[8]) {
+    const float e0 = pre - rref;
+    float E = __builtin_amdgcn_exp2f(fminf(e0, 115.f)), Fv = __builtin_amdgcn_exp2f(fminf(-(e0 + own), 115.f));
+#pragma unroll
+    for (int ii = 0; ii < 8; ++ii) { const int i = DIR ? 7 - ii : ii; E = __builtin_fmaf(-E, kk[i], E); qx[i] = hg_elem(qr, i, cc) * E; }
+#pragma unroll
+    for (int ii = 7; ii >= 0; --ii) { const int i = DIR ? 7 - ii : ii; kx[i] = kk[i] * Fv; Fv = __builtin_fmaf(-Fv, kk[i], Fv); }
 }
 #define HG4_DECODE(s_, c_, h_, d_, nv_) int c_, h_, d_; bool nv_; \
         if ((s_) < 8) { c_ = (s_) >> 2; h_ = (s_) & 3; d_ = 0; nv_ = true; } \
@@ -1388,7 +1446,7 @@
 #pragma unroll
         for (int cc = 0; cc < 4; ++cc) {
             float kx[8];
-            if (dir) hg_pass2_state<1>(kk[cc], zr, cc, pre[cc], B[cc], kx); else hg_pass2_state<0>(kk[cc], zr, cc, pre[cc], B[cc], kx);
+            if (dir) hg_pass2_state<1>(kk[cc], cc, pre[cc], B[cc], own[cc], kx); else hg_pass2_state<0>(kk[cc], cc, pre[cc], B[cc], own[cc], kx);
             *(LAS v4u*)(F.lds + HL_QH + (4 * cq + cc) * HL_PITCH + sg * 16) = hg_pack8(kx, 0);
         }
         if (sg == 0) { f32x4 dd; dd[0] = __builtin_amdgcn_exp2f(B[0]); dd[1] = __builtin_amdgcn_exp2f(B[1]); dd[2] = __builtin_amdgcn_exp2f(B[2]); dd[3] = __builtin_amdgcn_exp2f(B[3]); *(f32x4*)(WSP(float, WS_MISC + (dir ? MISC_DB : MISC_DF)) + c * HGW + h * 128 + 4 * cq) = dd; }
@@ -1418,25 +1476,35 @@
 #undef HG4_ISSUE_LOADS
 #undef HG4_DECODE
 __device__ __forceinline__ void hg_scan_phase(Frame& F) {
-    if ((int)threadIdx.x >= 256) return;
-    for (int task = F.vcu * 256 + (int)threadIdx.x; task < 65536; task += F.G * 256) {
-        const int dir = task >> 15, h = (task >> 13) & 3, p = task & 8191, v = p >> 6, k = (p & 63) * 2;
-        const float* dd = WSP(float, WS_MISC + (dir ? MISC_DB : MISC_DF)) + h * 128 + k;
-        unsigned* base = (unsigned*)(hg_slot(F, dir, 1, h) + v * 128 + k);
-        const size_t jstride = (size_t)4 * 8192;
-        const int j0 = dir ? 127 : 1, step = dir ? -1 : 1;
-        unsigned w0 = base[(size_t)(j0 - 1) * jstride]; float s0 = pg8::bf_lo(w0), s1 = pg8::bf_hi(w0);
+    LAS float* tab = (LAS float*)(F.lds + HL_ST);
+    const int tid = (int)threadIdx.x;
 #pragma unroll 1
-        for (int n = 0; n < 127 - dir; n += 32) {
-            unsigned wv[32]; f32x2 dv[32];
-#pragma unroll
-            for (int q = 0; q < 32; ++q) { const int j = j0 + step * (n + q + 1); const bool ok = (n + q) < 127 - dir; const int jj = ok ? j : j0;
-                wv[q] = base[(size_t)(jj - 1) * jstride]; dv[q] = *(const f32x2*)(dd + (size_t)(jj - step) * HGW); }
-#pragma unroll
-            for (int q = 0; q < 32; ++q) { if ((n + q) < 127 - dir) { const int j = j0 + step * (n + q + 1);
-                s0 = dv[q].x * s0 + pg8::bf_lo(wv[q]); s1 = dv[q].y * s1 + pg8::bf_hi(wv[q]);
-                base[(size_t)(j - 1) * jstride] = pk2(s0, s1); } }
-        }
+    for (int su = F.vcu; su < 256; su += F.G) {
+        const int dir = su >> 7, h = (su >> 5) & 3, vb = (su >> 1) & 15, kh = su & 1;
+        { const float* D = WSP(float, WS_MISC + (dir ? MISC_DB : MISC_DF)) + h * 128 + 64 * kh;
+          f32x4 fv[5];
+#pragma unroll
+          for (int q = 0; q < 5; ++q) { const int i = tid + q * (NWAVES * 64), ii = (i < 129 * 16) ? i : tid; fv[q] = *(const f32x4*)(D + (size_t)(ii >> 4) * HGW + 4 * (ii & 15)); }
+#pragma unroll
+          for (int q = 0; q < 5; ++q) { const int i = tid + q * (NWAVES * 64); if (i < 129 * 16) *(LAS f32x4*)(tab + (i >> 4) * 64 + 4 * (i & 15)) = fv[q]; } }
+        __syncthreads();
+        if (tid < 256) {
+            const int v = 8 * vb + (tid >> 5), k = 64 * kh + 2 * (tid & 31);
+            const int j0 = dir ? 127 : 1, step = dir ? -1 : 1;
+            const long sstride = (long)step * (4 * 8192);
+            unsigned* pb = (unsigned*)(hg_slot(F, dir, 1, h) + v * 128 + k) + (size_t)(j0 - 1) * (4 * 8192);
+            const LAS float* trow = tab + 2 * (tid & 31) + j0 * 64;
+            const int tstep = step * 64;
+            const unsigned w0 = *pb; float s0 = pg8::bf_lo(w0), s1 = pg8::bf_hi(w0);
+            unsigned wa[32], wb[32];
+#define SC_LD(W, n0) do { _Pragma("unroll") for (int q = 0; q < 32; ++q) { const int idx = (n0) + q; if (idx < 126) W[q] = pb[(long)(idx + 1) * sstride]; else if (idx == 126) W[q] = pb[dir ? 0 : (long)(idx + 1) * sstride]; } } while (0)
+#define SC_PR(W, n0) do { _Pragma("unroll") for (int q = 0; q < 32; ++q) { const int idx = (n0) + q; if (idx < 126 || (idx == 126 && !dir)) { const f32x2 d = *(const LAS f32x2*)(trow + idx * tstep); \
+                s0 = d.x * s0 + pg8::bf_lo(W[q]); s1 = d.y * s1 + pg8::bf_hi(W[q]); pb[(long)(idx + 1) * sstride] = pk2(s0, s1); } } } while (0)
+            SC_LD(wa, 0); SC_LD(wb, 32); SC_PR(wa, 0); SC_LD(wa, 64); SC_PR(wb, 32); SC_LD(wb, 96); SC_PR(wa, 64); SC_PR(wb, 96);
+#undef SC_LD
+#undef SC_PR
+        }
+        if (su + F.G < 256) __syncthreads();
     }
 }
 template <int CTRL> __device__ __forceinline__ float dpp_add(float v) { return v + __builtin_bit_cast(float, __builtin_amdgcn_update_dpp(0, __builtin_bit_cast(int, v), CTRL, 0xf, 0xf, false)); }
@@ -1450,31 +1518,34 @@
     LAS float* tot = (LAS float*)(F.lds + HL_TOT); LAS float* er = (LAS float*)(F.lds + HL_ER); LAS float* ssqx = (LAS float*)(F.lds + HL_SSQ); LAS float* ox = (LAS float*)(F.lds);
     const lds_cptr QH = (lds_cptr)(F.lds + HL_QH), KH = (lds_cptr)(F.lds + HL_KH);
     const int nun = (512 - F.vcu + F.G - 1) / F.G;
+    const bool grp = false;
+#define HG_UID(k) (grp ? 2 * F.vcu + (k) : F.vcu + (k) * F.G)
     if (nun <= 0) return;
     u32x2g zr[8]; v4u sraw[4];
-    { const int tid = threadIdx.x, cq = tid & 31, sg = tid >> 5; HG_ISSUE_LOADS(1 + (F.vcu >> 2), F.vcu & 3, 0); }
+    { const int tid = threadIdx.x, cq = tid & 31, sg = tid >> 5; { const int uid0 = HG_UID(0); HG_ISSUE_LOADS(1 + (uid0 >> 2), uid0 & 3, 0); } }
     f32x16 of0 = {}, of1 = {};
 #pragma unroll 1
     for (int st = 0; st < 2 * nun; ++st) {
         int tid_ = threadIdx.x; asm volatile("" : "+v"(tid_));
         const int tid = tid_, lane = tid & 63, r = lane & 31, hi = lane >> 5, cq = tid & 31, sg = tid >> 5;
-        const int uid = F.vcu + (st >> 1) * F.G, c = 1 + (uid >> 2), h = uid & 3, dir = st & 1;
+        const int uid = HG_UID(st >> 1), c = 1 + (uid >> 2), h = uid & 3, dir = st & 1;
         const bool hasS = !(dir == 1 && c == 128);
-        const int sgu = dir ? 15 - sg : sg;
         u32x2g qr[8], vr[8];
-        { const size_t cb = ((size_t)128 * c) * HGW + h * 128; hg_load8(WSP(bf16, WS_Z + Z_HQ) + cb, sg, cq, qr); hg_load8(WSP(bf16, WS_Z + Z_HV) + cb, sg, cq, vr); }
+        { const size_t cb = ((size_t)128 * c) * HGW + h * 128; hg_load8(WSP(bf16, WS_Z + Z_HQ) + cb, sg, cq, qr); if (dir == 0) hg_load8(WSP(bf16, WS_Z + Z_HV) + cb, sg, cq, vr); }
         float kk[4][8];
         const f32x4 own = hg_gates8(zr, kk, tot, sg, cq);
-#pragma unroll
-        for (int cc = 0; cc < 4; ++cc) *(LAS v4u*)(F.lds + HL_VT + (4 * cq + cc) * HL_PITCH + sgu * 16) = hg_pack8raw(vr, cc, dir);
+        if (dir == 0) {
+#pragma unroll
+            for (int cc = 0; cc < 4; ++cc) *(LAS v4u*)(F.lds + HL_VT + (4 * cq + cc) * HL_PITCH + sg * 16) = hg_pack8raw(vr, cc, 0);
+        }
         __syncthreads();
         f32x4 pre, rref, ball; hg_prefix(tot, own, sg, cq, dir, pre, rref, ball);
 #pragma unroll
         for (int cc = 0; cc < 4; ++cc) {
             float qx[8], kx[8];
-            if (dir) hg_pass2_out<1>(kk[cc], zr, qr, cc, pre[cc], rref[cc], qx, kx); else hg_pass2_out<0>(kk[cc], zr, qr, cc, pre[cc], rref[cc], qx, kx);
-            const int off = hg_img_off(sgu >> 2, 4 * cq + cc, sgu & 3);
-            *(LAS v4u*)(F.lds + HL_QH + off) = hg_pack8(qx, dir); *(LAS v4u*)(F.lds + HL_KH + off) = hg_pack8(kx, dir);
+            if (dir) hg_pass2_out<1>(kk[cc], qr, cc, pre[cc], rref[cc], own[cc], qx, kx); else hg_pass2_out<0>(kk[cc], qr, cc, pre[cc], rref[cc], own[cc], qx, kx);
+            const int off = hg_img_off(sg >> 2, 4 * cq + cc, sg & 3);
+            *(LAS v4u*)(F.lds + HL_QH + off) = hg_pack8(qx, 0); *(LAS v4u*)(F.lds + HL_KH + off) = hg_pack8(kx, 0);
         }
         if (sg == 0) { f32x4 ee; ee[0] = __builtin_amdgcn_exp2f(rref[0]); ee[1] = __builtin_amdgcn_exp2f(rref[1]); ee[2] = __builtin_amdgcn_exp2f(rref[2]); ee[3] = __builtin_amdgcn_exp2f(rref[3]); *(LAS f32x4*)(er + 4 * cq) = ee; }
         __syncthreads();
@@ -1487,7 +1558,7 @@
                 o.z = pk2(pg8::bf_lo(sv.z) * e1[0], pg8::bf_hi(sv.z) * e1[1]); o.w = pk2(pg8::bf_lo(sv.w) * e1[2], pg8::bf_hi(sv.w) * e1[3]);
                 *(LAS v4u*)(F.lds + HL_ST + v * HL_PITCH + k8 * 2) = o; }
         }
-        if (st + 1 < 2 * nun) { const int uidn = F.vcu + ((st + 1) >> 1) * F.G; HG_ISSUE_LOADS(1 + (uidn >> 2), uidn & 3, (st + 1) & 1); }
+        if (st + 1 < 2 * nun) { const int uidn = HG_UID((st + 1) >> 1); HG_ISSUE_LOADS(1 + (uidn >> 2), uidn & 3, (st + 1) & 1); }
         __syncthreads();
         f32x16 o0 = {}, o1 = {};
         bf16x8 qf[8];
@@ -1503,14 +1574,15 @@
             }
         }
 #pragma unroll 1
-        for (int sb = 0; sb <= tb; ++sb) {
+        for (int ib = 0; ib <= (dir ? 3 - tb : tb); ++ib) {
+            const int sb = dir ? tb + ib : ib;
             f32x16 ct = {};
 #pragma unroll
             for (int ks = 0; ks < 8; ++ks) { const bf16x8 a = trfrag(KH, sb, ks, lane); ct = __builtin_amdgcn_mfma_f32_32x32x16_bf16(a, qf[ks], ct, 0, 0, 0); }
             if (sb == tb) {
                 int rr = r - 4 * hi; asm volatile("" : "+v"(rr));
 #pragma unroll
-                for (int g = 0; g < 16; ++g) if ((g & 3) + 8 * (g >> 2) > rr) ct[g] = 0.f;
+                for (int g = 0; g < 16; ++g) { const int cgv = (g & 3) + 8 * (g >> 2); if (dir ? (cgv < rr) : (cgv > rr)) ct[g] = 0.f; }
             }
             v4u pw[2];
 #pragma unroll
@@ -1528,23 +1600,16 @@
         if (dir == 0) { of0 = o0; of1 = o1; }
         else {
             int lane2 = lane; asm volatile("" : "+v"(lane2)); const int r2 = lane2 & 31, hi2 = lane2 >> 5;
-            int ub = (32 * tb + 4 * hi2) * OX_PITCH + 64 * vh + r2; asm volatile("" : "+v"(ub));
-#pragma unroll
-            for (int g = 0; g < 16; ++g) { const int cg = ((g & 3) + 8 * (g >> 2)) * OX_PITCH; ox[ub + cg] = o0[g]; ox[ub + cg + 32] = o1[g]; }
             int tid2 = tid; asm volatile("" : "+v"(tid2));
             v4u hgr[4];
             { const bf16* hgp = WSP(bf16, WS_Z + Z_HG) + ((size_t)128 * c + (tid2 >> 2)) * HGW + h * 128 + 32 * (tid2 & 3);
 #pragma unroll
               for (int j = 0; j < 4; ++j) hgr[j] = *(const GAS v4u*)(hgp + 8 * j); }
             const float* ow = F.in[10] + h * 128 + 64 * vh + r2; const float w0 = ow[0], w1 = ow[32];
-            __syncthreads();
             int tbase = 32 * tb + 4 * hi2; asm volatile("" : "+v"(tbase));
-            { const int rb = (127 - tbase) * OX_PITCH + 64 * vh + r2;
-              float sqv[16];
-#pragma unroll
-              for (int g = 0; g < 16; ++g) { const int cg = (g & 3) + 8 * (g >> 2);
-                of0[g] += ox[rb - cg * OX_PITCH]; of1[g] += ox[rb - cg * OX_PITCH + 32];
-                sqv[g] = of0[g] * of0[g] + of1[g] * of1[g]; }
+            { float sqv[16];
+#pragma unroll
+              for (int g = 0; g < 16; ++g) { of0[g] += o0[g]; of1[g] += o1[g]; sqv[g] = of0[g] * of0[g] + of1[g] * of1[g]; }
 #pragma unroll
               for (int g = 0; g < 16; ++g) { float sq = sqv[g]; sq = dpp_add<0xB1>(sq); sq = dpp_add<0x4E>(sq); sq = dpp_add<0x141>(sq); sq = dpp_add<0x140>(sq); sqv[g] = sq; }
               if ((r2 & 15) == 0) {
@@ -1555,7 +1620,7 @@
 #pragma unroll
               for (int g = 0; g < 16; ++g) { const int cg = (g & 3) + 8 * (g >> 2);
                 const f32x4 pp = *(const LAS f32x4*)(ssqx + (tbase + cg) * 4);
-                const float rn = rsqrtf(((pp[0] + pp[1]) + (pp[2] + pp[3])) * (1.0f / 128.0f) + pg8::RMS_EPS);
+                const float rn = __builtin_amdgcn_rsqf(((pp[0] + pp[1]) + (pp[2] + pp[3])) * (1.0f / 128.0f) + pg8::RMS_EPS);
                 ox[yb + cg * OX_PITCH] = of0[g] * rn * w0; ox[yb + cg * OX_PITCH + 32] = of1[g] * rn * w1; } }
             __syncthreads();
             { const int t = tid2 >> 2, c0 = 32 * (tid2 & 3);
@@ -1570,6 +1635,7 @@
     }
 }
 #undef HG_ISSUE_LOADS
+#undef HG_UID
 
 struct Args { const float* in[20]; float* out; unsigned char* ws; int ph_lo, ph_hi; };
 __global__ void __launch_bounds__(NWAVES * 64, 2) mk_fwd(Args args) {
@@ -1595,12 +1661,13 @@
 #endif
 #define IN(k) (((PHMASK >> (k)) & 1) && lo <= (k) && (k) < hi)
 #define SEAM(k) do { if ((k) + 1 < hi) xcd_barrier(bar); } while (0)
-#define PH_GATEUP(W_off, SSQ_off) do { \
-        pg8::Gemm g{HB, Wb + (W_off) / 2, M, NGU, DM}; pg8::RsOrder S; S.init(M, NGU, F.G, (int)blockIdx.x); S.ssqp = WSP(float, SSQ_off); S.tab = (LAS float*)(F.lds + RS_OFF); S.prefill(); \
+#define SEAML(k) do { if ((k) + 1 < hi) xcd_barrier_local(bar); } while (0)
+#define PH_GATEUP(W_off, SSQ_off, PM) do { \
+        pg8::Gemm g{HB, Wb + (W_off) / 2, M, NGU, DM}; pg8::RsOrder S; S.init(M, NGU, F.G, (int)blockIdx.x); S.pmode = (PM); S.ssqp = WSP(float, SSQ_off); S.tab = (LAS float*)(F.lds + RS_OFF); S.prefill(); \
         pg8::EpiSwiglu E{ACT, (const LAS float*)(F.lds + RS_OFF), DFF}; \
         pg8::gemm_phase<pg8::EpiSwiglu, pg8::RsOrder, true, true>(F.lds + RING_OFF, g, S, E); } while (0)
-#define PH_RES(Aptr, W_off, Kdim, BASE32, BASE16, OUT32, HBOUT, SSQOUT, SCALE) do { \
-        pg8::Gemm g{Aptr, Wb + (W_off) / 2, M, DM, Kdim}; pg8::StaticOrder S; S.init(M, DM, F.G, (int)blockIdx.x); \
+#define PH_RES(Aptr, W_off, Kdim, BASE32, BASE16, OUT32, HBOUT, SSQOUT, SCALE, PM) do { \
+        pg8::Gemm g{Aptr, Wb + (W_off) / 2, M, DM, Kdim}; pg8::StaticOrder S; S.init(M, DM, F.G, (int)blockIdx.x); S.pmode = (PM); \
         if (S.nwg <= F.G) { pg8::EpiResT E{BASE16, OUT32, HBOUT, SSQOUT, SCALE}; pg8::gemm_phase<pg8::EpiResT, pg8::StaticOrder, true, true>(F.lds + RING_OFF, g, S, E); }     \
         else { pg8::EpiRes E{BASE32, BASE16, OUT32, HBOUT, SSQOUT, SCALE}; pg8::gemm_phase<pg8::EpiRes, pg8::StaticOrder, true, true>(F.lds + RING_OFF, g, S, E); } } while (0)
 
@@ -1608,9 +1675,10 @@
 #define DUP_PHASE -1
 #endif
 #define DUP(k) (DUP_PHASE == (k))
+    const int PMODE = (F.G == 256) ? 1 : 0;
     if (IN(0)) { if (DUP(0)) { p0_prologue(F); xcd_barrier(bar); } p0_prologue(F); SEAM(0); }
-    if (IN(1)) { if (DUP(1)) { meta_p1(F); PH_GATEUP(W_GU1, WS_SSQ0); xcd_barrier(bar); } meta_p1(F); convert_in_idle_slot(F, (M / 256) * (NGU / 256), CV_FFN1, CV_IN); PH_GATEUP(W_GU1, WS_SSQ0); SEAM(1); }
-    if (IN(2)) { if (DUP(2)) { meta_p2(F); PH_RES(ACT, W_D1, DFF, (const float*)nullptr, HB, (float*)nullptr, HB, WSP(float, WS_SSQ1), 0.5f); xcd_barrier(bar); } meta_p2(F); PH_RES(ACT, W_D1, DFF, (const float*)nullptr, HB, (float*)nullptr, HB, WSP(float, WS_SSQ1), 0.5f); SEAM(2); }
+    if (IN(1)) { if (DUP(1)) { meta_p1(F); PH_GATEUP(W_GU1, WS_SSQ0, 0); xcd_barrier(bar); } meta_p1(F); convert_in_idle_slot(F, (M / 256) * (NGU / 256), CV_FFN1, CV_IN); PH_GATEUP(W_GU1, WS_SSQ0, 0); SEAM(1); }
+    if (IN(2)) { if (DUP(2)) { meta_p2(F); PH_RES(ACT, W_D1, DFF, (const float*)nullptr, HB, (float*)nullptr, HB, WSP(float, WS_SSQ1), 0.5f, 0); xcd_barrier(bar); } meta_p2(F); PH_RES(ACT, W_D1, DFF, (const float*)nullptr, HB, (float*)nullptr, HB, WSP(float, WS_SSQ1), 0.5f, 0); SEAM(2); }
 #define PH_MIX() do { \
         meta_p3(F); \
         pg8::Gemm g{HB, Wb + W_IN / 2, M, NIN, DM}; pg8::RsOrder S; S.init(M, NIN, F.G, (int)blockIdx.x); S.ssqp = WSP(float, WS_SSQ1); S.tab = (LAS float*)(F.lds + RS_OFF); S.prefill(); \
@@ -1618,7 +1686,7 @@
                       WSP(bf16, WS_Z + Z_QO), WSP(bf16, WS_Z + Z_KB), WSP(bf16, WS_Z + Z_VB), WSP(bf16, WS_Z + Z_GA), WSP(bf16, WS_Z + Z_GB), \
                       F.in[11], F.in[12], WSP(pg8::f32x2, WS_MISC + MISC_ROPER), WSP(pg8::f32x2, WS_MISC + MISC_ROPEC), attn_body::C2, WSP(float, WS_MISC + MISC_OMLF), WSP(float, WS_MISC + MISC_OMLB)}; \
         pg8::gemm_phase<pg8::EpiMix, pg8::RsOrder, true, true>(F.lds + RING_OFF, g, S, E); } while (0)
-    if (IN(3)) { if (DUP(3)) { PH_MIX(); xcd_barrier(bar); } convert_in_idle_slot(F, (M / 256) * (NIN / 256), CV_IN, CV_ALL); PH_MIX(); SEAM(3); }
+    if (IN(3)) { if (DUP(3)) { PH_MIX(); xcd_barrier(bar); } convert_in_idle_slot(F, (M / 256) * (NIN / 256), CV_IN, CV_ALL); PH_MIX(); if (F.G == 256) SEAML(3); else SEAM(3); }
     if (IN(4)) { if (DUP(4)) { hg_state_phase(F); xcd_barrier(bar); } hg_state_phase(F); SEAM(4); }
     if (IN(5)) {
         if (DUP(5)) { const attn_body::AttnTensors ATd{WSP(bf16, WS_Z + Z_QO), WSP(bf16, WS_Z + Z_KB), WSP(bf16, WS_Z + Z_VB), Wb, F.in[11], F.in[12]}; attn_body::attn_phase<8>((char*)lds + RING_OFF, ATd, F.vcu, F.G); xcd_barrier(bar); }
@@ -1627,18 +1695,18 @@
         attn_body::attn_phase<8>((char*)lds + RING_OFF, AT, F.vcu, F.G);
         SEAM(5);
     }
-    if (IN(6)) { if (DUP(6)) { hg_out_phase(F, Wb); xcd_barrier(bar); } hg_out_phase(F, WSP(bf16, WS_Z + Z_HQ)); SEAM(6); }
+    if (IN(6)) { if (DUP(6)) { hg_out_phase(F, Wb); xcd_barrier(bar); } hg_out_phase(F, WSP(bf16, WS_Z + Z_HQ)); if (PMODE) SEAML(6); else SEAM(6); }
     for (int rep7 = 0; rep7 < (DUP(7) ? 2 : 1); ++rep7)
     if (IN(7)) {
         if (rep7) xcd_barrier(bar);
-        pg8::Gemm g{WSP(bf16, WS_Z + Z_HQ) + 128 * HGW, Wb + W_UP / 2, 2 * M, 2 * DM, HGW}; pg8::UpOrder S; S.init(F.G, (int)blockIdx.x);
+        pg8::Gemm g{WSP(bf16, WS_Z + Z_HQ) + 128 * HGW, Wb + W_UP / 2, 2 * M, 2 * DM, HGW}; pg8::UpOrder S; S.init(F.G, (int)blockIdx.x); S.so.pmode = PMODE;
         pg8::EpiUp E{WSP(bf16, WS_Z + Z_GA), WSP(bf16, WS_Z + Z_GB), MIXED};
         pg8::gemm_phase<pg8::EpiUp, pg8::UpOrder, true, true>(F.lds + RING_OFF, g, S, E);
-        SEAM(7);
-    }
-    if (IN(8)) { PH_RES(MIXED, W_OUT, DM, (const float*)nullptr, HB, (float*)nullptr, HB, WSP(float, WS_SSQ2), 1.0f); SEAM(8); }
-    if (IN(9)) { if (DUP(9)) { PH_GATEUP(W_GU2, WS_SSQ2); xcd_barrier(bar); } stagger_short_share(F, (M / 256) * (NGU / 256), 3); PH_GATEUP(W_GU2, WS_SSQ2); SEAM(9); }
-    if (IN(10)) { PH_RES(ACT, W_D2, DFF, (const float*)nullptr, HB, F.out, (bf16*)nullptr, (float*)nullptr, 0.5f);
+        SEAML(7);
+    }
+    if (IN(8)) { PH_RES(MIXED, W_OUT, DM, (const float*)nullptr, HB, (float*)nullptr, HB, WSP(float, WS_SSQ2), 1.0f, PMODE); SEAML(8); }
+    if (IN(9)) { if (DUP(9)) { PH_GATEUP(W_GU2, WS_SSQ2, PMODE); xcd_barrier(bar); } stagger_short_share(F, (M / 256) * (NGU / 256), 3); PH_GATEUP(W_GU2, WS_SSQ2, PMODE); SEAML(9); }
+    if (IN(10)) { PH_RES(ACT, W_D2, DFF, (const float*)nullptr, HB, F.out, (bf16*)nullptr, (float*)nullptr, 0.5f, PMODE);
     }
 #undef IN
 #undef SEAM
```
